# Kernel optimization log

Hardware: AMD Instinct MI355X
Metric: run time of the kernel (lower is better)

The kernel has to match this reference:

```python
"""One inference step of a 2-layer hybrid decoder trunk with Hymba-style parallel head groups.

Per layer (post-norm, DeepNorm residual scaling, adaLN conditioning):
  shift1, scale1, gate1, shift2, scale2, gate2 = split(silu(c) @ W_ada + b_ada)
  u = x * (1 + scale1) + shift1
  one combined input projection u @ W_in whose columns are split between
    - an mLSTM head group (4 heads x 128): q, k, v, output gate, exp input gate, sigmoid forget gate,
      chunkwise-parallel matrix memory with running-max stabiliser, headwise LayerNorm, output gate
    - a native-sparse-attention head group (8 query heads x 64, 2 KV heads per branch): compressed-block,
      selected-block top-k (gathered) and sliding-window (banded) branches, each with its own K/V columns,
      mixed by per-head sigmoid gates; T5 relative-position bias (one table for all layers) on every logit
  concat(mLSTM heads, NSA heads) @ W_out ;  x = LN(alpha * x + gate1 * mix)
  u2 = x * (1 + scale2) + shift2 ;  x = LN(alpha * x + gate2 * (relu(u2 @ W_up)^2 @ W_down))

Inputs: x_prompt (BATCH, SEQ, D_MODEL), x_sample (DEC_BATCH, DEC_SEQ, D_MODEL),
  cache_cmp_kv, cache_slc_kv: (DEPTH, N_PHYS, PAGE_SIZE, 2, KV_HEADS, NSA_HD) paged raw k/v rows (index 0 = k, 1 = v),
  cache_win_kv: (DEPTH, DEC_BATCH, min(WINDOW, PAST_LEN), 2, KV_HEADS, NSA_HD),
  state_mlstm_C: (DEPTH, DEC_BATCH, ML_HEADS, ML_HD, ML_HD), state_mlstm_n: (DEPTH, DEC_BATCH, ML_HEADS, ML_HD),
  state_mlstm_m: (DEPTH, DEC_BATCH, ML_HEADS), page_table: (DEC_BATCH, PAST_LEN // PAGE_SIZE) int32,
  c_prompt: (BATCH, D_MODEL), c_sample: (DEC_BATCH, D_MODEL), then the weights.
Returns (y_prompt (BATCH, SEQ, D_MODEL), y_sample (DEC_BATCH, DEC_SEQ, D_MODEL),
  cmp_rows_prompt (DEPTH, BATCH, SEQ, 2, KV_HEADS, NSA_HD), cmp_rows_sample (DEPTH, DEC_BATCH, DEC_SEQ, 2, KV_HEADS, NSA_HD),
  slc_rows_prompt, slc_rows_sample (same shapes as the cmp rows),
  win_prompt (DEPTH, BATCH, min(WINDOW, SEQ), 2, KV_HEADS, NSA_HD), win_sample (DEPTH, DEC_BATCH, min(WINDOW, PAST_LEN), 2, KV_HEADS, NSA_HD),
  C_prompt (DEPTH, BATCH, ML_HEADS, ML_HD, ML_HD), C_sample (DEPTH, DEC_BATCH, ML_HEADS, ML_HD, ML_HD),
  n_prompt (DEPTH, BATCH, ML_HEADS, ML_HD), n_sample (DEPTH, DEC_BATCH, ML_HEADS, ML_HD),
  m_prompt (DEPTH, BATCH, ML_HEADS), m_sample (DEPTH, DEC_BATCH, ML_HEADS)).
"""
import math
import jax, jax.numpy as jnp
from jax import lax
import numpy as np

D_MODEL = 1024
BATCH = 2
SEQ = 8192
DEPTH = 2
DEC_BATCH = 128
DEC_SEQ = 4
PAST_LEN = 2048
PAGE_SIZE = 128

MIX_W = D_MODEL
ML_W = MIX_W // 2
ML_HEADS = 4
ML_HD = ML_W // ML_HEADS
ML_CHUNK = 64
NSA_W = MIX_W - ML_W
NSA_HEADS = 8
NSA_HD = NSA_W // NSA_HEADS
KV_HEADS = 2
Q_PER_KV = NSA_HEADS // KV_HEADS
KV_W = KV_HEADS * NSA_HD
CMP_BLOCK = 32
CMP_STRIDE = 16
CMP_HIDDEN = 256
SEL_BLOCK = 64
N_SELECT = 16
WINDOW = 512
Q_BLOCK = 128
NUM_BUCKETS = 32
REL_MAX_DIST = 128
D_FF = 4 * D_MODEL
ALPHA = (2 * DEPTH) ** 0.25
BETA = (8 * DEPTH) ** -0.25
LN_EPS = 1e-5
NEG = -1e30
FORCE = 1e9
IN_SIZES = (ML_W, ML_W, ML_W, ML_W, ML_HEADS, ML_HEADS, NSA_W, KV_W, KV_W, KV_W, KV_W, KV_W, KV_W, 3 * NSA_HEADS)
N_IN = sum(IN_SIZES)


def layer_norm(x, g, b):
    xf = x.astype(jnp.float32)
    mu = xf.mean(-1, keepdims=True)
    var = jnp.square(xf - mu).mean(-1, keepdims=True)
    return ((xf - mu) * lax.rsqrt(var + LN_EPS) * g + b).astype(x.dtype)


def head_norm(h, g):
    mu = h.mean(-1, keepdims=True)
    var = jnp.square(h - mu).mean(-1, keepdims=True)
    return (h - mu) * lax.rsqrt(var + LN_EPS) * g.reshape(ML_HEADS, ML_HD).astype(jnp.float32)


def rel_bucket(dist):
    n = jnp.maximum(dist, 0)
    max_exact = NUM_BUCKETS // 2
    nf = jnp.maximum(n, 1).astype(jnp.float32)
    large = max_exact + (jnp.log(nf / max_exact) / math.log(REL_MAX_DIST / max_exact)
                         * (NUM_BUCKETS - max_exact)).astype(jnp.int32)
    large = jnp.minimum(large, NUM_BUCKETS - 1)
    return jnp.where(n < max_exact, n, large)


def masked_softmax(s, mask):
    return jax.nn.softmax(jnp.where(mask, s, NEG), axis=-1) * mask


def mlstm_chunk(carry, inputs):
    C, n, m0 = carry
    q, k, v, ig, lf = inputs
    T = q.shape[1]
    F = jnp.cumsum(lf, axis=1)
    m = F + jnp.maximum(m0[:, None], lax.cummax(ig - F, axis=1))
    causal = (jnp.arange(T)[:, None] >= jnp.arange(T)[None, :])[None, :, :, None]
    log_d = F[:, :, None] - F[:, None, :] + ig[:, None, :] - m[:, :, None]
    dmat = jnp.exp(jnp.where(causal, log_d, NEG))
    w = jnp.einsum('bthd,bshd->btsh', q, k) * dmat
    decay = jnp.exp(F + m0[:, None] - m)
    num = jnp.einsum('btsh,bshd->bthd', w, v) + jnp.einsum('bthk,bhkv->bthv', q, C) * decay[..., None]
    den = w.sum(axis=2) + jnp.einsum('bthk,bhk->bth', q, n) * decay
    h = num / jnp.maximum(jnp.abs(den), jnp.exp(-m))[..., None]
    m_end = m[:, -1]
    f_end = F[:, -1]
    w_end = jnp.exp(f_end[:, None] - F + ig - m_end[:, None])
    carry_decay = jnp.exp(f_end + m0 - m_end)
    C_new = carry_decay[..., None, None] * C + jnp.einsum('bth,bthk,bthv->bhkv', w_end, k, v)
    n_new = carry_decay[..., None] * n + jnp.einsum('bth,bthk->bhk', w_end, k)
    return (C_new, n_new, m_end), h


def mlstm_prompt(q, k, v, ig, lf):
    B, S = q.shape[0], q.shape[1]
    nc = S // ML_CHUNK
    chunks = tuple(a.reshape(B, nc, ML_CHUNK, *a.shape[2:]).swapaxes(0, 1) for a in (q, k, v, ig, lf))
    carry0 = (jnp.zeros((B, ML_HEADS, ML_HD, ML_HD), jnp.float32),
              jnp.zeros((B, ML_HEADS, ML_HD), jnp.float32),
              jnp.zeros((B, ML_HEADS), jnp.float32))
    carry, h = lax.scan(mlstm_chunk, carry0, chunks)
    return h.swapaxes(0, 1).reshape(B, S, ML_HEADS, ML_HD), carry


def mlstm_sample(q, k, v, ig, lf, C, n, m):
    carry = (C.astype(jnp.float32), n.astype(jnp.float32), m.astype(jnp.float32))
    carry, h = mlstm_chunk(carry, (q, k, v, ig, lf))
    return h, carry


def compress_kv(kv, pe, w1, w2):
    L = kv.shape[1]
    n_cmp = (L - CMP_BLOCK) // CMP_STRIDE + 1
    idx = (jnp.arange(n_cmp) * CMP_STRIDE)[:, None] + jnp.arange(CMP_BLOCK)[None, :]
    blocks = kv[:, idx] + pe.transpose(1, 0, 2)[:, :, None, :]
    w1r = w1.reshape(2, CMP_BLOCK, NSA_HD, CMP_HIDDEN)
    hid = jax.nn.gelu(jnp.einsum('bncsgd,scdh->bnsgh', blocks, w1r))
    return jnp.einsum('bnsgh,shd->bnsgd', hid, w2)


def nsa_attend(q, qpos, kc, vc, ks, vs, kw, vw, wpos, gates, rel_bias):
    B, T = q.shape[0], q.shape[1]
    scale = NSA_HD ** -0.5
    tbl = rel_bias.reshape(NUM_BUCKETS, KV_HEADS, Q_PER_KV)
    n_cmp = kc.shape[1]
    c_start = jnp.arange(n_cmp) * CMP_STRIDE
    dist_c = qpos[:, None] - (c_start + CMP_BLOCK - 1)[None, :]
    bias_c = tbl[rel_bucket(dist_c)].transpose(0, 2, 3, 1)[None]
    s_c = jnp.einsum('btgrd,bngd->btgrn', q, kc).astype(jnp.float32) * scale + bias_c
    p_c = masked_softmax(s_c, (dist_c >= 0)[None, :, None, None, :])
    o_c = jnp.einsum('btgrn,bngd->btgrd', p_c.astype(vc.dtype), vc)
    n_sel = ks.shape[1] // SEL_BLOCK
    s_start = jnp.arange(n_sel) * SEL_BLOCK
    cover = ((c_start[:, None] < s_start[None, :] + SEL_BLOCK)
             & (c_start[:, None] + CMP_BLOCK > s_start[None, :])).astype(jnp.float32)
    imp = jnp.einsum('btgrn,nj->btgj', p_c, cover)
    cur = qpos // SEL_BLOCK
    jb = jnp.arange(n_sel)
    forced = (jb[None] == 0) | (jb[None] == cur[:, None]) | (jb[None] == cur[:, None] - 1)
    future = s_start[None, :] > qpos[:, None]
    score = jnp.where(forced[None, :, None, :], FORCE, jnp.where(future[None, :, None, :], -FORCE, imp))
    n_top = min(N_SELECT, n_sel)
    _, top = lax.top_k(score, n_top)
    pos = (top[..., None] * SEL_BLOCK + jnp.arange(SEL_BLOCK)).reshape(B, T, KV_HEADS, n_top * SEL_BLOCK)
    bi = jnp.arange(B)[:, None, None, None]
    gi = jnp.arange(KV_HEADS)[None, None, :, None]
    k_sel = ks[bi, pos, gi]
    v_sel = vs[bi, pos, gi]
    dist_s = qpos[None, :, None, None] - pos
    bias_s = tbl.transpose(1, 0, 2)[gi, rel_bucket(dist_s)]
    s_s = jnp.einsum('btgrd,btgkd->btgrk', q, k_sel).astype(jnp.float32) * scale + jnp.swapaxes(bias_s, -1, -2)
    p_s = masked_softmax(s_s, (dist_s >= 0)[:, :, :, None, :])
    o_s = jnp.einsum('btgrk,btgkd->btgrd', p_s.astype(v_sel.dtype), v_sel)
    dist_w = qpos[:, None] - wpos[None, :]
    valid_w = ((dist_w >= 0) & (dist_w < WINDOW) & (wpos[None, :] >= 0))[None, :, None, None, :]
    bias_w = tbl[rel_bucket(dist_w)].transpose(0, 2, 3, 1)[None]
    s_w = jnp.einsum('btgrd,bwgd->btgrw', q, kw).astype(jnp.float32) * scale + bias_w
    p_w = masked_softmax(s_w, valid_w)
    o_w = jnp.einsum('btgrw,bwgd->btgrd', p_w.astype(vw.dtype), vw)
    return gates[..., 0:1] * o_c + gates[..., 1:2] * o_s + gates[..., 2:3] * o_w


def nsa_prompt(q, kv_c, kv_s, kv_w, gates, pe, w1, w2, rel_bias):
    B, S = q.shape[0], q.shape[1]
    ckv = compress_kv(kv_c, pe, w1, w2)
    kwp = jnp.pad(kv_w, ((0, 0), (WINDOW, 0), (0, 0), (0, 0), (0, 0)))

    def query_block(blk):
        t0 = blk * Q_BLOCK
        qpos = t0 + jnp.arange(Q_BLOCK)
        kw = lax.dynamic_slice_in_dim(kwp, t0, WINDOW + Q_BLOCK, axis=1)
        wpos = t0 - WINDOW + jnp.arange(WINDOW + Q_BLOCK)
        return nsa_attend(lax.dynamic_slice_in_dim(q, t0, Q_BLOCK, axis=1), qpos,
                          ckv[:, :, 0], ckv[:, :, 1], kv_s[:, :, 0], kv_s[:, :, 1],
                          kw[:, :, 0], kw[:, :, 1], wpos,
                          lax.dynamic_slice_in_dim(gates, t0, Q_BLOCK, axis=1), rel_bias)

    o = lax.map(query_block, jnp.arange(S // Q_BLOCK))
    o = jnp.moveaxis(o, 0, 1).reshape(B, S, KV_HEADS, Q_PER_KV, NSA_HD)
    win = min(WINDOW, S)
    return o, (kv_c, kv_s, kv_w[:, S - win:])


def gather_pages(pool, page_table):
    rows = pool[page_table]
    return rows.reshape(page_table.shape[0], page_table.shape[1] * PAGE_SIZE, *pool.shape[2:])


def nsa_sample(q, kv_c, kv_s, kv_w, gates, pool_c, pool_s, win_buf, page_table, pe, w1, w2, rel_bias):
    T = q.shape[1]
    past = page_table.shape[1] * PAGE_SIZE
    full_c = jnp.concatenate([gather_pages(pool_c, page_table), kv_c], axis=1)
    ckv = compress_kv(full_c, pe, w1, w2)
    full_s = jnp.concatenate([gather_pages(pool_s, page_table), kv_s], axis=1)
    pad = -full_s.shape[1] % SEL_BLOCK
    full_s = jnp.pad(full_s, ((0, 0), (0, pad), (0, 0), (0, 0), (0, 0)))
    kw_all = jnp.concatenate([win_buf, kv_w], axis=1)
    wb = win_buf.shape[1]
    wpos = past - wb + jnp.arange(wb + T)
    qpos = past + jnp.arange(T)
    o = nsa_attend(q, qpos, ckv[:, :, 0], ckv[:, :, 1], full_s[:, :, 0], full_s[:, :, 1],
                   kw_all[:, :, 0], kw_all[:, :, 1], wpos, gates, rel_bias)
    return o, (kv_c, kv_s, kw_all[:, -wb:])


def trunk_layer(x, c, w_ada, b_ada, w_in, b_gate, ml_norm_g, w_out, ln_g, ln_b, w_up, w_down, mlstm_fn, nsa_fn):
    B, T = x.shape[0], x.shape[1]
    f32 = jnp.float32
    sh1, sc1, g1, sh2, sc2, g2 = jnp.split((jax.nn.silu(c) @ w_ada + b_ada)[:, None, :], 6, axis=-1)
    u = x * (1 + sc1) + sh1
    split_idx = np.cumsum(IN_SIZES)[:-1].tolist()
    mq, mk, mv, mo, mi, mf, nq, ck, cv, sk, sv, wk, wv, ng = jnp.split(u @ w_in, split_idx, axis=-1)
    heads = (B, T, ML_HEADS, ML_HD)
    q = mq.reshape(heads).astype(f32)
    k = mk.reshape(heads).astype(f32) * ML_HD ** -0.5
    v = mv.reshape(heads).astype(f32)
    ig = (mi + b_gate[:ML_HEADS]).astype(f32)
    lf = jax.nn.log_sigmoid((mf + b_gate[ML_HEADS:]).astype(f32))
    h_ml, ml_state = mlstm_fn(q, k, v, ig, lf)

    def kv_pair(a, b):
        return jnp.stack([a.reshape(B, T, KV_HEADS, NSA_HD), b.reshape(B, T, KV_HEADS, NSA_HD)], axis=2)

    nsa_q = nq.reshape(B, T, KV_HEADS, Q_PER_KV, NSA_HD)
    gates = jax.nn.sigmoid(ng).reshape(B, T, KV_HEADS, Q_PER_KV, 3)
    o_nsa, nsa_state = nsa_fn(nsa_q, kv_pair(ck, cv), kv_pair(sk, sv), kv_pair(wk, wv), gates)
    h_ml = (head_norm(h_ml, ml_norm_g) * jax.nn.sigmoid(mo.reshape(heads).astype(f32))).reshape(B, T, ML_W)
    mixed = jnp.concatenate([h_ml.astype(x.dtype), o_nsa.reshape(B, T, NSA_W).astype(x.dtype)], axis=-1) @ w_out
    x = layer_norm(ALPHA * x + g1 * mixed, ln_g[0], ln_b[0])
    u2 = x * (1 + sc2) + sh2
    ff = jnp.square(jax.nn.relu(u2 @ w_up)) @ w_down
    x = layer_norm(ALPHA * x + g2 * ff, ln_g[1], ln_b[1])
    return x, ml_state, nsa_state


def setup_inputs(seed: int = 0) -> dict:
    key = jax.random.key(seed)
    k = jax.random.split(key, 28)
    nrm = jax.random.normal
    f32 = jnp.float32
    D = D_MODEL
    n_pages = PAST_LEN // PAGE_SIZE
    n_used = DEC_BATCH * n_pages
    n_phys = (5 * n_used + 3) // 4
    win_len = min(WINDOW, PAST_LEN)
    page_table = jax.random.permutation(k[8], n_phys)[:n_used].reshape(DEC_BATCH, n_pages).astype(jnp.int32)
    gate_off = jnp.concatenate([jnp.zeros((2 * D,), f32), jnp.ones((D,), f32),
                                jnp.zeros((2 * D,), f32), jnp.ones((D,), f32)])
    forget_bias = jnp.linspace(3.0, 6.0, ML_HEADS, dtype=f32)
    return {
        'x_prompt': nrm(k[0], (BATCH, SEQ, D), f32),
        'x_sample': nrm(k[1], (DEC_BATCH, DEC_SEQ, D), f32),
        'cache_cmp_kv': nrm(k[2], (DEPTH, n_phys, PAGE_SIZE, 2, KV_HEADS, NSA_HD), f32),
        'cache_slc_kv': nrm(k[3], (DEPTH, n_phys, PAGE_SIZE, 2, KV_HEADS, NSA_HD), f32),
        'cache_win_kv': nrm(k[4], (DEPTH, DEC_BATCH, win_len, 2, KV_HEADS, NSA_HD), f32),
        'state_mlstm_C': 0.3 * nrm(k[5], (DEPTH, DEC_BATCH, ML_HEADS, ML_HD, ML_HD), f32),
        'state_mlstm_n': 0.3 * nrm(k[6], (DEPTH, DEC_BATCH, ML_HEADS, ML_HD), f32),
        'state_mlstm_m': jax.random.uniform(k[7], (DEPTH, DEC_BATCH, ML_HEADS), f32, 0.0, 3.0),
        'page_table': page_table,
        'c_prompt': nrm(k[9], (BATCH, D), f32),
        'c_sample': nrm(k[10], (DEC_BATCH, D), f32),
        'w_ada': 0.2 * D ** -0.5 * nrm(k[11], (DEPTH, D, 6 * D), f32),
        'b_ada': gate_off + 0.02 * nrm(k[12], (DEPTH, 6 * D), f32),
        'w_in': D ** -0.5 * nrm(k[13], (DEPTH, D, N_IN), f32),
        'b_gate': jnp.concatenate([0.1 * nrm(k[14], (DEPTH, ML_HEADS), f32),
                                   forget_bias + 0.1 * nrm(k[15], (DEPTH, ML_HEADS), f32)], axis=1),
        'ml_norm_g': 1.0 + 0.02 * nrm(k[16], (DEPTH, ML_W), f32),
        'cmp_pe': 0.1 * nrm(k[17], (DEPTH, 2, CMP_BLOCK, NSA_HD), f32),
        'cmp_w1': (CMP_BLOCK * NSA_HD) ** -0.5 * nrm(k[18], (DEPTH, 2, CMP_BLOCK * NSA_HD, CMP_HIDDEN), f32),
        'cmp_w2': CMP_HIDDEN ** -0.5 * nrm(k[19], (DEPTH, 2, CMP_HIDDEN, NSA_HD), f32),
        'rel_bias': 0.2 * nrm(k[20], (NUM_BUCKETS, NSA_HEADS), f32),
        'w_out': BETA * MIX_W ** -0.5 * nrm(k[21], (DEPTH, MIX_W, D), f32),
        'ln_g': 1.0 + 0.02 * nrm(k[22], (DEPTH, 2, D), f32),
        'ln_b': 0.02 * nrm(k[23], (DEPTH, 2, D), f32),
        'w_up': D ** -0.5 * nrm(k[24], (DEPTH, D, D_FF), f32),
        'w_down': BETA * D_FF ** -0.5 * nrm(k[25], (DEPTH, D_FF, D), f32),
    }


def reference(x_prompt, x_sample, cache_cmp_kv, cache_slc_kv, cache_win_kv, state_mlstm_C, state_mlstm_n,
              state_mlstm_m, page_table, c_prompt, c_sample, w_ada, b_ada, w_in, b_gate, ml_norm_g, cmp_pe,
              cmp_w1, cmp_w2, rel_bias, w_out, ln_g, ln_b, w_up, w_down):
    xp, xs = x_prompt, x_sample
    cmp_p, cmp_s, slc_p, slc_s, win_p, win_s = [], [], [], [], [], []
    C_p, C_s, n_p, n_s, m_p, m_s = [], [], [], [], [], []
    for l in range(DEPTH):
        lw = (w_ada[l], b_ada[l], w_in[l], b_gate[l], ml_norm_g[l], w_out[l], ln_g[l], ln_b[l], w_up[l], w_down[l])
        cmp_l = (cmp_pe[l], cmp_w1[l], cmp_w2[l])
        xp, mlp_state, nsp_state = trunk_layer(
            xp, c_prompt, *lw, mlstm_prompt,
            lambda *a: nsa_prompt(*a, *cmp_l, rel_bias))
        ml_s = lambda *a: mlstm_sample(*a, state_mlstm_C[l], state_mlstm_n[l], state_mlstm_m[l])
        nsa_s = lambda *a: nsa_sample(*a, cache_cmp_kv[l], cache_slc_kv[l], cache_win_kv[l], page_table,
                                      *cmp_l, rel_bias)
        xs, mls_state, nss_state = trunk_layer(xs, c_sample, *lw, ml_s, nsa_s)
        cmp_p.append(nsp_state[0]); slc_p.append(nsp_state[1]); win_p.append(nsp_state[2])
        cmp_s.append(nss_state[0]); slc_s.append(nss_state[1]); win_s.append(nss_state[2])
        C_p.append(mlp_state[0]); n_p.append(mlp_state[1]); m_p.append(mlp_state[2])
        C_s.append(mls_state[0]); n_s.append(mls_state[1]); m_s.append(mls_state[2])
    return (xp, xs,
            jnp.stack(cmp_p), jnp.stack(cmp_s),
            jnp.stack(slc_p), jnp.stack(slc_s),
            jnp.stack(win_p), jnp.stack(win_s),
            jnp.stack(C_p), jnp.stack(C_s),
            jnp.stack(n_p), jnp.stack(n_s),
            jnp.stack(m_p), jnp.stack(m_s))
```

## Files before the change

kernel.hip:

```cpp
#include <hip/hip_runtime.h>
#include <cstdio>
#include <cstdint>
namespace pg8 {
#define PG8_LAS __attribute__((address_space(3)))
typedef unsigned short bf16_t;
typedef short bf16x8 __attribute__((ext_vector_type(8)));
typedef float f32x4 __attribute__((ext_vector_type(4)));
typedef unsigned u32x4 __attribute__((ext_vector_type(4)));
constexpr int BM = 256, BK = 64, HALF = 128, HTB = HALF * BK * 2  , STAGE_BYTES = 8 * HTB, NXCD = 8, WGM = 8;

__host__ __device__ __forceinline__ int lds_byte(int r, int c) { const int st = (r >> 4) * 2 + (c >> 5), rr = r & 15, cc = c & 31, ob = rr * 64 + cc * 2; return st * 1024 + (ob ^ (((ob >> 9) & 1) << 5)); }
__host__ __device__ __forceinline__ void stage_rc(int b, int& R, int& C) { const int st = b / 1024, sb = b % 1024, swz = sb ^ (((sb >> 9) & 1) << 5); R = (st >> 1) * 16 + swz / 64; C = (st & 1) * 32 + (swz % 64) / 2; }
__host__ __device__ __forceinline__ int perm32(int rho) { const int n = rho >> 4, i = rho & 15; return 8 * (i >> 2) + 4 * n + (i & 3); }

struct Unit { int pm, pn; };
struct Gemm { const bf16_t* A; const bf16_t* Bt; int K, lda, ldb; };

struct StaticOrder {
    int nM, nN, nwg, G, c;
    __host__ __device__ void init(int M, int N, int G_, int c_) { nM = M / BM; nN = N / BM; nwg = nM * nN; G = G_; c = c_; }
    __host__ __device__ bool next(int i, Unit& u) const {
        const long L = (long)i * G + c; if (L >= nwg) return false;
        int wgid = (int)L; { const int q = nwg / NXCD, r = nwg % NXCD, xcd = wgid % NXCD, off = wgid / NXCD; wgid = (xcd < r ? xcd * (q + 1) : r * (q + 1) + (xcd - r) * q) + off; }
        const int nig = WGM * nN, gid = wgid / nig, fm = gid * WGM, gsz = (nM - fm) < WGM ? (nM - fm) : WGM;
        u.pm = fm + ((wgid % nig) % gsz); u.pn = (wgid % nig) / gsz; return true;
    }
    __device__ __forceinline__ void a_ready(const Unit&) const {}
    __device__ __forceinline__ void done(const Unit&) const {}
};

template <class Epi, class Sched, bool ALIGN_EPI = false, bool SP2 = false>
__device__ __forceinline__ void gemm_phase(PG8_LAS unsigned char* lds, const Gemm g, const Sched& S, const Epi& E) {
    const int tid = threadIdx.x, wid = __builtin_amdgcn_readfirstlane(tid >> 6), lane = tid & 63, wr = wid >> 2, wc = wid & 3, fr = lane & 15, fq = lane >> 4;
    const int K = g.K, nt = K / BK;
    unsigned voffA[2], voffB[2];
#pragma unroll
    for (int i = 0; i < 2; ++i) { int R, C; stage_rc(tid * 16 + i * 8192, R, C); const int Rb = Epi::PERM ? ((R & ~31) + perm32(R & 31)) : R;
        voffA[i] = (unsigned)(R * g.lda + C) * 2u; voffB[i] = (unsigned)(Rb * g.ldb + C) * 2u; }
    const size_t kstep = (size_t)(BK * 2);
    const size_t hstepA = (size_t)HALF * g.lda * 2, hstepB = (size_t)HALF * g.ldb * 2;
    const size_t tstepA = 2 * hstepA, tstepB = 2 * hstepB;
    const unsigned ldsw = (unsigned)wid * 1024u;
    const int aoff = lds_byte(wr * 64 + fr, fq * 8), boff = lds_byte(wc * 32 + fr, fq * 8);
#define PG8_SA(b, h) (((b) * 2 + (h)) * HTB)
#define PG8_SB(b, h) ((4 + (b) * 2 + (h)) * HTB)
#define PG8_STAGE(bufoff, gbase, voff) do { _Pragma("unroll") for (int _i = 0; _i < 2; ++_i) \
        __builtin_amdgcn_global_load_lds((const unsigned*)((const char*)(gbase) + (voff)[_i]), (PG8_LAS unsigned*)(lds + (bufoff) + ldsw + _i * 8192), 16, 0, 0); } while (0)
#define PG8_LDA(dst, b, h) do { _Pragma("unroll") for (int m = 0; m < 4; ++m) _Pragma("unroll") for (int k = 0; k < 2; ++k) dst[m][k] = *(const PG8_LAS bf16x8*)(lds + PG8_SA(b, h) + aoff + m * 2048 + k * 1024); } while (0)
#define PG8_LDB(dst, b, h) do { _Pragma("unroll") for (int n = 0; n < 2; ++n) _Pragma("unroll") for (int k = 0; k < 2; ++k) dst[n][k] = *(const PG8_LAS bf16x8*)(lds + PG8_SB(b, h) + boff + n * 2048 + k * 1024); } while (0)
#define PG8_MMA(ai, bj, At, Bt) do { __builtin_amdgcn_s_setprio(1); _Pragma("unroll") for (int m = 0; m < 4; ++m) _Pragma("unroll") for (int n = 0; n < 2; ++n) _Pragma("unroll") for (int k = 0; k < 2; ++k) \
        acc[ai][bj][m][n] = __builtin_amdgcn_mfma_f32_16x16x32_bf16(Bt[n][k], At[m][k], acc[ai][bj][m][n], 0, 0, 0); __builtin_amdgcn_s_setprio(0); } while (0)
#define PG8_WAIT_V(n) asm volatile("s_waitcnt vmcnt(" #n ")" ::: "memory")
#define PG8_WAIT_L(n) asm volatile("s_waitcnt lgkmcnt(" #n ")" ::: "memory")
#define PG8_BAR __builtin_amdgcn_s_barrier()
#define PG8_SCHED __builtin_amdgcn_sched_barrier(0)
    Unit cur, nxt; int ui = 0;
    if (!S.next(0, cur)) return;
    f32x4 acc[2][2][4][2];
#pragma unroll
    for (int a = 0; a < 2; ++a)
#pragma unroll
        for (int b = 0; b < 2; ++b)
#pragma unroll
            for (int m = 0; m < 4; ++m)
#pragma unroll
                for (int n = 0; n < 2; ++n) acc[a][b][m][n] = (f32x4){0.f, 0.f, 0.f, 0.f};
    bf16x8 At[4][2], B0[2][2], B1[2][2];
    const char* cA = (const char*)g.A + (size_t)cur.pm * tstepA; const char* cB = (const char*)g.Bt + (size_t)cur.pn * tstepB;
    S.a_ready(cur);
    if constexpr (SP2) {
        PG8_STAGE(PG8_SB(0, 0), cB, voffB); PG8_STAGE(PG8_SB(0, 1), cB + hstepB, voffB); PG8_STAGE(PG8_SA(0, 0), cA, voffA); PG8_STAGE(PG8_SA(0, 1), cA + hstepA, voffA);
        if (wr == 1) PG8_BAR;
        PG8_WAIT_V(2); PG8_BAR;
        PG8_STAGE(PG8_SB(1, 0), cB + kstep, voffB); PG8_STAGE(PG8_SA(1, 0), cA + kstep, voffA); PG8_STAGE(PG8_SB(1, 1), cB + hstepB + kstep, voffB);
        PG8_WAIT_V(6); PG8_BAR;
    } else {
        PG8_STAGE(PG8_SB(0, 0), cB, voffB); PG8_STAGE(PG8_SA(0, 0), cA, voffA); PG8_STAGE(PG8_SB(0, 1), cB + hstepB, voffB); PG8_STAGE(PG8_SA(0, 1), cA + hstepA, voffA);
        if (wr == 1) PG8_BAR;
        PG8_WAIT_V(4); PG8_BAR;
        PG8_STAGE(PG8_SB(1, 0), cB + kstep, voffB); PG8_STAGE(PG8_SA(1, 0), cA + kstep, voffA); PG8_STAGE(PG8_SB(1, 1), cB + hstepB + kstep, voffB);
        PG8_WAIT_V(6); PG8_BAR;
    }
    for (;;) {
        const bool has_next = S.next(ui + 1, nxt);
        const char* nA = has_next ? (const char*)g.A + (size_t)nxt.pm * tstepA : cA; const char* nB = has_next ? (const char*)g.Bt + (size_t)nxt.pn * tstepB : cB;
        for (int t = 0; t < nt; t += 2) {
            const bool last = (t == nt - 2);
            const char* a1 = cA + (size_t)(t + 1) * kstep;
            const char* a2 = last ? nA : cA + (size_t)(t + 2) * kstep; const char* b2 = last ? nB : cB + (size_t)(t + 2) * kstep;
            const char* a3 = a2 + kstep; const char* b3 = b2 + kstep;
            if (last && has_next) S.a_ready(nxt);
            if constexpr (SP2) {
            PG8_LDB(B0, 0, 0); PG8_LDB(B1, 0, 1); PG8_SCHED; PG8_LDA(At, 0, 0); PG8_STAGE(PG8_SA(1, 1), a1 + hstepA, voffA);
            PG8_WAIT_V(8); PG8_WAIT_L(0); PG8_BAR; PG8_MMA(0, 0, At, B0); PG8_MMA(0, 1, At, B1); PG8_BAR; PG8_SCHED;
            PG8_LDA(At, 0, 1); PG8_STAGE(PG8_SB(0, 0), b2, voffB); PG8_STAGE(PG8_SB(0, 1), b2 + hstepB, voffB); PG8_STAGE(PG8_SA(0, 0), a2, voffA);
            PG8_WAIT_V(8); PG8_WAIT_L(0); PG8_BAR; PG8_MMA(1, 0, At, B0); PG8_MMA(1, 1, At, B1); PG8_BAR; PG8_SCHED;
            PG8_LDB(B0, 1, 0); PG8_LDB(B1, 1, 1); PG8_SCHED; PG8_LDA(At, 1, 0); PG8_STAGE(PG8_SA(0, 1), a2 + hstepA, voffA);
            PG8_WAIT_V(8); PG8_WAIT_L(0); PG8_BAR; PG8_MMA(0, 0, At, B0); PG8_MMA(0, 1, At, B1); PG8_BAR; PG8_SCHED;
            PG8_LDA(At, 1, 1); PG8_STAGE(PG8_SB(1, 0), b3, voffB); PG8_STAGE(PG8_SB(1, 1), b3 + hstepB, voffB); PG8_STAGE(PG8_SA(1, 0), a3, voffA);
            PG8_WAIT_V(8); PG8_WAIT_L(0); PG8_BAR; PG8_MMA(1, 0, At, B0); PG8_MMA(1, 1, At, B1); PG8_BAR; PG8_SCHED;
            } else {
            PG8_LDB(B0, 0, 0); PG8_SCHED; PG8_LDA(At, 0, 0); PG8_STAGE(PG8_SA(1, 1), a1 + hstepA, voffA);
            PG8_WAIT_L(8); PG8_BAR; PG8_WAIT_L(0); PG8_MMA(0, 0, At, B0); PG8_BAR; PG8_SCHED;
            PG8_LDB(B1, 0, 1); PG8_STAGE(PG8_SB(0, 0), b2, voffB);
            PG8_BAR; PG8_WAIT_L(0); PG8_MMA(0, 1, At, B1); PG8_BAR;
            PG8_LDA(At, 0, 1); PG8_STAGE(PG8_SA(0, 0), a2, voffA);
            PG8_BAR; PG8_WAIT_L(0); PG8_MMA(1, 0, At, B0); PG8_BAR; PG8_SCHED;
            PG8_STAGE(PG8_SB(0, 1), b2 + hstepB, voffB);
            PG8_WAIT_V(6); PG8_BAR; PG8_MMA(1, 1, At, B1); PG8_BAR;
            PG8_LDB(B0, 1, 0); PG8_SCHED; PG8_LDA(At, 1, 0); PG8_STAGE(PG8_SA(0, 1), a2 + hstepA, voffA);
            PG8_WAIT_L(8); PG8_BAR; PG8_WAIT_L(0); PG8_MMA(0, 0, At, B0); PG8_BAR; PG8_SCHED;
            PG8_LDB(B1, 1, 1); PG8_STAGE(PG8_SB(1, 0), b3, voffB);
            PG8_BAR; PG8_WAIT_L(0); PG8_MMA(0, 1, At, B1); PG8_BAR;
            PG8_LDA(At, 1, 1); PG8_STAGE(PG8_SA(1, 0), a3, voffA);
            PG8_BAR; PG8_WAIT_L(0); PG8_MMA(1, 0, At, B0); PG8_BAR; PG8_SCHED;
            PG8_STAGE(PG8_SB(1, 1), b3 + hstepB, voffB);
            PG8_WAIT_V(6); PG8_BAR; PG8_MMA(1, 1, At, B1); PG8_BAR;
            }
        }
        if constexpr (ALIGN_EPI) { if (wr == 0) PG8_BAR; }
        if constexpr (!Epi::AFTER_DRAIN) { E(acc, cur, wr, wc, fr, fq); S.done(cur); }
        if (!has_next) break;
#pragma unroll
        for (int a = 0; a < 2; ++a)
#pragma unroll
            for (int b = 0; b < 2; ++b)
#pragma unroll
                for (int m = 0; m < 4; ++m)
#pragma unroll
                    for (int n = 0; n < 2; ++n) acc[a][b][m][n] = (f32x4){0.f, 0.f, 0.f, 0.f};
        cur = nxt; cA = nA; cB = nB; ++ui;
        if constexpr (ALIGN_EPI) { if (wr == 1) PG8_BAR; }
    }
    PG8_WAIT_V(0);
    if constexpr (!ALIGN_EPI) { if (wr == 0) PG8_BAR; }
    PG8_BAR;
    if constexpr (Epi::AFTER_DRAIN) { E.fused(acc, cur, wr, wc, fr, fq, lds, wid, lane); S.done(cur); }
#undef PG8_SA
#undef PG8_SB
#undef PG8_STAGE
#undef PG8_LDA
#undef PG8_LDB
#undef PG8_MMA
#undef PG8_WAIT_V
#undef PG8_WAIT_L
#undef PG8_BAR
#undef PG8_SCHED
}
}

constexpr int D = 1024, BATCH = 2, SEQ = 8192, DEPTH = 2, DB = 128, DS = 4, PAST = 2048, PAGE = 128, NPG = 16, NPHYS = 2560;
constexpr int MP = BATCH * SEQ, MS = DB * DS, M = MP + MS;
constexpr int NINP = 3584, FF = 4096, NCOND = BATCH + DB;
constexpr int NH = 4, HD = 128;
constexpr int LCH = 256, NCH = SEQ / LCH, NUNIT = BATCH * NH * NCH;
constexpr int NCB = 17408;
constexpr int XCP = NCB * 16;
constexpr float ALPHA = 1.4142135623730951f;
constexpr float LN_EPS = 1e-5f;
constexpr size_t O_YP = 0, O_YS = O_YP + (size_t)MP * D, O_CMPP = O_YS + (size_t)MS * D, O_CMPS = O_CMPP + (size_t)DEPTH * MP * 256, O_SLCP = O_CMPS + (size_t)DEPTH * MS * 256,
                 O_SLCS = O_SLCP + (size_t)DEPTH * MP * 256, O_WINP = O_SLCS + (size_t)DEPTH * MS * 256, O_WINS = O_WINP + (size_t)DEPTH * BATCH * 512 * 256,
                 O_CP = O_WINS + (size_t)DEPTH * DB * 512 * 256, O_CS = O_CP + (size_t)DEPTH * BATCH * NH * HD * HD, O_NP = O_CS + (size_t)DEPTH * DB * NH * HD * HD,
                 O_NS = O_NP + (size_t)DEPTH * BATCH * NH * HD, O_MP = O_NS + (size_t)DEPTH * DB * NH * HD, O_MS = O_MP + (size_t)DEPTH * BATCH * NH, O_END = O_MS + (size_t)DEPTH * DB * NH;

constexpr size_t al1m(size_t x) { return (x + 0xFFFFFull) & ~(size_t)0xFFFFFull; }
constexpr size_t WS_CTL = 0, CTL_ZERO_BYTES = 1u << 20;
constexpr size_t WS_WIN  = CTL_ZERO_BYTES;
constexpr size_t WS_WOUT = WS_WIN  + al1m((size_t)DEPTH * NINP * D * 2);
constexpr size_t WS_WUP  = WS_WOUT + al1m((size_t)DEPTH * D * D * 2);
constexpr size_t WS_WDN  = WS_WUP  + al1m((size_t)DEPTH * FF * D * 2);
constexpr size_t WS_W1   = WS_WDN  + al1m((size_t)DEPTH * D * FF * 2);
constexpr size_t WS_ADA  = WS_W1   + al1m((size_t)DEPTH * 2 * 256 * 2048 * 2);
constexpr size_t WS_B1   = WS_ADA  + al1m((size_t)DEPTH * NCOND * 6144 * 4);
constexpr size_t WS_BT   = WS_B1   + al1m(4096);
constexpr size_t WS_X    = WS_BT   + al1m(8 * 132 * 4);
constexpr size_t WS_Z    = WS_X    + al1m((size_t)M * D * 4);
constexpr size_t WS_U    = WS_Z    + al1m((size_t)M * D * 4);
constexpr size_t WS_QKVO = WS_U    + al1m((size_t)M * D * 2);
constexpr size_t WS_NQ   = WS_QKVO + al1m((size_t)M * 2048 * 2);
constexpr size_t WS_GATE = WS_NQ   + al1m((size_t)M * 512 * 2);
constexpr size_t WS_KVR  = WS_GATE + al1m((size_t)M * 32 * 4);
constexpr size_t WS_XC   = WS_KVR  + al1m((size_t)3 * M * 256 * 4);
constexpr size_t WS_HID  = WS_XC   + al1m((size_t)DEPTH * 4 * XCP * 64 * 2 + 4096);
constexpr size_t WS_CKV  = WS_HID  + al1m((size_t)DEPTH * 4 * NCB * 256 * 2);
constexpr size_t WS_KS   = WS_CKV  + al1m((size_t)DEPTH * 4 * NCB * 64 * 4);
constexpr size_t WS_VTS  = WS_KS   + al1m((size_t)DEPTH * 2 * (MP + DB * 2112) * 64 * 2 + 65536);
constexpr size_t WS_KW   = WS_VTS  + al1m((size_t)DEPTH * 2 * (MP + DB * 2112) * 64 * 2 + 65536);
constexpr size_t WS_VTW  = WS_KW   + al1m((size_t)DEPTH * 2 * (MP + DB * 528 + 64) * 64 * 2 + 65536);
constexpr size_t WS_KC   = WS_VTW  + al1m((size_t)DEPTH * 2 * (MP + DB * 528 + 64) * 64 * 2 + 65536);
constexpr size_t WS_VCT  = WS_KC   + al1m((size_t)DEPTH * 2 * NCB * 64 * 2 + 65536);
constexpr size_t WS_W2T  = WS_VCT  + al1m((size_t)DEPTH * 2 * NCB * 64 * 2 + 65536);
constexpr size_t WS_MIX  = WS_W2T  + al1m(65536);
constexpr size_t WS_H    = WS_MIX  + al1m((size_t)M * D * 2);
constexpr size_t WS_DCT  = WS_H    + al1m((size_t)M * FF * 2);
constexpr size_t WS_DN   = WS_DCT  + al1m((size_t)NUNIT * HD * HD * 4);
constexpr size_t WS_CHS  = WS_DN   + al1m((size_t)NUNIT * HD * 4);
constexpr size_t WS_CTP  = WS_CHS  + al1m((size_t)NUNIT * 4 * 4);
constexpr size_t WS_NPV  = WS_CTP  + al1m((size_t)NUNIT * HD * HD * 2);
constexpr size_t WS_WSC  = WS_NPV  + al1m((size_t)NUNIT * HD * 4);
constexpr size_t WS_HRAW = WS_WSC  + al1m((size_t)NUNIT * LCH * LCH * 4);
constexpr size_t WS_END  = WS_HRAW + al1m((size_t)NUNIT * LCH * HD * 4);

constexpr int CW_BAR = 4096;

constexpr int RING_BYTES = 131072, LDSCTL_OFF = RING_BYTES, MISC_OFF = LDSCTL_OFF + 320, LDS_BYTES = 147456;
constexpr int NWAVES = 8, NTHR = NWAVES * 64;

#define GAS __attribute__((address_space(1)))
#define LAS __attribute__((address_space(3)))
typedef unsigned short bf16;
typedef unsigned v4u __attribute__((ext_vector_type(4)));
typedef unsigned v2u __attribute__((ext_vector_type(2)));
typedef float f32x4 __attribute__((ext_vector_type(4)));
typedef float f32x2 __attribute__((ext_vector_type(2)));

__device__ __forceinline__ unsigned f2bf(float f) { unsigned u = __builtin_bit_cast(unsigned, f); return (u + 0x7fffu + ((u >> 16) & 1u)) >> 16; }
__device__ __forceinline__ unsigned pk2(float lo, float hi) { return f2bf(lo) | (f2bf(hi) << 16); }
__device__ __forceinline__ float bflo(unsigned u) { return __builtin_bit_cast(float, u << 16); }
__device__ __forceinline__ float bfhi(unsigned u) { return __builtin_bit_cast(float, u & 0xffff0000u); }
__device__ __forceinline__ float bf2f(bf16 h) { return __builtin_bit_cast(float, (unsigned)h << 16); }
__device__ __forceinline__ float sigmoidf_(float x) { return 1.f / (1.f + __expf(-x)); }
__device__ __forceinline__ float wave_sum(float v) {
#pragma unroll
    for (int o = 1; o < 64; o <<= 1) v += __shfl_xor(v, o);
    return v;
}
__device__ __forceinline__ float wave_max(float v) {
#pragma unroll
    for (int o = 1; o < 64; o <<= 1) v = fmaxf(v, __shfl_xor(v, o));
    return v;
}

#define XB_TMO      128
#define XB_XCNT(j)  (256  + 64 * (j))
#define XB_XSUB(j)  (1280 + 64 * (j))
#define XB_XGEN(j)  (2304 + 64 * (j))
#define XB_TOP      3328
#define XB_TOPGEN   3392
#define XCD_BAR_WORDS 3456
#define XB_SPIN_CAP (1u << 18)

__device__ __forceinline__ unsigned xb_ld(unsigned* p)              { return __hip_atomic_load(p, __ATOMIC_RELAXED, __HIP_MEMORY_SCOPE_AGENT); }
__device__ __forceinline__ unsigned xb_add(unsigned* p, unsigned v) { return __hip_atomic_fetch_add(p, v, __ATOMIC_RELAXED, __HIP_MEMORY_SCOPE_AGENT); }
__device__ __forceinline__ unsigned xb_xcc_id() { return (unsigned)__builtin_amdgcn_s_getreg((3 << 11) | 20) & 0xFu; }
#define XB_SPIN(cond, bar) do { unsigned _sp = 0; while (cond) { __builtin_amdgcn_s_sleep(1); \
    if ((++_sp & 255u) == 0u) { if (xb_ld(&(bar)[XB_TMO])) break; if (_sp > XB_SPIN_CAP) { atomicAdd(&(bar)[XB_TMO], 1u); break; } } } } while (0)

struct XcdBarrier {
    unsigned* bar; unsigned x;
    volatile LAS unsigned* st;
};

__device__ __forceinline__ XcdBarrier xcd_barrier_post(unsigned* bar, volatile LAS unsigned* st) {
    XcdBarrier b; b.bar = bar; b.x = xb_xcc_id(); b.st = st;
    if (threadIdx.x == 0) (void)xb_add(&bar[XB_XCNT(b.x)], 1u);
    return b;
}
__device__ __forceinline__ void xcd_barrier_complete(unsigned* bar, unsigned x, unsigned& nloc, unsigned& nx) {
    const unsigned G = gridDim.x * gridDim.y * gridDim.z;
    unsigned sum, cnt, mine, sp = 0u;
    for (;;) {
        sum = 0u; cnt = 0u; mine = 0u;
#pragma unroll
        for (unsigned j = 0; j < 16; ++j) { const unsigned c = xb_ld(&bar[XB_XCNT(j)]); sum += c; cnt += (c > 0u) ? 1u : 0u; mine = (j == x) ? c : mine; }
        if (sum == G) break;
        __builtin_amdgcn_s_sleep(1);
        if ((++sp & 255u) == 0u) { if (xb_ld(&bar[XB_TMO])) break; if (sp > XB_SPIN_CAP) { atomicAdd(&bar[XB_TMO], 1u); break; } }
    }
    nloc = mine > 0u ? mine : 1u; nx = cnt > 0u ? cnt : 1u;
}

__device__ __forceinline__ void xcd_barrier(const XcdBarrier& b) {
    asm volatile("s_waitcnt vmcnt(0)" ::: "memory");
    __syncthreads();
    if (threadIdx.x == 0) {
        unsigned* bar = b.bar;
        __builtin_amdgcn_s_waitcnt(0);
        unsigned nloc = b.st[0], nx = b.st[1];
        if (nloc == 0u) { xcd_barrier_complete(bar, b.x, nloc, nx); b.st[0] = nloc; b.st[1] = nx; }
        const unsigned old = xb_add(&bar[XB_XSUB(b.x)], 1u);
        const unsigned gen = old / nloc;
        if (old + 1u == (gen + 1u) * nloc) {
            __builtin_amdgcn_fence(__ATOMIC_RELEASE, "agent");
            asm volatile("s_waitcnt vmcnt(0)" ::: "memory");
            const unsigned og = xb_add(&bar[XB_TOP], 1u);
            const unsigned tg = og / nx;
            if (og + 1u == (tg + 1u) * nx) xb_add(&bar[XB_TOPGEN], 1u);
            else XB_SPIN(xb_ld(&bar[XB_TOPGEN]) == tg, bar);
            __builtin_amdgcn_fence(__ATOMIC_ACQUIRE, "agent");
            xb_add(&bar[XB_XGEN(b.x)], 1u);
            asm volatile("s_waitcnt vmcnt(0)" ::: "memory");
        } else {
            XB_SPIN(xb_ld(&bar[XB_XGEN(b.x)]) == gen, bar);
            __builtin_amdgcn_fence(__ATOMIC_ACQUIRE, "agent");
            asm volatile("s_waitcnt vmcnt(0)" ::: "memory");
        }
    }
    __syncthreads();
}

struct Args {
    const float* x_prompt; const float* x_sample; const float* cache_cmp; const float* cache_slc; const float* cache_win;
    const float* st_C; const float* st_n; const float* st_m; const int* page_table; const float* c_prompt; const float* c_sample;
    const float* w_ada; const float* b_ada; const float* w_in; const float* b_gate; const float* ml_norm_g; const float* cmp_pe;
    const float* cmp_w1; const float* cmp_w2; const float* rel_bias; const float* w_out; const float* ln_g; const float* ln_b;
    const float* w_up; const float* w_down;
    float* out; unsigned char* ws; int ph_lo, ph_hi;
};
static_assert(sizeof(Args) == 27 * 8 + 8, "Args has no padding");
typedef const __attribute__((address_space(4))) Args CArgs;

__device__ __forceinline__ int cond_of_row(int r) { return r < MP ? (r >> 13) : BATCH + ((r - MP) >> 2); }

struct EpiInProj {
    static constexpr bool PERM = true, AFTER_DRAIN = false;
    bf16* QKVO; bf16* NQ; float* GATE; float* KVR; bf16* XC; float* out; int l;
    __device__ __forceinline__ void operator()(const f32x4 (&acc)[2][2][4][2], const pg8::Unit& u, int wr, int wc, int fr, int fq) const {
        const int row0 = u.pm * 256 + wr * 64 + fr, pn = u.pn, col8 = wc * 32 + 8 * fq;
#pragma unroll
        for (int ai = 0; ai < 2; ++ai)
#pragma unroll
            for (int m = 0; m < 4; ++m) {
                const int r = row0 + ai * 128 + m * 16;
#pragma unroll
                for (int bj = 0; bj < 2; ++bj) {
                    const f32x4 v0 = acc[ai][bj][m][0], v1 = acc[ai][bj][m][1];
                    const int cc = bj * 128 + col8;
                    if (pn < 10) {
                        v4u w; w.x = pk2(v0[0], v0[1]); w.y = pk2(v0[2], v0[3]); w.z = pk2(v1[0], v1[1]); w.w = pk2(v1[2], v1[3]);
                        if (pn < 8) *(v4u*)(QKVO + (size_t)r * 2048 + pn * 256 + cc) = w;
                        else        *(v4u*)(NQ + (size_t)r * 512 + (pn - 8) * 256 + cc) = w;
                    } else if (pn < 13) {
                        const int kind = pn - 10;
                        float* kr = KVR + ((size_t)kind * M + r) * 256 + cc;
                        *(f32x4*)kr = v0; *(f32x4*)(kr + 4) = v1;
                        float* o = nullptr;
                        if (r < MP) {
                            if (kind < 2) o = out + (kind == 0 ? O_CMPP : O_SLCP) + ((size_t)l * MP + r) * 256 + cc;
                            else { const int t = r & (SEQ - 1); if (t >= SEQ - 512) o = out + O_WINP + (((size_t)l * BATCH + (r >> 13)) * 512 + (t - (SEQ - 512))) * 256 + cc; }
                        } else {
                            const int rs = r - MP;
                            if (kind < 2) o = out + (kind == 0 ? O_CMPS : O_SLCS) + ((size_t)l * MS + rs) * 256 + cc;
                            else o = out + O_WINS + (((size_t)l * DB + (rs >> 2)) * 512 + 508 + (rs & 3)) * 256 + cc;
                        }
                        if (o) { *(f32x4*)o = v0; *(f32x4*)(o + 4) = v1; }
                        if (kind == 0 && r < MP) {
                            v4u w; w.x = pk2(v0[0], v0[1]); w.y = pk2(v0[2], v0[3]); w.z = pk2(v1[0], v1[1]); w.w = pk2(v1[2], v1[3]);
                            *(v4u*)(XC + ((size_t)(bj * 2 + (wc >> 1)) * XCP + r) * 64 + (wc & 1) * 32 + 8 * fq) = w;
                        }
                    } else {
                        if (bj == 0 && wc == 0) { float* gp = GATE + (size_t)r * 32 + 8 * fq; *(f32x4*)gp = v0; *(f32x4*)(gp + 4) = v1; }
                    }
                }
            }
    }
};

struct EpiResid {
    static constexpr bool PERM = true, AFTER_DRAIN = false;
    const float* xa; const float* xb; const float* gate; float* Z;
    __device__ __forceinline__ void operator()(const f32x4 (&acc)[2][2][4][2], const pg8::Unit& u, int wr, int wc, int fr, int fq) const {
        const int row0 = u.pm * 256 + wr * 64 + fr, col0 = u.pn * 256 + wc * 32 + 8 * fq;
#pragma unroll
        for (int ai = 0; ai < 2; ++ai)
#pragma unroll
            for (int m = 0; m < 4; ++m) {
                const int r = row0 + ai * 128 + m * 16;
                const float* xr = (r < MP ? xa + (size_t)r * D : xb + (size_t)(r - MP) * D) + col0;
                const float* gr = gate + (size_t)cond_of_row(r) * 6144 + col0;
                float* zr = Z + (size_t)r * D + col0;
#pragma unroll
                for (int bj = 0; bj < 2; ++bj) {
                    const f32x4 x0 = *(const f32x4*)(xr + bj * 128), x1 = *(const f32x4*)(xr + bj * 128 + 4);
                    const f32x4 g0 = *(const f32x4*)(gr + bj * 128), g1 = *(const f32x4*)(gr + bj * 128 + 4);
                    *(f32x4*)(zr + bj * 128) = x0 * ALPHA + g0 * acc[ai][bj][m][0];
                    *(f32x4*)(zr + bj * 128 + 4) = x1 * ALPHA + g1 * acc[ai][bj][m][1];
                }
            }
    }
};

struct EpiRelu2 {
    static constexpr bool PERM = true, AFTER_DRAIN = false;
    bf16* H;
    __device__ __forceinline__ void operator()(const f32x4 (&acc)[2][2][4][2], const pg8::Unit& u, int wr, int wc, int fr, int fq) const {
        const int row0 = u.pm * 256 + wr * 64 + fr, col0 = u.pn * 256 + wc * 32 + 8 * fq;
#pragma unroll
        for (int ai = 0; ai < 2; ++ai)
#pragma unroll
            for (int m = 0; m < 4; ++m) {
                bf16* hr = H + (size_t)(row0 + ai * 128 + m * 16) * FF + col0;
#pragma unroll
                for (int bj = 0; bj < 2; ++bj) {
                    f32x4 a = acc[ai][bj][m][0], b = acc[ai][bj][m][1];
#pragma unroll
                    for (int i = 0; i < 4; ++i) { a[i] = fmaxf(a[i], 0.f); a[i] *= a[i]; b[i] = fmaxf(b[i], 0.f); b[i] *= b[i]; }
                    v4u w; w.x = pk2(a[0], a[1]); w.y = pk2(a[2], a[3]); w.z = pk2(b[0], b[1]); w.w = pk2(b[2], b[3]);
                    *(v4u*)(hr + bj * 128) = w;
                }
            }
    }
};

__device__ __forceinline__ float gelu_tanh(float x) {
    const float y = 0.7978845608028654f * (x + 0.044715f * x * x * x);
    const float t = 1.f - 2.f / (__expf(2.f * y) + 1.f);
    return 0.5f * x * (1.f + t);
}
struct EpiCmpHid {
    static constexpr bool PERM = true, AFTER_DRAIN = false;
    bf16* HID; const float* B1;
    __device__ __forceinline__ void operator()(const f32x4 (&acc)[2][2][4][2], const pg8::Unit& u, int wr, int wc, int fr, int fq) const {
        const int row0 = u.pm * 256 + wr * 64 + fr, col0 = wc * 32 + 8 * fq;
        const float* bp = B1 + u.pn * 256 + col0;
        f32x4 bv[2][2];
#pragma unroll
        for (int bj = 0; bj < 2; ++bj) { bv[bj][0] = *(const f32x4*)(bp + bj * 128); bv[bj][1] = *(const f32x4*)(bp + bj * 128 + 4); }
#pragma unroll
        for (int ai = 0; ai < 2; ++ai)
#pragma unroll
            for (int m = 0; m < 4; ++m) {
                bf16* hr = HID + (size_t)(row0 + ai * 128 + m * 16) * 256 + col0;
#pragma unroll
                for (int bj = 0; bj < 2; ++bj) {
                    f32x4 a = acc[ai][bj][m][0] + bv[bj][0], b = acc[ai][bj][m][1] + bv[bj][1];
#pragma unroll
                    for (int i = 0; i < 4; ++i) { a[i] = gelu_tanh(a[i]); b[i] = gelu_tanh(b[i]); }
                    v4u w; w.x = pk2(a[0], a[1]); w.y = pk2(a[2], a[3]); w.z = pk2(b[0], b[1]); w.w = pk2(b[2], b[3]);
                    *(v4u*)(hr + bj * 128) = w;
                }
            }
    }
};

struct CmpOrder {
    int G, c, l0, nl, t0, ntile;
    __device__ __forceinline__ bool next(int i, pg8::Unit& u) const {
        const int L = i * G + c; if (L >= nl * 4 * ntile) return false;
        const int blk = L / ntile, tile = L % ntile, l = l0 + (blk >> 2), sg = blk & 3;
        u.pm = (l * 4 + sg) * 68 + t0 + tile; u.pn = l * 2 + (sg >> 1); return true;
    }
    __device__ __forceinline__ void a_ready(const pg8::Unit&) const {}
    __device__ __forceinline__ void done(const pg8::Unit&) const {}
};

typedef short sg_bf16x8 __attribute__((ext_vector_type(8)));
template <class Epi>
__device__ __forceinline__ void small_gemm(const bf16* A, size_t strideA, int lda, const bf16* Bt, size_t strideB, int ldb, int K, int nbatch, int Mrows, int N, const Epi& E, LAS unsigned char* lds, int tid) {
    const int lane = tid & 63, wave = tid >> 6, fr = lane & 15, fq = lane >> 4;
    const int ntn = N / 64, ntm = Mrows / 32, ntask = nbatch * ntm * ntn, kw = K / 8;
    LAS f32x4* red = (LAS f32x4*)lds;
    for (int task = blockIdx.x; task < ntask; task += gridDim.x) {
        const int batch = task / (ntm * ntn), tr = task % (ntm * ntn), tm = tr / ntn, tn = tr % ntn;
        const bf16* ap = A + (size_t)batch * strideA + (size_t)(tm * 32 + fr) * lda + wave * kw + 8 * fq;
        const bf16* bp = Bt + (size_t)E.bsel(batch) * strideB + (size_t)(tn * 64 + fr) * ldb + wave * kw + 8 * fq;
        f32x4 acc[2][4];
#pragma unroll
        for (int i = 0; i < 2; ++i)
#pragma unroll
            for (int j = 0; j < 4; ++j) acc[i][j] = (f32x4){0.f, 0.f, 0.f, 0.f};
#pragma unroll 4
        for (int k = 0; k < kw; k += 32) {
            sg_bf16x8 af[2], bf[4];
#pragma unroll
            for (int i = 0; i < 2; ++i) af[i] = *(const sg_bf16x8*)(ap + (size_t)i * 16 * lda + k);
#pragma unroll
            for (int j = 0; j < 4; ++j) bf[j] = *(const sg_bf16x8*)(bp + (size_t)j * 16 * ldb + k);
#pragma unroll
            for (int i = 0; i < 2; ++i)
#pragma unroll
                for (int j = 0; j < 4; ++j) acc[i][j] = __builtin_amdgcn_mfma_f32_16x16x32_bf16(bf[j], af[i], acc[i][j], 0, 0, 0);
        }
        __syncthreads();
#pragma unroll
        for (int i = 0; i < 2; ++i)
#pragma unroll
            for (int j = 0; j < 4; ++j) red[(wave * 8 + i * 4 + j) * 64 + lane] = acc[i][j];
        __syncthreads();
        f32x4 sum = red[wave * 64 + lane];
#pragma unroll
        for (int w = 1; w < 8; ++w) sum = sum + red[(w * 8 + wave) * 64 + lane];
        E(batch, tm * 32 + (wave >> 2) * 16 + fr, tn * 64 + (wave & 3) * 16 + 4 * fq, sum);
    }
}
struct SgResid {
    const float* xb; const float* gate; float* Z;
    __device__ __forceinline__ int bsel(int) const { return 0; }
    __device__ __forceinline__ void operator()(int, int rl, int c, const f32x4& acc) const {
        const int r = MP + rl;
        const f32x4 x = *(const f32x4*)(xb + (size_t)rl * D + c), gg = *(const f32x4*)(gate + (size_t)cond_of_row(r) * 6144 + c);
        *(f32x4*)(Z + (size_t)r * D + c) = x * ALPHA + gg * acc;
    }
};
struct SgRelu2 {
    bf16* H;
    __device__ __forceinline__ int bsel(int) const { return 0; }
    __device__ __forceinline__ void operator()(int, int rl, int c, const f32x4& acc) const {
        f32x4 a = acc;
#pragma unroll
        for (int i = 0; i < 4; ++i) { a[i] = fmaxf(a[i], 0.f); a[i] *= a[i]; }
        v2u w; w.x = pk2(a[0], a[1]); w.y = pk2(a[2], a[3]);
        *(v2u*)(H + (size_t)(MP + rl) * FF + c) = w;
    }
};
struct SgCmpHid {
    bf16* HIDl; const float* B1l;
    __device__ __forceinline__ int bsel(int img) const { return img >> 1; }
    __device__ __forceinline__ void operator()(int img, int R, int c, const f32x4& acc) const {
        const f32x4 bb = *(const f32x4*)(B1l + (img >> 1) * 256 + c);
        f32x4 a = acc + bb;
#pragma unroll
        for (int i = 0; i < 4; ++i) a[i] = gelu_tanh(a[i]);
        v2u w; w.x = pk2(a[0], a[1]); w.y = pk2(a[2], a[3]);
        *(v2u*)(HIDl + ((size_t)img * NCB + R) * 256 + c) = w;
    }
};

#define LDS_WAIT() asm volatile("s_waitcnt lgkmcnt(0)" ::: "memory")
#define VM_WAIT() asm volatile("s_waitcnt vmcnt(0)" ::: "memory")

template <class CM>
__device__ __forceinline__ void transpose_item(const float* W, int ldw, int K, bf16* WT, LAS float* scr, int item, int nblk, int lane, const CM& cm) {
    const int kb = item / nblk, nb = item % nblk, k0 = 64 * kb, n0 = 32 * nb;
    const int sc = cm.col(n0 + (lane & 31)); const float scl = cm.scl(n0 + (lane & 31));
#pragma unroll 8
    for (int i = 0; i < 32; ++i) { const int kk = 2 * i + (lane >> 5); scr[kk * 33 + (lane & 31)] = sc >= 0 ? W[(size_t)(k0 + kk) * ldw + sc] * scl : 0.f; }
    LDS_WAIT();
    const int c = lane & 7;
#pragma unroll
    for (int j = 0; j < 4; ++j) { const int n = (lane >> 3) + 8 * j; const LAS float* s = scr + (8 * c) * 33 + n;
        v4u o; o.x = pk2(s[0 * 33], s[1 * 33]); o.y = pk2(s[2 * 33], s[3 * 33]); o.z = pk2(s[4 * 33], s[5 * 33]); o.w = pk2(s[6 * 33], s[7 * 33]);
        *(v4u*)(WT + (size_t)(n0 + n) * K + k0 + 8 * c) = o; }
    LDS_WAIT();
}
struct CmId { __device__ __forceinline__ int col(int n) const { return n; } __device__ __forceinline__ float scl(int) const { return 1.f; } };
struct CmIn {
    __device__ __forceinline__ int col(int n) const { return n < 2048 ? n : (n < 3328 ? n + 8 : (n < 3336 ? n - 1280 : (n < 3360 ? n : -1))); }
    __device__ __forceinline__ float scl(int n) const { return (n >= 512 && n < 1024) ? 0.08838834764831845f : ((n >= 2048 && n < 2560) ? 0.18033688011112042f : 1.f); }
};

__device__ __forceinline__ int rel_bucket_dev(int n) {
    if (n < 16) return n;
    const float nf = (float)n;
    int large = 16 + (int)(__logf(nf / 16.f) / 2.0794415416798357f * 16.f);
    return large < 31 ? large : 31;
}

__device__ __forceinline__ void phase_p0a(CArgs& A, LAS unsigned char* lds, int gw, int NGW, int lane, int wave) {
    unsigned char* ws = A.ws;
    LAS float* scr = (LAS float*)(lds + wave * 16384);
    constexpr int I_IN = 16 * 112, I_OUT = 16 * 32, I_UP = 16 * 128, I_DN = 64 * 32, I_W1 = 32 * 8;
    constexpr int I_L = I_IN + I_OUT + I_UP + I_DN + 2 * I_W1;
    for (int it = gw; it < DEPTH * I_L; it += NGW) {
        const int l = it / I_L; int r = it % I_L;
        if (r < I_IN) { transpose_item(A.w_in + (size_t)l * D * 3360, 3360, D, (bf16*)(ws + WS_WIN) + (size_t)l * NINP * D, scr, r, 112, lane, CmIn{}); continue; } r -= I_IN;
        if (r < I_OUT) { transpose_item(A.w_out + (size_t)l * D * D, D, D, (bf16*)(ws + WS_WOUT) + (size_t)l * D * D, scr, r, 32, lane, CmId{}); continue; } r -= I_OUT;
        if (r < I_UP) { transpose_item(A.w_up + (size_t)l * D * FF, FF, D, (bf16*)(ws + WS_WUP) + (size_t)l * FF * D, scr, r, 128, lane, CmId{}); continue; } r -= I_UP;
        if (r < I_DN) { transpose_item(A.w_down + (size_t)l * FF * D, D, FF, (bf16*)(ws + WS_WDN) + (size_t)l * D * FF, scr, r, 32, lane, CmId{}); continue; } r -= I_DN;
        const int s = r / I_W1; r %= I_W1;
        transpose_item(A.cmp_w1 + (size_t)(l * 2 + s) * 2048 * 256, 256, 2048, (bf16*)(ws + WS_W1) + (size_t)(l * 2 + s) * 256 * 2048, scr, r, 8, lane, CmId{});
    }
    for (int it = gw; it < DEPTH * DB * NPG * 2; it += NGW) {
        const int half = it & 1, pg = (it >> 1) & 15, seq = (it >> 5) & 127, l = it >> 12;
        const int phys = A.page_table[seq * NPG + pg];
        const float* src = A.cache_cmp + (((size_t)l * NPHYS + phys) * PAGE + half * 64) * 256 + 4 * lane;
        const int cc = 4 * lane, s = cc >> 7, g = (cc >> 6) & 1, d = cc & 63;
        bf16* dst = (bf16*)(ws + WS_XC) + ((size_t)((l * 2 + s) * 2 + g) * XCP + MP + seq * PAST + pg * PAGE + half * 64) * 64 + d;
#pragma unroll 8
        for (int sl = 0; sl < 64; ++sl) { const f32x4 v = *(const f32x4*)(src + (size_t)sl * 256); v2u w; w.x = pk2(v[0], v[1]); w.y = pk2(v[2], v[3]); *(v2u*)(dst + (size_t)sl * 64) = w; }
    }
    for (int it = gw; it < DEPTH * DB * 8; it += NGW) {
        const int ch = it & 7, ls = it >> 3;
        const float* src = A.cache_win + ((size_t)ls * 512 + 4 + ch * 64) * 256 + 4 * lane;
        float* dst = A.out + O_WINS + ((size_t)ls * 512 + ch * 64) * 256 + 4 * lane;
        const int n = ch == 7 ? 60 : 64;
        for (int i = 0; i < n; ++i) *(f32x4*)(dst + (size_t)i * 256) = *(const f32x4*)(src + (size_t)i * 256);
    }
    for (int it = gw; it < 8; it += NGW) {
        float* BT = (float*)(ws + WS_BT) + it * 132;
        for (int dd = lane; dd < 132; dd += 64) BT[dd] = dd <= 128 ? A.rel_bias[rel_bucket_dev(dd) * 8 + it] * 1.4426950408889634f : -INFINITY;
    }
    for (int it = gw; it < DEPTH * 2 * 4 * 16; it += NGW) {
        const int kp = it & 15, hq = (it >> 4) & 3, ls = it >> 6, h = hq * 64 + lane;
        const float* pe = A.cmp_pe + (size_t)ls * 2048 + kp * 128; const float* w1 = A.cmp_w1 + ((size_t)ls * 2048 + kp * 128) * 256 + h;
        float acc = 0.f;
#pragma unroll 16
        for (int k = 0; k < 128; ++k) acc += pe[k] * w1[(size_t)k * 256];
        ((float*)(ws + WS_B1))[2048 + (ls * 16 + kp) * 256 + h] = acc;
    }
    for (int it = gw; it < DEPTH * 2 * 64; it += NGW) {
        const int d = it & 63, ls = it >> 6;
        for (int h = lane; h < 256; h += 64) ((bf16*)(ws + WS_W2T))[((size_t)ls * 64 + d) * 256 + h] = (bf16)f2bf(A.cmp_w2[((size_t)ls * 256 + h) * 64 + d]);
    }
}

__device__ __forceinline__ void b1_reduce(CArgs& A, int tid) {
    for (int i = blockIdx.x * NTHR + tid; i < DEPTH * 2 * 256; i += gridDim.x * NTHR) { const float* p = (const float*)(A.ws + WS_B1) + 2048 + (i >> 8) * 16 * 256 + (i & 255);
        float acc = 0.f;
#pragma unroll
        for (int kp = 0; kp < 16; ++kp) acc += p[kp * 256];
        ((float*)(A.ws + WS_B1))[i] = acc; }
}
__device__ __forceinline__ void phase_ada(CArgs& A, LAS unsigned char* lds, int tid) {
    LAS float* a = (LAS float*)lds;
    for (int task = blockIdx.x; task < DEPTH * 12 * 10; task += gridDim.x) {
        const int rb = task % 10, cb = (task / 10) % 12, l = task / 120;
        __syncthreads();
        for (int i = tid; i < 13 * 1024; i += NTHR) { const int row = rb * 13 + i / 1024, k = i & 1023;
            const float c = row < BATCH ? A.c_prompt[row * D + k] : A.c_sample[(row - BATCH) * D + k]; a[i] = c / (1.f + __expf(-c)); }
        __syncthreads();
        const int j = cb * 512 + tid;
        const float* w = A.w_ada + (size_t)l * D * 6144 + j;
        float acc[13];
#pragma unroll
        for (int r = 0; r < 13; ++r) acc[r] = 0.f;
        for (int k = 0; k < D; k += 4) { const float w0 = w[(size_t)k * 6144], w1 = w[(size_t)(k + 1) * 6144], w2 = w[(size_t)(k + 2) * 6144], w3 = w[(size_t)(k + 3) * 6144];
#pragma unroll
            for (int r = 0; r < 13; ++r) { const f32x4 a4 = *(const LAS f32x4*)(a + r * 1024 + k); acc[r] += (a4[0] * w0 + a4[1] * w1) + (a4[2] * w2 + a4[3] * w3); } }
        const float bb = A.b_ada[l * 6144 + j];
        float* o = (float*)(A.ws + WS_ADA) + ((size_t)l * NCOND + rb * 13) * 6144 + j;
#pragma unroll
        for (int r = 0; r < 13; ++r) o[(size_t)r * 6144] = acc[r] + bb;
    }
}

__device__ __forceinline__ void mod_row(const float* xrow, const float* sh, const float* sc, bf16* urow, int lane) {
#pragma unroll
    for (int j = 0; j < 4; ++j) { const int c = 4 * lane + 256 * j;
        const f32x4 x = *(const f32x4*)(xrow + c), a = *(const f32x4*)(sh + c), b = *(const f32x4*)(sc + c);
        v2u w; w.x = pk2(x[0] * (1.f + b[0]) + a[0], x[1] * (1.f + b[1]) + a[1]); w.y = pk2(x[2] * (1.f + b[2]) + a[2], x[3] * (1.f + b[3]) + a[3]);
        *(v2u*)(urow + c) = w; }
}
__device__ __forceinline__ void ln_row(const float* zrow, const float* g, const float* b, float* xout, const float* sh, const float* sc, bf16* urow, int lane) {
    f32x4 v[4]; float s = 0.f;
#pragma unroll
    for (int j = 0; j < 4; ++j) { v[j] = *(const f32x4*)(zrow + 4 * lane + 256 * j); s += (v[j][0] + v[j][1]) + (v[j][2] + v[j][3]); }
    const float mean = wave_sum(s) * (1.f / D); float s2 = 0.f;
#pragma unroll
    for (int j = 0; j < 4; ++j) { v[j] = v[j] - mean; s2 += (v[j][0] * v[j][0] + v[j][1] * v[j][1]) + (v[j][2] * v[j][2] + v[j][3] * v[j][3]); }
    const float rstd = 1.f / sqrtf(wave_sum(s2) * (1.f / D) + LN_EPS);
#pragma unroll
    for (int j = 0; j < 4; ++j) { const int c = 4 * lane + 256 * j;
        const f32x4 gg = *(const f32x4*)(g + c), bb = *(const f32x4*)(b + c);
        const f32x4 x = v[j] * rstd * gg + bb;
        *(f32x4*)(xout + c) = x;
        if (urow) { const f32x4 a = *(const f32x4*)(sh + c), q = *(const f32x4*)(sc + c);
            v2u w; w.x = pk2(x[0] * (1.f + q[0]) + a[0], x[1] * (1.f + q[1]) + a[1]); w.y = pk2(x[2] * (1.f + q[2]) + a[2], x[3] * (1.f + q[3]) + a[3]);
            *(v2u*)(urow + c) = w; } }
}

__device__ __forceinline__ float scan_sum256(float v, LAS float* buf, int tid) {
    const int lane = tid & 63, w = tid >> 6;
#pragma unroll
    for (int o = 1; o < 64; o <<= 1) { const float y = __shfl_up(v, o); if (lane >= o) v += y; }
    __syncthreads();
    if (lane == 63) buf[w] = v;
    __syncthreads();
    float add = 0.f;
#pragma unroll
    for (int i = 0; i < 3; ++i) if (i < w) add += buf[i];
    return v + add;
}
__device__ __forceinline__ float scan_max256(float v, LAS float* buf, int tid) {
    const int lane = tid & 63, w = tid >> 6;
#pragma unroll
    for (int o = 1; o < 64; o <<= 1) { const float y = __shfl_up(v, o); if (lane >= o) v = fmaxf(v, y); }
    __syncthreads();
    if (lane == 63) buf[w] = v;
    __syncthreads();
#pragma unroll
    for (int i = 0; i < 3; ++i) if (i < w) v = fmaxf(v, buf[i]);
    return v;
}
__device__ __forceinline__ void ml_gates(CArgs& A, int l, int r, int h, float& ig, float& lf) {
    const float* G = (const float*)(A.ws + WS_GATE) + (size_t)r * 32;
    ig = G[h] + A.b_gate[l * 8 + h];
    const float fr = G[4 + h] + A.b_gate[l * 8 + 4 + h];
    lf = fminf(fr, 0.f) - log1pf(__expf(-fabsf(fr)));
}

__device__ __forceinline__ void phase_m2(CArgs& A, int l, LAS unsigned char* lds, int tid) {
    LAS float* buf = (LAS float*)lds;
    LAS float* wl = (LAS float*)(lds + 1024);
    const bf16* QKVO = (const bf16*)(A.ws + WS_QKVO);
    for (int unit = blockIdx.x; unit < NUNIT; unit += gridDim.x) {
        const int b = unit >> 7, h = (unit >> 5) & 3, c = unit & 31, r0 = b * SEQ + c * LCH;
        float ig = 0.f, lf = 0.f;
        if (tid < 256) ml_gates(A, l, r0 + tid, h, ig, lf);
        const float F = scan_sum256(lf, buf, tid);
        __syncthreads();
        if (tid == 255) buf[16] = F;
        __syncthreads();
        const float Fend = buf[16];
        const float gl = tid < 256 ? Fend - F + ig : -3.0e38f;
        float mw = wave_max(gl);
        if ((tid & 63) == 0) buf[20 + (tid >> 6)] = mw;
        __syncthreads();
        const float mloc = fmaxf(fmaxf(buf[20], buf[21]), fmaxf(buf[22], buf[23]));
        if (tid < 256) wl[tid] = __expf(gl - mloc);
        if (tid == 0) { float* ch = (float*)(A.ws + WS_CHS) + unit * 4; ch[0] = Fend; ch[1] = mloc; }
        __syncthreads();
        const int k = tid & 127, vq = tid >> 7;
        float acc[32]; float accn = 0.f;
#pragma unroll
        for (int i = 0; i < 32; ++i) acc[i] = 0.f;
        const bf16* kp = QKVO + (size_t)r0 * 2048 + 512 + h * HD + k;
        const bf16* vp = QKVO + (size_t)r0 * 2048 + 1024 + h * HD + 32 * vq;
        for (int s = 0; s < LCH; ++s) {
            const float wk = wl[s] * bf2f(kp[(size_t)s * 2048]);
            accn += wk;
            const v4u* v4 = (const v4u*)(vp + (size_t)s * 2048);
#pragma unroll
            for (int q = 0; q < 4; ++q) { const v4u vv = v4[q];
                acc[8 * q + 0] += wk * bflo(vv.x); acc[8 * q + 1] += wk * bfhi(vv.x); acc[8 * q + 2] += wk * bflo(vv.y); acc[8 * q + 3] += wk * bfhi(vv.y);
                acc[8 * q + 4] += wk * bflo(vv.z); acc[8 * q + 5] += wk * bfhi(vv.z); acc[8 * q + 6] += wk * bflo(vv.w); acc[8 * q + 7] += wk * bfhi(vv.w); }
        }
        float* dct = (float*)(A.ws + WS_DCT) + ((size_t)unit * HD + 32 * vq) * HD + k;
#pragma unroll
        for (int i = 0; i < 32; ++i) dct[(size_t)i * HD] = acc[i];
        if (vq == 0) ((float*)(A.ws + WS_DN))[unit * HD + k] = accn;
        __syncthreads();
    }
}

__device__ __forceinline__ void phase_m3(CArgs& A, int l, int tid) {
    for (int task = blockIdx.x; task < BATCH * NH * 33; task += gridDim.x) {
        const int bh = task / 33, part = task % 33;
        const bool isn = part == 32; if (isn && tid >= HD) continue;
        const int e = isn ? tid : part * 512 + tid;
        const float* chs = (const float*)(A.ws + WS_CHS) + (size_t)bh * NCH * 4;
        float st = 0.f, m0 = 0.f;
        for (int c = 0; c < NCH; ++c) {
            const int unit = bh * NCH + c;
            const float Fend = chs[c * 4], mloc = chs[c * 4 + 1];
            float dv;
            if (isn) { ((float*)(A.ws + WS_NPV))[unit * HD + e] = st; dv = ((const float*)(A.ws + WS_DN))[unit * HD + e]; if (tid == 0) ((float*)(A.ws + WS_CHS))[unit * 4 + 2] = m0; }
            else { ((bf16*)(A.ws + WS_CTP))[(size_t)unit * HD * HD + e] = (bf16)f2bf(st); dv = ((const float*)(A.ws + WS_DCT))[(size_t)unit * HD * HD + e]; }
            const float mend = fmaxf(m0 + Fend, mloc);
            st = __expf(m0 + Fend - mend) * st + __expf(mloc - mend) * dv;
            m0 = mend;
        }
        if (isn) { A.out[O_NP + ((size_t)l * BATCH * NH + bh) * HD + e] = st; if (tid == 0) A.out[O_MP + l * BATCH * NH + bh] = m0; }
        else { const int v = e >> 7, k = e & 127; A.out[O_CP + (((size_t)l * BATCH * NH + bh) * HD + k) * HD + v] = st; }
    }
}

__device__ __forceinline__ void phase_m4(CArgs& A, int l, LAS unsigned char* lds, int tid) {
    LAS float* buf = (LAS float*)lds;
    LAS float* sa = (LAS float*)(lds + 1024);
    LAS float* smx = sa + 256;
    LAS float* sdec = smx + 256;
    LAS float* sem = sdec + 256;
    LAS bf16* sv = (LAS bf16*)(lds + 8192);
    const bf16* QKVO = (const bf16*)(A.ws + WS_QKVO);
    const int lane = tid & 63, wave = tid >> 6;
    for (int unit = blockIdx.x; unit < NUNIT; unit += gridDim.x) {
        const int b = unit >> 7, h = (unit >> 5) & 3, c = unit & 31, r0 = b * SEQ + c * LCH;
        float ig = 0.f, lf = 0.f;
        if (tid < 256) ml_gates(A, l, r0 + tid, h, ig, lf);
        const float F = scan_sum256(lf, buf, tid);
        const float a = tid < 256 ? ig - F : -3.0e38f;
        const float cm = scan_max256(a, buf, tid);
        const float m0 = ((const float*)(A.ws + WS_CHS))[unit * 4 + 2];
        if (tid < 256) { const float mx = fmaxf(m0, cm); sa[tid] = a; smx[tid] = mx; sdec[tid] = __expf(m0 - mx); sem[tid] = __expf(-(F + mx)); }
        for (int i = tid; i < LCH * HD / 8; i += NTHR) { const int s = i >> 4, q = i & 15;
            *(LAS v4u*)(sv + s * HD + 8 * q) = *(const v4u*)(QKVO + (size_t)(r0 + s) * 2048 + 1024 + h * HD + 8 * q); }
        __syncthreads();
        float* W = (float*)(A.ws + WS_WSC) + (size_t)unit * LCH * LCH;
        for (int idx = tid; idx < LCH * LCH; idx += NTHR) {
            const int t = idx >> 8, s = idx & 255; float w = 0.f;
            if (s <= t) {
                const v4u* qp = (const v4u*)(QKVO + (size_t)(r0 + t) * 2048 + h * HD); const v4u* kp = (const v4u*)(QKVO + (size_t)(r0 + s) * 2048 + 512 + h * HD);
                float d = 0.f;
#pragma unroll 4
                for (int q = 0; q < 16; ++q) { const v4u x = qp[q], y = kp[q];
                    d += bflo(x.x) * bflo(y.x) + bfhi(x.x) * bfhi(y.x) + bflo(x.y) * bflo(y.y) + bfhi(x.y) * bfhi(y.y)
                       + bflo(x.z) * bflo(y.z) + bfhi(x.z) * bfhi(y.z) + bflo(x.w) * bflo(y.w) + bfhi(x.w) * bfhi(y.w); }
                w = d * __expf(sa[s] - smx[t]);
            }
            W[idx] = w;
        }
        __syncthreads();
        {
            const int v = tid & 127, tq = tid >> 7;
            const bf16* ctp = (const bf16*)(A.ws + WS_CTP) + ((size_t)unit * HD + v) * HD;
            const float* npv = (const float*)(A.ws + WS_NPV) + unit * HD;
            float* hraw = (float*)(A.ws + WS_HRAW) + (size_t)unit * LCH * HD;
            for (int i = 0; i < 64; ++i) {
                const int t = 4 * i + tq;
                float num = 0.f, den = 0.f;
                const float* wr = W + (size_t)t * LCH;
                for (int s = 0; s <= t; s += 4) { const f32x4 w4 = *(const f32x4*)(wr + s);
                    num += w4[0] * bf2f(sv[(s + 0) * HD + v]) + w4[1] * bf2f(sv[(s + 1) * HD + v]) + w4[2] * bf2f(sv[(s + 2) * HD + v]) + w4[3] * bf2f(sv[(s + 3) * HD + v]);
                    den += (w4[0] + w4[1]) + (w4[2] + w4[3]); }
                float qc = 0.f, qn = 0.f;
                const v4u* qp = (const v4u*)(QKVO + (size_t)(r0 + t) * 2048 + h * HD);
#pragma unroll 4
                for (int q = 0; q < 16; ++q) { const v4u x = qp[q], y = *(const v4u*)(ctp + 8 * q); const f32x4 n0 = *(const f32x4*)(npv + 8 * q), n1 = *(const f32x4*)(npv + 8 * q + 4);
                    qc += bflo(x.x) * bflo(y.x) + bfhi(x.x) * bfhi(y.x) + bflo(x.y) * bflo(y.y) + bfhi(x.y) * bfhi(y.y)
                        + bflo(x.z) * bflo(y.z) + bfhi(x.z) * bfhi(y.z) + bflo(x.w) * bflo(y.w) + bfhi(x.w) * bfhi(y.w);
                    qn += bflo(x.x) * n0[0] + bfhi(x.x) * n0[1] + bflo(x.y) * n0[2] + bfhi(x.y) * n0[3] + bflo(x.z) * n1[0] + bfhi(x.z) * n1[1] + bflo(x.w) * n1[2] + bfhi(x.w) * n1[3]; }
                const float dec = sdec[t];
                const float numt = num + dec * qc, dent = den + dec * qn;
                hraw[(size_t)t * HD + v] = numt / fmaxf(fabsf(dent), sem[t]);
            }
        }
        __syncthreads();
        {
            const float* hraw = (const float*)(A.ws + WS_HRAW) + (size_t)unit * LCH * HD;
            const float g0 = A.ml_norm_g[l * 512 + h * HD + lane], g1 = A.ml_norm_g[l * 512 + h * HD + 64 + lane];
            for (int t = wave; t < LCH; t += NWAVES) {
                const float x0 = hraw[(size_t)t * HD + lane], x1 = hraw[(size_t)t * HD + 64 + lane];
                const float mu = wave_sum(x0 + x1) * (1.f / HD);
                const float d0 = x0 - mu, d1 = x1 - mu;
                const float rstd = 1.f / sqrtf(wave_sum(d0 * d0 + d1 * d1) * (1.f / HD) + LN_EPS);
                const bf16* op = QKVO + (size_t)(r0 + t) * 2048 + 1536 + h * HD;
                bf16* mp = (bf16*)(A.ws + WS_MIX) + (size_t)(r0 + t) * D + h * HD;
                mp[lane] = (bf16)f2bf(d0 * rstd * g0 * sigmoidf_(bf2f(op[lane])));
                mp[64 + lane] = (bf16)f2bf(d1 * rstd * g1 * sigmoidf_(bf2f(op[64 + lane])));
            }
        }
        __syncthreads();
    }
}

__device__ __forceinline__ void phase_mls(CArgs& A, int l, LAS unsigned char* lds, int tid) {
    LAS float* sq = (LAS float*)lds;
    LAS float* sc = sq + 1536;
    LAS float* sw = sc + 64;
    LAS float* part = sw + 16;
    LAS float* red = part + 2048;
    const bf16* QKVO = (const bf16*)(A.ws + WS_QKVO);
    for (int task = blockIdx.x; task < DB * NH; task += gridDim.x) {
        const int seq = task >> 2, h = task & 3, r0 = MP + seq * DS, sidx = (l * DB + seq) * NH + h;
        __syncthreads();
        for (int i = tid; i < 1536; i += NTHR) { const int which = i >> 9, t = (i >> 7) & 3, d = i & 127; sq[i] = bf2f(QKVO[(size_t)(r0 + t) * 2048 + which * 512 + h * HD + d]); }
        const float m0 = A.st_m[sidx];
        if (tid == 0) {
            float F = 0.f, cmx = -3.0e38f, Fs[4], igs[4], mlast = 0.f;
#pragma unroll
            for (int t = 0; t < 4; ++t) { float ig, lf; ml_gates(A, l, r0 + t, h, ig, lf); F += lf; Fs[t] = F; igs[t] = ig; const float a = ig - F; cmx = fmaxf(cmx, a); const float mx = fmaxf(m0, cmx);
                sc[8 + t] = a; sc[12 + t] = mx; sc[16 + t] = __expf(m0 - mx); sc[20 + t] = __expf(-(F + mx)); mlast = F + mx; }
#pragma unroll
            for (int t = 0; t < 4; ++t) sc[24 + t] = __expf(Fs[3] - Fs[t] + igs[t] - mlast);
            sc[28] = __expf(Fs[3] + m0 - mlast); sc[29] = mlast;
        }
        __syncthreads();
        if (tid < 16) { const int t = tid >> 2, s = tid & 3; float w = 0.f;
            if (s <= t) { float d = 0.f; for (int k = 0; k < HD; ++k) d += sq[t * HD + k] * sq[512 + s * HD + k]; w = d * __expf(sc[8 + s] - sc[12 + t]); }
            sw[tid] = w; }
        else if (tid < 20) { const int t = tid - 16; const float* n0 = A.st_n + (size_t)sidx * HD; float d = 0.f; for (int k = 0; k < HD; ++k) d += sq[t * HD + k] * n0[k]; sc[32 + t] = d; }
        __syncthreads();
        {
            const int v = tid & 127, kq = tid >> 7;
            const float* C0 = A.st_C + (size_t)sidx * HD * HD; float* Co = A.out + O_CS + (size_t)sidx * HD * HD;
            const float cd = sc[28];
            float wv[4]; float qc[4] = {0.f, 0.f, 0.f, 0.f};
#pragma unroll
            for (int t = 0; t < 4; ++t) wv[t] = sc[24 + t] * sq[1024 + t * HD + v];
            for (int kk = 0; kk < 32; ++kk) { const int k = kq * 32 + kk; const float c0 = C0[(size_t)k * HD + v];
                float cn = cd * c0;
#pragma unroll
                for (int t = 0; t < 4; ++t) { qc[t] += sq[t * HD + k] * c0; cn += wv[t] * sq[512 + t * HD + k]; }
                Co[(size_t)k * HD + v] = cn; }
#pragma unroll
            for (int t = 0; t < 4; ++t) part[(kq * 4 + t) * HD + v] = qc[t];
        }
        __syncthreads();
        float hv[4] = {0.f, 0.f, 0.f, 0.f};
        if (tid < HD) {
            const int v = tid;
#pragma unroll
            for (int t = 0; t < 4; ++t) { const float qct = part[(0 * 4 + t) * HD + v] + part[(1 * 4 + t) * HD + v] + part[(2 * 4 + t) * HD + v] + part[(3 * 4 + t) * HD + v];
                float num = sc[16 + t] * qct, den = sc[16 + t] * sc[32 + t];
#pragma unroll
                for (int s = 0; s < 4; ++s) { num += sw[t * 4 + s] * sq[1024 + s * HD + v]; den += sw[t * 4 + s]; }
                hv[t] = num / fmaxf(fabsf(den), sc[20 + t]); }
        }
#pragma unroll
        for (int t = 0; t < 4; ++t) { const float s1 = wave_sum(hv[t]); if ((tid & 63) == 0 && tid < HD) red[t * 2 + (tid >> 6)] = s1; }
        __syncthreads();
        float dv[4];
#pragma unroll
        for (int t = 0; t < 4; ++t) { dv[t] = hv[t] - (red[t * 2] + red[t * 2 + 1]) * (1.f / HD); const float s2 = wave_sum(dv[t] * dv[t]); if ((tid & 63) == 0 && tid < HD) red[8 + t * 2 + (tid >> 6)] = s2; }
        __syncthreads();
        if (tid < HD) {
            const int v = tid; const float gn = A.ml_norm_g[l * 512 + h * HD + v];
#pragma unroll
            for (int t = 0; t < 4; ++t) { const float rstd = 1.f / sqrtf((red[8 + t * 2] + red[8 + t * 2 + 1]) * (1.f / HD) + LN_EPS);
                const float og = bf2f(QKVO[(size_t)(r0 + t) * 2048 + 1536 + h * HD + v]);
                ((bf16*)(A.ws + WS_MIX))[(size_t)(r0 + t) * D + h * HD + v] = (bf16)f2bf(dv[t] * rstd * gn * sigmoidf_(og)); }
        } else if (tid < 2 * HD) {
            const int k = tid - HD; float nn = sc[28] * A.st_n[(size_t)sidx * HD + k];
#pragma unroll
            for (int t = 0; t < 4; ++t) nn += sc[24 + t] * sq[512 + t * HD + k];
            A.out[O_NS + (size_t)sidx * HD + k] = nn;
        }
        if (tid == 0) A.out[O_MS + sidx] = sc[29];
    }
}

typedef short bf16x8c __attribute__((ext_vector_type(8)));
__device__ __forceinline__ void phase_cmp2(CArgs& A, int l0, int nl, int r_lo, int nrows, int gw, int NGW, int lane) {
    const int fr = lane & 15, fq = lane >> 4, ntile = nrows / 16;
    for (int task = gw; task < nl * 4 * ntile; task += NGW) {
        const int img = task / ntile, tr = task % ntile, l = l0 + (img >> 2), sg = img & 3, s = sg >> 1, g = sg & 1, R0 = r_lo + tr * 16;
        const bf16* hp = (const bf16*)(A.ws + WS_HID) + ((size_t)(l * 4 + sg) * NCB + R0 + fr) * 256 + 8 * fq;
        const bf16* wp = (const bf16*)(A.ws + WS_W2T) + ((size_t)(l * 2 + s) * 64 + fr) * 256 + 8 * fq;
        f32x4 acc[4];
#pragma unroll
        for (int dt = 0; dt < 4; ++dt) acc[dt] = (f32x4){0.f, 0.f, 0.f, 0.f};
#pragma unroll
        for (int ks = 0; ks < 8; ++ks) {
            const bf16x8c hf = *(const bf16x8c*)(hp + 32 * ks);
#pragma unroll
            for (int dt = 0; dt < 4; ++dt) { const bf16x8c wf = *(const bf16x8c*)(wp + (size_t)dt * 16 * 256 + 32 * ks);
                acc[dt] = s == 0 ? __builtin_amdgcn_mfma_f32_16x16x32_bf16(wf, hf, acc[dt], 0, 0, 0) : __builtin_amdgcn_mfma_f32_16x16x32_bf16(hf, wf, acc[dt], 0, 0, 0); }
        }
        if (s == 0) {
            bf16* o = (bf16*)(A.ws + WS_KC) + ((size_t)(l * 2 + g) * NCB + R0 + fr) * 64 + 4 * fq;
#pragma unroll
            for (int dt = 0; dt < 4; ++dt) { v2u w; w.x = pk2(acc[dt][0], acc[dt][1]); w.y = pk2(acc[dt][2], acc[dt][3]); *(v2u*)(o + 16 * dt) = w; }
        } else {
            bf16* o = (bf16*)(A.ws + WS_VCT) + ((size_t)(l * 2 + g) * 64 + fr) * NCB + R0 + 4 * fq;
#pragma unroll
            for (int dt = 0; dt < 4; ++dt) { v2u w; w.x = pk2(acc[dt][0], acc[dt][1]); w.y = pk2(acc[dt][2], acc[dt][3]); *(v2u*)(o + (size_t)dt * 16 * NCB) = w; }
        }
    }
}

__device__ __forceinline__ void topk_sel(float imp0, float imp1, int cur, int lane, unsigned long long& s0, unsigned long long& s1) {
    const int nforced = cur == 0 ? 1 : (cur == 1 ? 2 : 3), need = 16 - nforced, ncand = cur - 2 > 0 ? cur - 2 : 0;
    const unsigned k0 = (lane >= 1 && lane <= cur - 2) ? __builtin_bit_cast(unsigned, imp0) + 1u : 0u;
    const unsigned k1 = (lane + 64 <= cur - 2) ? __builtin_bit_cast(unsigned, imp1) + 1u : 0u;
    unsigned long long c0, c1;
    if (ncand <= need) { c0 = __ballot(k0 != 0u); c1 = __ballot(k1 != 0u); }
    else {
        unsigned T = 0u;
        for (int bit = 31; bit >= 0; --bit) { const unsigned cand = T | (1u << bit);
            const int cnt = __popcll(__ballot(k0 >= cand)) + __popcll(__ballot(k1 >= cand)); if (cnt >= need) T = cand; }
        const unsigned long long g0 = __ballot(k0 > T), g1 = __ballot(k1 > T); unsigned long long e0 = __ballot(k0 == T), e1 = __ballot(k1 == T);
        int rem = need - __popcll(g0) - __popcll(g1);
        unsigned long long t0 = 0ull, t1 = 0ull;
        while (rem > 0 && e0) { const unsigned long long lb = e0 & (~e0 + 1ull); t0 |= lb; e0 ^= lb; --rem; }
        while (rem > 0 && e1) { const unsigned long long lb = e1 & (~e1 + 1ull); t1 |= lb; e1 ^= lb; --rem; }
        c0 = g0 | t0; c1 = g1 | t1;
    }
    unsigned long long f0 = 1ull, f1 = 0ull;
    if (cur < 64) f0 |= 1ull << cur; else f1 |= 1ull << (cur - 64);
    if (cur >= 1) { if (cur - 1 < 64) f0 |= 1ull << (cur - 1); else f1 |= 1ull << (cur - 65); }
    s0 = c0 | f0; s1 = c1 | f1;
}


typedef short bf16x8 __attribute__((ext_vector_type(8)));
#define MFMA16(a, b, c) __builtin_amdgcn_mfma_f32_16x16x32_bf16((a), (b), (c), 0, 0, 0)
constexpr int TOTS = MP + DB * 2112, TOTW = MP + DB * 528, TOTWP = TOTW + 64;
constexpr size_t KS_L = (size_t)2 * TOTS * 64, KW_L = (size_t)2 * TOTWP * 64, KC_L = (size_t)2 * NCB * 64;

__device__ __forceinline__ void kv_tile64(const float* src, bf16* Kimg, size_t kgs, bf16* Vt, size_t vgs, size_t vpitch, size_t gp0, LAS bf16* scr, int lane) {
    const int cc = 4 * lane, s = cc >> 7, g = (cc >> 6) & 1, d = cc & 63;
#pragma unroll 8
    for (int sl = 0; sl < 64; ++sl) {
        const f32x4 v = *(const f32x4*)(src + (size_t)sl * 256 + cc);
        v2u w; w.x = pk2(v[0], v[1]); w.y = pk2(v[2], v[3]);
        if (s == 0) *(v2u*)(Kimg + (size_t)g * kgs + (gp0 + sl) * 64 + d) = w;
        else *(LAS v2u*)(scr + sl * 128 + (cc - 128)) = w;
    }
    LDS_WAIT();
#pragma unroll
    for (int g2 = 0; g2 < 2; ++g2) {
        const int gd = lane + 64 * g2;
        bf16* dst = Vt + (size_t)g2 * vgs + (size_t)lane * vpitch + gp0;
#pragma unroll
        for (int oc = 0; oc < 8; ++oc) {
            const LAS bf16* p = scr + (8 * oc) * 128 + gd;
            v4u o; o.x = (unsigned)p[0] | ((unsigned)p[128] << 16); o.y = (unsigned)p[256] | ((unsigned)p[384] << 16); o.z = (unsigned)p[512] | ((unsigned)p[640] << 16); o.w = (unsigned)p[768] | ((unsigned)p[896] << 16);
            *(v4u*)(dst + 8 * oc) = o;
        }
    }
    LDS_WAIT();
}

__device__ __forceinline__ void prep_cache_images(CArgs& A, LAS unsigned char* lds, int gw, int NGW, int lane, int wave) {
    LAS bf16* scr = (LAS bf16*)(lds + wave * 16384);
    bf16* KS = (bf16*)(A.ws + WS_KS); bf16* VTS = (bf16*)(A.ws + WS_VTS); bf16* KW = (bf16*)(A.ws + WS_KW); bf16* VTW = (bf16*)(A.ws + WS_VTW);
    for (int it = gw; it < DEPTH * DB * 32; it += NGW) {
        const int ti = it & 31, seq = (it >> 5) & 127, l = it >> 12;
        const int phys = A.page_table[seq * NPG + (ti >> 1)];
        const float* src = A.cache_slc + (((size_t)l * NPHYS + phys) * PAGE + (ti & 1) * 64) * 256;
        kv_tile64(src, KS + l * KS_L, (size_t)TOTS * 64, VTS + l * KS_L, (size_t)64 * TOTS, TOTS, (size_t)MP + seq * 2112 + ti * 64, scr, lane);
    }
    for (int it = gw; it < DEPTH * DB * 8; it += NGW) {
        const int ti = it & 7, ls = it >> 3, seq = ls & 127, l = ls >> 7;
        const float* src = A.cache_win + ((size_t)ls * 512 + ti * 64) * 256;
        kv_tile64(src, KW + l * KW_L, (size_t)TOTWP * 64, VTW + l * KW_L, (size_t)64 * TOTWP, TOTWP, (size_t)MP + seq * 528 + ti * 64, scr, lane);
    }
}
__device__ __forceinline__ void prep_layer_images(CArgs& A, int l, LAS unsigned char* lds, int gw, int NGW, int lane, int wave) {
    LAS bf16* scr = (LAS bf16*)(lds + wave * 16384);
    bf16* KS = (bf16*)(A.ws + WS_KS) + l * KS_L; bf16* VTS = (bf16*)(A.ws + WS_VTS) + l * KS_L; bf16* KW = (bf16*)(A.ws + WS_KW) + l * KW_L; bf16* VTW = (bf16*)(A.ws + WS_VTW) + l * KW_L;
    const float* KVR = (const float*)(A.ws + WS_KVR);
    for (int it = gw; it < 2 * (MP / 64); it += NGW) {
        const int kind = it / (MP / 64), ti = it % (MP / 64);
        const float* src = KVR + ((size_t)(1 + kind) * M + ti * 64) * 256;
        if (kind == 0) kv_tile64(src, KS, (size_t)TOTS * 64, VTS, (size_t)64 * TOTS, TOTS, (size_t)ti * 64, scr, lane);
        else           kv_tile64(src, KW, (size_t)TOTWP * 64, VTW, (size_t)64 * TOTWP, TOTWP, (size_t)ti * 64, scr, lane);
    }
    for (int it = gw; it < 2 * DB; it += NGW) {
        const int kind = it / DB, seq = it % DB;
        const float* src = KVR + ((size_t)(1 + kind) * M + MP + seq * DS) * 256;
        bf16* Kimg = kind == 0 ? KS : KW; bf16* Vt = kind == 0 ? VTS : VTW;
        const size_t tot = kind == 0 ? TOTS : TOTWP, gp0 = kind == 0 ? (size_t)MP + seq * 2112 + PAST : (size_t)MP + seq * 528 + 512;
        const int cc = 4 * lane, s = cc >> 7, g = (cc >> 6) & 1, d = cc & 63;
#pragma unroll
        for (int t = 0; t < DS; ++t) {
            const f32x4 v = *(const f32x4*)(src + (size_t)t * 256 + cc);
            if (s == 0) { v2u w; w.x = pk2(v[0], v[1]); w.y = pk2(v[2], v[3]); *(v2u*)(Kimg + (size_t)g * tot * 64 + (gp0 + t) * 64 + d) = w; }
            else {
#pragma unroll
                for (int i = 0; i < 4; ++i) Vt[(size_t)g * 64 * tot + (size_t)(d + i) * tot + gp0 + t] = (bf16)f2bf(v[i]);
            }
        }
    }
}

struct KV { bf16x8 k[8]; v4u v[8]; };
__device__ __forceinline__ void k_load(KV& f, const bf16* Kb, int fr, int fq) {
#pragma unroll
    for (int t = 0; t < 4; ++t) { f.k[2 * t] = *(const bf16x8*)(Kb + (size_t)(16 * t + fr) * 64 + 8 * fq); f.k[2 * t + 1] = *(const bf16x8*)(Kb + (size_t)(16 * t + fr) * 64 + 32 + 8 * fq); }
}
__device__ __forceinline__ void v_load(KV& f, const bf16* Vb, size_t pitch, int fr, int fq) {
#pragma unroll
    for (int h = 0; h < 2; ++h)
#pragma unroll
        for (int dt = 0; dt < 4; ++dt) { const bf16* vp = Vb + (size_t)(16 * dt + fr) * pitch + 32 * h + 4 * fq;
            const v2u a = *(const v2u*)vp, b = *(const v2u*)(vp + 16); v4u w; w.x = a.x; w.y = a.y; w.z = b.x; w.w = b.y; f.v[4 * h + dt] = w; }
}
__device__ __forceinline__ void qk_frag(const KV& f, const bf16x8 (&q)[2], f32x4 (&st)[4]) {
#pragma unroll
    for (int t = 0; t < 4; ++t) { f32x4 z = {0.f, 0.f, 0.f, 0.f}; z = MFMA16(f.k[2 * t], q[0], z); st[t] = MFMA16(f.k[2 * t + 1], q[1], z); }
}
__device__ __forceinline__ void pv_frag(const KV& f, const f32x4 (&st)[4], f32x4 (&o)[4]) {
#pragma unroll
    for (int h = 0; h < 2; ++h) {
        v4u pw; pw.x = pk2(st[2 * h][0], st[2 * h][1]); pw.y = pk2(st[2 * h][2], st[2 * h][3]); pw.z = pk2(st[2 * h + 1][0], st[2 * h + 1][1]); pw.w = pk2(st[2 * h + 1][2], st[2 * h + 1][3]);
        const bf16x8 pf = __builtin_bit_cast(bf16x8, pw);
#pragma unroll
        for (int dt = 0; dt < 4; ++dt) o[dt] = MFMA16(__builtin_bit_cast(bf16x8, f.v[4 * h + dt]), pf, o[dt]);
    }
}
__device__ __forceinline__ float xfq_max(float v) { v = fmaxf(v, __shfl_xor(v, 16)); return fmaxf(v, __shfl_xor(v, 32)); }
__device__ __forceinline__ float xfq_sum(float v) { v += __shfl_xor(v, 16); return v + __shfl_xor(v, 32); }
__device__ __forceinline__ float quad_sum(float v) { v += __shfl_xor(v, 1); return v + __shfl_xor(v, 2); }

__device__ __forceinline__ void softmax_pv(const KV& f, f32x4 (&st)[4], f32x4 (&o)[4], float& m, float& ls) {
    float bm = -INFINITY;
#pragma unroll
    for (int t = 0; t < 4; ++t) bm = fmaxf(bm, fmaxf(fmaxf(st[t][0], st[t][1]), fmaxf(st[t][2], st[t][3])));
    bm = xfq_max(bm);
    const float mn = fmaxf(m, bm), sc = __builtin_amdgcn_exp2f(m - mn);
    m = mn; ls *= sc;
#pragma unroll
    for (int dt = 0; dt < 4; ++dt) o[dt] = o[dt] * sc;
#pragma unroll
    for (int t = 0; t < 4; ++t)
#pragma unroll
        for (int i = 0; i < 4; ++i) { const float p = __builtin_amdgcn_exp2f(st[t][i] - mn); st[t][i] = p; ls += p; }
    pv_frag(f, st, o);
}
template <class Br>
__device__ __forceinline__ void run_branch(Br& br, const bf16x8 (&q)[2], int fr, int fq, f32x4 (&o)[4], float& m, float& ls) {
    int j;
    if (!br.first(j)) return;
    KV cur; k_load(cur, br.kp(j), fr, fq); v_load(cur, br.vp(j), br.pitch, fr, fq);
    for (;;) {
        int jn = 0; const bool hn = br.next(jn);
        KV nxt;
        if (hn) { k_load(nxt, br.kp(jn), fr, fq); v_load(nxt, br.vp(jn), br.pitch, fr, fq); }
        f32x4 st[4]; qk_frag(cur, q, st);
        br.mask(st, j);
        softmax_pv(cur, st, o, m, ls);
        if (!hn) break;
        cur = nxt; j = jn;
    }
}
struct BrSel {
    const bf16* K; const bf16* V; size_t pitch; unsigned long long u0, u1, my0, my1; int cur, qpos, fq; const LAS float* bt; float farb;
    __device__ __forceinline__ bool pop(int& j) { if (u0) { j = __builtin_ctzll(u0); u0 &= u0 - 1ull; return true; } if (u1) { j = 64 + __builtin_ctzll(u1); u1 &= u1 - 1ull; return true; } return false; }
    __device__ __forceinline__ bool first(int& j) { return pop(j); }
    __device__ __forceinline__ bool next(int& j) { return pop(j); }
    __device__ __forceinline__ const bf16* kp(int j) const { return K + (size_t)j * 64 * 64; }
    __device__ __forceinline__ const bf16* vp(int j) const { return V + (size_t)j * 64; }
    __device__ __forceinline__ void mask(f32x4 (&st)[4], int j) const {
        const bool mine = j < 64 ? ((my0 >> j) & 1ull) != 0ull : ((my1 >> (j - 64)) & 1ull) != 0ull;
        if (j >= cur - 2) {
#pragma unroll
            for (int t = 0; t < 4; ++t)
#pragma unroll
                for (int i = 0; i < 4; ++i) { const int dist = qpos - (64 * j + 16 * t + 4 * fq + i); st[t][i] = st[t][i] + bt[(!mine || dist < 0) ? 129 : (dist > 128 ? 128 : dist)]; }
        } else {
#pragma unroll
            for (int t = 0; t < 4; ++t)
#pragma unroll
                for (int i = 0; i < 4; ++i) st[t][i] = mine ? st[t][i] + farb : -INFINITY;
        }
    }
};
struct BrWin {
    const bf16* K; const bf16* V; size_t pitch; int jb, cur, qpos, fq; const LAS float* bt;
    __device__ __forceinline__ bool first(int& j) { j = jb; return jb <= cur; }
    __device__ __forceinline__ bool next(int& j) { ++jb; j = jb; return jb <= cur; }
    __device__ __forceinline__ const bf16* kp(int j) const { return K + (long)j * 64 * 64; }
    __device__ __forceinline__ const bf16* vp(int j) const { return V + (long)j * 64; }
    __device__ __forceinline__ void mask(f32x4 (&st)[4], int j) const {
#pragma unroll
        for (int t = 0; t < 4; ++t)
#pragma unroll
            for (int i = 0; i < 4; ++i) { const int dist = qpos - (64 * j + 16 * t + 4 * fq + i); st[t][i] = st[t][i] + bt[(unsigned)dist >= 512u ? 129 : (dist > 128 ? 128 : dist)]; }
    }
};

__device__ __forceinline__ void nsa_tile(CArgs& A, int l, bool smp, int bs, int g, int tq, LAS float* wl, const LAS float* BT, int lane) {
    asm volatile("" : "+v"(lane));
    const int fr = lane & 15, fq = lane >> 4, tl = fr >> 2, rr = fr & 3;
    const int qpos0 = smp ? PAST : 4 * tq, row0 = smp ? MP + bs * DS : bs * SEQ + qpos0;
    const int qpos = qpos0 + tl, cur = qpos0 >> 6, h = g * 4 + rr;
    const size_t sbase = smp ? (size_t)MP + bs * 2112 : (size_t)bs * SEQ;
    const long wbase = smp ? (long)MP + bs * 528 - (PAST - 512) : (long)bs * SEQ;
    const size_t cbase = smp ? (size_t)1024 + bs * 128 : (size_t)bs * 512;
    const bf16* KS = (const bf16*)(A.ws + WS_KS) + l * KS_L + (size_t)g * TOTS * 64; const bf16* VTS = (const bf16*)(A.ws + WS_VTS) + l * KS_L + (size_t)g * 64 * TOTS;
    const bf16* KW = (const bf16*)(A.ws + WS_KW) + l * KW_L + (size_t)g * TOTWP * 64; const bf16* VTW = (const bf16*)(A.ws + WS_VTW) + l * KW_L + (size_t)g * 64 * TOTWP;
    const bf16* KC = (const bf16*)(A.ws + WS_KC) + l * KC_L + (size_t)g * NCB * 64 + cbase * 64; const bf16* VCT = (const bf16*)(A.ws + WS_VCT) + l * KC_L + (size_t)g * 64 * NCB + cbase;
    const LAS float* bt = BT + h * 132;
    const float farb = bt[128];
    bf16x8 q[2];
    {   const bf16* qp = (const bf16*)(A.ws + WS_NQ) + (size_t)(row0 + tl) * 512 + g * 256 + rr * 64 + 8 * fq;
        q[0] = *(const bf16x8*)qp; q[1] = *(const bf16x8*)(qp + 32); }
    const float* gt = (const float*)(A.ws + WS_GATE) + (size_t)(row0 + tl) * 32 + 8 + h * 3;
    const float gc = sigmoidf_(gt[0]), gs = sigmoidf_(gt[1]), gwn = sigmoidf_(gt[2]);
    f32x4 out[4];
#pragma unroll
    for (int dt = 0; dt < 4; ++dt) out[dt] = (f32x4){0.f, 0.f, 0.f, 0.f};
    LAS float* impA = wl;
    LAS float* impB = wl + 544;
    for (int i = lane; i < 1088; i += 64) wl[i] = 0.f;
    LDS_WAIT();

    {
        const int ncv_max = qpos0 + 3 >= 31 ? ((qpos0 + 3 - 31) >> 4) + 1 : 0, nb64 = (ncv_max + 63) >> 6;
        float m = -1.0e30f, ls = 0.f;
        {
            for (int ib = 0; ib < nb64; ++ib) {
                KV cur; k_load(cur, KC + (size_t)ib * 64 * 64, fr, fq);
                f32x4 st[4]; qk_frag(cur, q, st);
                float bm = -INFINITY;
#pragma unroll
                for (int t = 0; t < 4; ++t)
#pragma unroll
                    for (int i = 0; i < 4; ++i) { const int n = 64 * ib + 16 * t + 4 * fq + i; const int dist = qpos - 16 * n - 31;
                        const float s = st[t][i] + bt[dist < 0 ? 129 : (dist > 128 ? 128 : dist)]; st[t][i] = s; bm = fmaxf(bm, s); }
                bm = xfq_max(bm);
                const float mn = fmaxf(m, bm); ls *= __builtin_amdgcn_exp2f(m - mn); m = mn;
#pragma unroll
                for (int t = 0; t < 4; ++t)
#pragma unroll
                    for (int i = 0; i < 4; ++i) ls += __builtin_amdgcn_exp2f(st[t][i] - mn);
            }
        }
        ls = xfq_sum(ls);
        const float inv = ls > 0.f ? 1.f / ls : 0.f;
        f32x4 o[4];
#pragma unroll
        for (int dt = 0; dt < 4; ++dt) o[dt] = (f32x4){0.f, 0.f, 0.f, 0.f};
        {
            for (int ib = 0; ib < nb64; ++ib) {
                KV cur; k_load(cur, KC + (size_t)ib * 64 * 64, fr, fq); v_load(cur, VCT + ib * 64, NCB, fr, fq);
                f32x4 st[4]; qk_frag(cur, q, st);
#pragma unroll
                for (int t = 0; t < 4; ++t) {
#pragma unroll
                    for (int i = 0; i < 4; ++i) { const int n = 64 * ib + 16 * t + 4 * fq + i; const int dist = qpos - 16 * n - 31;
                        st[t][i] = __builtin_amdgcn_exp2f(st[t][i] + bt[dist < 0 ? 129 : (dist > 128 ? 128 : dist)] - m) * inv; }
                    const float s4 = quad_sum((st[t][0] + st[t][1]) + (st[t][2] + st[t][3])), s3 = quad_sum(st[t][3]);
                    const int j0 = 16 * ib + 4 * t + fq;
                    if (rr == 0) { impA[tl * 136 + j0] = s4; impB[tl * 136 + j0 + 1] = s3; }
                }
                pv_frag(cur, st, o);
            }
        }
#pragma unroll
        for (int dt = 0; dt < 4; ++dt) out[dt] = out[dt] + o[dt] * gc;
    }
    LDS_WAIT();
    unsigned long long s0[4], s1[4];
#pragma unroll
    for (int t = 0; t < 4; ++t) topk_sel(impA[t * 136 + lane] + impB[t * 136 + lane], impA[t * 136 + 64 + lane] + impB[t * 136 + 64 + lane], cur, lane, s0[t], s1[t]);
    {
        float m = -1.0e30f, ls = 0.f; f32x4 o[4];
#pragma unroll
        for (int dt = 0; dt < 4; ++dt) o[dt] = (f32x4){0.f, 0.f, 0.f, 0.f};
        BrSel br{KS + sbase * 64, VTS + sbase, (size_t)TOTS, (s0[0] | s0[1]) | (s0[2] | s0[3]), (s1[0] | s1[1]) | (s1[2] | s1[3]),
                 tl == 0 ? s0[0] : (tl == 1 ? s0[1] : (tl == 2 ? s0[2] : s0[3])), tl == 0 ? s1[0] : (tl == 1 ? s1[1] : (tl == 2 ? s1[2] : s1[3])), cur, qpos, fq, bt, farb};
        run_branch(br, q, fr, fq, o, m, ls);
        ls = xfq_sum(ls);
        const float w = ls > 0.f ? gs / ls : 0.f;
#pragma unroll
        for (int dt = 0; dt < 4; ++dt) out[dt] = out[dt] + o[dt] * w;
    }
    {
        float m = -1.0e30f, ls = 0.f; f32x4 o[4];
#pragma unroll
        for (int dt = 0; dt < 4; ++dt) o[dt] = (f32x4){0.f, 0.f, 0.f, 0.f};
        const int lo_blk = smp ? (PAST - 512) >> 6 : 0; int jb = (qpos0 - 511) >> 6; if (jb < lo_blk) jb = lo_blk;
        BrWin br{KW + wbase * 64, VTW + wbase, (size_t)TOTWP, jb, cur, qpos, fq, bt};
        run_branch(br, q, fr, fq, o, m, ls);
        ls = xfq_sum(ls);
        const float w = ls > 0.f ? gwn / ls : 0.f;
#pragma unroll
        for (int dt = 0; dt < 4; ++dt) out[dt] = out[dt] + o[dt] * w;
    }
    bf16* mp = (bf16*)(A.ws + WS_MIX) + (size_t)(row0 + tl) * D + 512 + h * 64 + 4 * fq;
#pragma unroll
    for (int dt = 0; dt < 4; ++dt) { v2u w; w.x = pk2(out[dt][0], out[dt][1]); w.y = pk2(out[dt][2], out[dt][3]); *(v2u*)(mp + 16 * dt) = w; }
}
__device__ __forceinline__ void phase_nsa(CArgs& A, int l, LAS float* wl, const LAS float* BT, int lane, int wave) {
    const int G = gridDim.x, bx = blockIdx.x;
    const bool xmap = (G & 7) == 0;
    const int x = bx & 7, nw = (G >> 3) * NWAVES, ww = (bx >> 3) * NWAVES + wave;
    const int gwv = bx * NWAVES + wave, ngw = G * NWAVES;
    for (int it = 0;; ++it) {
        bool smp; int bs, g, tq;
        if (xmap) {
            const int np = ww < 512 ? 2 * ((512 - ww + nw - 1) / nw) : 0;
            if (it < np) { const int i = ww + nw * (it >> 1), tq2 = (it & 1) ? 1023 - i : i; smp = false; bs = x >> 2; g = (x >> 1) & 1; tq = 2 * tq2 + (x & 1); }
            else { const int t = ww * 8 + x + 8 * nw * (it - np); if (t >= 2 * DB) break; smp = true; bs = t >> 1; g = t & 1; tq = 0; }
        } else {
            const int t = gwv + ngw * it; if (t >= 4 * 2048 + 2 * DB) break;
            if (t < 4 * 2048) { smp = false; bs = t >> 12; g = (t >> 11) & 1; tq = t & 2047; } else { smp = true; bs = (t - 4 * 2048) >> 1; g = t & 1; tq = 0; }
        }
        nsa_tile(A, l, smp, bs, g, tq, wl, BT, lane);
    }
}

__device__ __forceinline__ void phase_m2x(CArgs& A, int l, LAS unsigned char* lds, int tid) {
    LAS float* buf = (LAS float*)lds;
    LAS float* wl = (LAS float*)(lds + 1024);
    LAS float* red = (LAS float*)(lds + 2048);
    LAS bf16* kt = (LAS bf16*)(lds + 8192);
    LAS bf16* vt = (LAS bf16*)(lds + 8192 + 34816);
    const bf16* QKVO = (const bf16*)(A.ws + WS_QKVO);
    const int lane = tid & 63, wave = tid >> 6, fr = lane & 15, fq = lane >> 4;
    for (int unit = blockIdx.x; unit < NUNIT; unit += gridDim.x) {
        const int b = unit >> 7, h = (unit >> 5) & 3, c = unit & 31, r0 = b * SEQ + c * LCH;
        float ig = 0.f, lf = 0.f;
        if (tid < 256) ml_gates(A, l, r0 + tid, h, ig, lf);
        const float F = scan_sum256(lf, buf, tid);
        __syncthreads();
        if (tid == 255) buf[16] = F;
        __syncthreads();
        const float Fend = buf[16];
        const float gl = tid < 256 ? Fend - F + ig : -3.0e38f;
        const float mw = wave_max(gl);
        if (lane == 0) buf[20 + wave] = mw;
        __syncthreads();
        const float mloc = fmaxf(fmaxf(buf[20], buf[21]), fmaxf(buf[22], buf[23]));
        if (tid < 256) wl[tid] = __expf(gl - mloc);
        if (tid == 0) { float* ch = (float*)(A.ws + WS_CHS) + unit * 4; ch[0] = Fend; ch[1] = mloc; }
        f32x4 acc[8];
#pragma unroll
        for (int kt_ = 0; kt_ < 8; ++kt_) acc[kt_] = (f32x4){0.f, 0.f, 0.f, 0.f};
        float dnp = 0.f;
        for (int half = 0; half < 2; ++half) {
            __syncthreads();
            for (int i = tid; i < 4096; i += NTHR) { const int which = i >> 11, oc = (i >> 7) & 15, s = i & 127;
                const v4u x = *(const v4u*)(QKVO + (size_t)(r0 + 128 * half + s) * 2048 + (which ? 1024 : 512) + h * HD + 8 * oc);
                LAS bf16* dst = (which ? vt : kt) + (8 * oc) * 136 + s;
                dst[0] = (bf16)x.x; dst[136] = (bf16)(x.x >> 16); dst[272] = (bf16)x.y; dst[408] = (bf16)(x.y >> 16); dst[544] = (bf16)x.z; dst[680] = (bf16)(x.z >> 16); dst[816] = (bf16)x.w; dst[952] = (bf16)(x.w >> 16); }
            __syncthreads();
#pragma unroll
            for (int ks = 0; ks < 4; ++ks) {
                const int s0 = 32 * ks + 8 * fq;
                const v4u xv = *(const LAS v4u*)(vt + (16 * wave + fr) * 136 + s0);
                const f32x4 w0 = *(const LAS f32x4*)(wl + 128 * half + s0), w1 = *(const LAS f32x4*)(wl + 128 * half + s0 + 4);
                v4u av; av.x = pk2(bflo(xv.x) * w0[0], bfhi(xv.x) * w0[1]); av.y = pk2(bflo(xv.y) * w0[2], bfhi(xv.y) * w0[3]); av.z = pk2(bflo(xv.z) * w1[0], bfhi(xv.z) * w1[1]); av.w = pk2(bflo(xv.w) * w1[2], bfhi(xv.w) * w1[3]);
                const bf16x8 af = __builtin_bit_cast(bf16x8, av);
#pragma unroll
                for (int kt_ = 0; kt_ < 8; ++kt_) { const bf16x8 bfr = *(const LAS bf16x8*)(kt + (16 * kt_ + fr) * 136 + s0); acc[kt_] = MFMA16(af, bfr, acc[kt_]); }
            }
            {   const int k = tid & 127, q = tid >> 7;
#pragma unroll
                for (int e = 0; e < 4; ++e) { const v4u x = *(const LAS v4u*)(kt + k * 136 + 32 * q + 8 * e); const LAS float* w = wl + 128 * half + 32 * q + 8 * e;
                    dnp += bflo(x.x) * w[0] + bfhi(x.x) * w[1] + bflo(x.y) * w[2] + bfhi(x.y) * w[3] + bflo(x.z) * w[4] + bfhi(x.z) * w[5] + bflo(x.w) * w[6] + bfhi(x.w) * w[7]; } }
        }
        float* dct = (float*)(A.ws + WS_DCT) + ((size_t)unit * HD + 16 * wave + 4 * fq) * HD + fr;
#pragma unroll
        for (int kt_ = 0; kt_ < 8; ++kt_)
#pragma unroll
            for (int i = 0; i < 4; ++i) dct[(size_t)i * HD + 16 * kt_] = acc[kt_][i];
        red[(tid >> 7) * 128 + (tid & 127)] = dnp;
        __syncthreads();
        if (tid < HD) ((float*)(A.ws + WS_DN))[unit * HD + tid] = (red[tid] + red[128 + tid]) + (red[256 + tid] + red[384 + tid]);
        __syncthreads();
    }
}

__device__ __forceinline__ void phase_m4x(CArgs& A, int l, LAS unsigned char* lds, int tid) {
    LAS float* buf = (LAS float*)lds;
    LAS float* sa = (LAS float*)(lds + 1024);
    LAS float* smx = sa + 256;
    LAS float* sdec = smx + 256;
    LAS float* sem = sdec + 256;
    LAS bf16* vt = (LAS bf16*)(lds + 8192);
    const bf16* QKVO = (const bf16*)(A.ws + WS_QKVO);
    const int lane = tid & 63, wave = tid >> 6, fr = lane & 15, fq = lane >> 4;
    for (int unit = blockIdx.x; unit < NUNIT; unit += gridDim.x) {
        const int b = unit >> 7, h = (unit >> 5) & 3, c = unit & 31, r0 = b * SEQ + c * LCH;
        float ig = 0.f, lf = 0.f;
        if (tid < 256) ml_gates(A, l, r0 + tid, h, ig, lf);
        const float F = scan_sum256(lf, buf, tid);
        const float a = tid < 256 ? ig - F : -3.0e38f;
        const float cm = scan_max256(a, buf, tid);
        const float m0 = ((const float*)(A.ws + WS_CHS))[unit * 4 + 2];
        if (tid < 256) { const float mx = fmaxf(m0, cm); sa[tid] = a; smx[tid] = mx; sdec[tid] = __expf(m0 - mx); sem[tid] = __expf(-(F + mx)); }
        for (int i = tid; i < 4096; i += NTHR) { const int oc = i >> 8, s = i & 255;
            const v4u x = *(const v4u*)(QKVO + (size_t)(r0 + s) * 2048 + 1024 + h * HD + 8 * oc);
            LAS bf16* dst = vt + (8 * oc) * 264 + s;
            dst[0] = (bf16)x.x; dst[264] = (bf16)(x.x >> 16); dst[528] = (bf16)x.y; dst[792] = (bf16)(x.y >> 16); dst[1056] = (bf16)x.z; dst[1320] = (bf16)(x.z >> 16); dst[1584] = (bf16)x.w; dst[1848] = (bf16)(x.w >> 16); }
        __syncthreads();
        const bf16* ctp = (const bf16*)(A.ws + WS_CTP) + (size_t)unit * HD * HD;
        const float* npv = (const float*)(A.ws + WS_NPV) + unit * HD;
        for (int pass = 0; pass < 2; ++pass) {
            const int sub = pass == 0 ? wave : 15 - wave, t0 = 16 * sub, t = t0 + fr;
            const float mxt = smx[t], dect = sdec[t], emt = sem[t];
            bf16x8 qf[4];
#pragma unroll
            for (int kk = 0; kk < 4; ++kk) qf[kk] = *(const bf16x8*)(QKVO + (size_t)(r0 + t) * 2048 + h * HD + 32 * kk + 8 * fq);
            f32x4 ah[8], ac[8];
#pragma unroll
            for (int v = 0; v < 8; ++v) { ah[v] = (f32x4){0.f, 0.f, 0.f, 0.f}; ac[v] = (f32x4){0.f, 0.f, 0.f, 0.f}; }
            float den = 0.f;
            const int nblk = (t0 + 47) >> 5;
            for (int ib = 0; ib < nblk; ++ib) {
                const int s0 = 32 * ib;
                f32x4 st[2];
#pragma unroll
                for (int j = 0; j < 2; ++j) {
                    f32x4 z = {0.f, 0.f, 0.f, 0.f};
                    const bf16* kp = QKVO + (size_t)(r0 + s0 + 16 * j + fr) * 2048 + 512 + h * HD + 8 * fq;
#pragma unroll
                    for (int kk = 0; kk < 4; ++kk) z = MFMA16(*(const bf16x8*)(kp + 32 * kk), qf[kk], z);
                    const f32x4 a4 = *(const LAS f32x4*)(sa + s0 + 16 * j + 4 * fq);
#pragma unroll
                    for (int i = 0; i < 4; ++i) { const float w = (s0 + 16 * j + 4 * fq + i <= t) ? z[i] * __expf(a4[i] - mxt) : 0.f; z[i] = w; den += w; }
                    st[j] = z;
                }
                v4u pw; pw.x = pk2(st[0][0], st[0][1]); pw.y = pk2(st[0][2], st[0][3]); pw.z = pk2(st[1][0], st[1][1]); pw.w = pk2(st[1][2], st[1][3]);
                const bf16x8 pf = __builtin_bit_cast(bf16x8, pw);
#pragma unroll
                for (int v = 0; v < 8; ++v) { const LAS bf16* vp = vt + (16 * v + fr) * 264 + s0 + 4 * fq;
                    const v2u x = *(const LAS v2u*)vp, y = *(const LAS v2u*)(vp + 16);
                    v4u vw; vw.x = x.x; vw.y = x.y; vw.z = y.x; vw.w = y.y;
                    ah[v] = MFMA16(__builtin_bit_cast(bf16x8, vw), pf, ah[v]); }
            }
            float qn = 0.f;
#pragma unroll
            for (int kk = 0; kk < 4; ++kk) {
                const v4u qx = __builtin_bit_cast(v4u, qf[kk]); const f32x4 n0 = *(const f32x4*)(npv + 32 * kk + 8 * fq), n1 = *(const f32x4*)(npv + 32 * kk + 8 * fq + 4);
                qn += bflo(qx.x) * n0[0] + bfhi(qx.x) * n0[1] + bflo(qx.y) * n0[2] + bfhi(qx.y) * n0[3] + bflo(qx.z) * n1[0] + bfhi(qx.z) * n1[1] + bflo(qx.w) * n1[2] + bfhi(qx.w) * n1[3];
#pragma unroll
                for (int v = 0; v < 8; ++v) ac[v] = MFMA16(*(const bf16x8*)(ctp + (size_t)(16 * v + fr) * HD + 32 * kk + 8 * fq), qf[kk], ac[v]);
            }
            const float dent = xfq_sum(den) + dect * xfq_sum(qn);
            const float rden = 1.f / fmaxf(fabsf(dent), emt);
            float s1 = 0.f;
#pragma unroll
            for (int v = 0; v < 8; ++v) { ah[v] = (ah[v] + ac[v] * dect) * rden; s1 += (ah[v][0] + ah[v][1]) + (ah[v][2] + ah[v][3]); }
            const float mu = xfq_sum(s1) * (1.f / HD);
            float s2 = 0.f;
#pragma unroll
            for (int v = 0; v < 8; ++v) { ah[v] = ah[v] - mu; s2 += (ah[v][0] * ah[v][0] + ah[v][1] * ah[v][1]) + (ah[v][2] * ah[v][2] + ah[v][3] * ah[v][3]); }
            const float rstd = 1.f / sqrtf(xfq_sum(s2) * (1.f / HD) + LN_EPS);
            const bf16* op = QKVO + (size_t)(r0 + t) * 2048 + 1536 + h * HD + 4 * fq;
            bf16* mp = (bf16*)(A.ws + WS_MIX) + (size_t)(r0 + t) * D + h * HD + 4 * fq;
            const float* gp = A.ml_norm_g + l * 512 + h * HD + 4 * fq;
#pragma unroll
            for (int v = 0; v < 8; ++v) { const v2u og = *(const v2u*)(op + 16 * v); const f32x4 gn = *(const f32x4*)(gp + 16 * v);
                v2u w; w.x = pk2(ah[v][0] * rstd * gn[0] * sigmoidf_(bflo(og.x)), ah[v][1] * rstd * gn[1] * sigmoidf_(bfhi(og.x)));
                w.y = pk2(ah[v][2] * rstd * gn[2] * sigmoidf_(bflo(og.y)), ah[v][3] * rstd * gn[3] * sigmoidf_(bfhi(og.y)));
                *(v2u*)(mp + 16 * v) = w; }
        }
        __syncthreads();
    }
}

constexpr int SKP = 72;
constexpr int NG_KB = 0, NG_IMP = 2 * 4 * 64 * SKP * 2, NG_BT = NG_IMP + NWAVES * 1088 * 4, NG_MSK = NG_BT + 8 * 132 * 4, NG_TASK = NG_MSK + NWAVES * 16, NG_JL = NG_TASK + 16, NG_END = NG_JL + 136 * 4;
static_assert(NG_END <= RING_BYTES, "NSA LDS map");
constexpr int CW_NSAQ = 8192;

__device__ __forceinline__ v4u stage_issue(const bf16* src, unsigned pitch, int tid) { const unsigned off = (unsigned)(tid >> 3) * pitch + (unsigned)(tid & 7) * 8u; return *(const v4u*)(src + off); }
__device__ __forceinline__ void stage_commit(LAS bf16* buf, const v4u& r, int tid) { *(LAS v4u*)(buf + (tid >> 3) * SKP + (tid & 7) * 8) = r; }
__device__ __forceinline__ void qk_lds(const LAS bf16* kb, const bf16x8 (&q)[2], int fr, int fq, f32x4 (&st)[4]) {
#pragma unroll
    for (int t = 0; t < 4; ++t) { const LAS bf16* p = kb + (16 * t + fr) * SKP + 8 * fq;
        f32x4 z = {0.f, 0.f, 0.f, 0.f}; z = MFMA16(*(const LAS bf16x8*)p, q[0], z); st[t] = MFMA16(*(const LAS bf16x8*)(p + 32), q[1], z); }
}
__device__ __forceinline__ void pv_lds(const LAS bf16* vb, int fr, int fq, const f32x4 (&st)[4], f32x4 (&o)[4]) {
#pragma unroll
    for (int h = 0; h < 2; ++h) {
        v4u pw; pw.x = pk2(st[2 * h][0], st[2 * h][1]); pw.y = pk2(st[2 * h][2], st[2 * h][3]); pw.z = pk2(st[2 * h + 1][0], st[2 * h + 1][1]); pw.w = pk2(st[2 * h + 1][2], st[2 * h + 1][3]);
        const bf16x8 pf = __builtin_bit_cast(bf16x8, pw);
#pragma unroll
        for (int dt = 0; dt < 4; ++dt) { const LAS bf16* p = vb + (16 * dt + fr) * SKP + 32 * h + 4 * fq;
            const v2u a = *(const LAS v2u*)p, b = *(const LAS v2u*)(p + 16); v4u w; w.x = a.x; w.y = a.y; w.z = b.x; w.w = b.y;
            o[dt] = MFMA16(__builtin_bit_cast(bf16x8, w), pf, o[dt]); }
    }
}
__device__ __forceinline__ void softmax_pv_lds(const LAS bf16* vb, int fr, int fq, f32x4 (&st)[4], float c, f32x4 (&o)[4], float& m, float& ls) {
    float bm = fmaxf(fmaxf(st[0][0], st[0][1]), fmaxf(st[0][2], st[0][3]));
#pragma unroll
    for (int t = 1; t < 4; ++t) bm = fmaxf(bm, fmaxf(fmaxf(st[t][0], st[t][1]), fmaxf(st[t][2], st[t][3])));
    bm = xfq_max(bm + c);
    if (__any(bm > m)) {
        const float mn = fmaxf(m, bm), sc = __builtin_amdgcn_exp2f(m - mn);
        m = mn; ls *= sc;
#pragma unroll
        for (int dt = 0; dt < 4; ++dt) o[dt] = o[dt] * sc;
    }
    const float d = c - m;
#pragma unroll
    for (int t = 0; t < 4; ++t)
#pragma unroll
        for (int i = 0; i < 4; ++i) { const float p = __builtin_amdgcn_exp2f(st[t][i] + d); st[t][i] = p; ls += p; }
    pv_lds(vb, fr, fq, st, o);
}

template <bool HASK, bool HASV, class Addr, class Body>
__device__ __forceinline__ void staged_sweep2(int n, const Addr& ad, Body& body, LAS bf16* sbuf, int tid) {
    if (n <= 0) return;
    constexpr int BLK = 64 * SKP, SET = 4 * BLK;
    {   v4u k0, k1, v0, v1;
        if (HASK) { k0 = ad.k(0, tid); if (1 < n) k1 = ad.k(1, tid); }
        if (HASV) { v0 = ad.v(0, tid); if (1 < n) v1 = ad.v(1, tid); }
        if (HASK) { stage_commit(sbuf, k0, tid); if (1 < n) stage_commit(sbuf + BLK, k1, tid); }
        if (HASV) { stage_commit(sbuf + 2 * BLK, v0, tid); if (1 < n) stage_commit(sbuf + 3 * BLK, v1, tid); } }
    __syncthreads();
    const int nstep = (n + 1) >> 1;
    for (int s = 0; s < nstep; ++s) {
        const int i0 = 2 * s, i2 = i0 + 2, i3 = i0 + 3;
        v4u k0, k1, v0, v1;
        if (i2 < n) { if (HASK) k0 = ad.k(i2, tid); if (HASV) v0 = ad.v(i2, tid); }
        if (i3 < n) { if (HASK) k1 = ad.k(i3, tid); if (HASV) v1 = ad.v(i3, tid); }
        LAS bf16* cur = sbuf + (s & 1) * SET; LAS bf16* nxt = sbuf + ((s & 1) ^ 1) * SET;
        body(i0, cur, cur + 2 * BLK);
        if (i0 + 1 < n) body(i0 + 1, cur + BLK, cur + 3 * BLK);
        if (i2 < n) { if (HASK) stage_commit(nxt, k0, tid); if (HASV) stage_commit(nxt + 2 * BLK, v0, tid); }
        if (i3 < n) { if (HASK) stage_commit(nxt + BLK, k1, tid); if (HASV) stage_commit(nxt + 3 * BLK, v1, tid); }
        __syncthreads();
    }
}
struct AdLin {
    const bf16* K; const bf16* V; unsigned vpitch;
    __device__ __forceinline__ v4u k(int i, int tid) const { return stage_issue(K + (size_t)i * 64 * 64, 64, tid); }
    __device__ __forceinline__ v4u v(int i, int tid) const { return stage_issue(V + (size_t)i * 64, vpitch, tid); }
};
struct AdList {
    const bf16* K; const bf16* V; unsigned vpitch; const LAS int* jl;
    __device__ __forceinline__ v4u k(int i, int tid) const { const int j = __builtin_amdgcn_readfirstlane(jl[i]); return stage_issue(K + (size_t)j * 64 * 64, 64, tid); }
    __device__ __forceinline__ v4u v(int i, int tid) const { const int j = __builtin_amdgcn_readfirstlane(jl[i]); return stage_issue(V + (size_t)j * 64, vpitch, tid); }
};
struct TileCtx { int fr, fq, qposA, qposB, qpos0, cur; const LAS float* bt; float farb; };
struct KF { bf16x8 k[8]; };
struct VF { v4u v[8]; };
__device__ __forceinline__ void kf_load(KF& f, const LAS bf16* kb, int fr, int fq) {
#pragma unroll
    for (int t = 0; t < 4; ++t) { const LAS bf16* p = kb + (16 * t + fr) * SKP + 8 * fq; f.k[2 * t] = *(const LAS bf16x8*)p; f.k[2 * t + 1] = *(const LAS bf16x8*)(p + 32); }
}
__device__ __forceinline__ void vf_load(VF& f, const LAS bf16* vb, int fr, int fq) {
#pragma unroll
    for (int h = 0; h < 2; ++h)
#pragma unroll
        for (int dt = 0; dt < 4; ++dt) { const LAS bf16* p = vb + (16 * dt + fr) * SKP + 32 * h + 4 * fq;
            const v2u a = *(const LAS v2u*)p, b = *(const LAS v2u*)(p + 16); v4u w; w.x = a.x; w.y = a.y; w.z = b.x; w.w = b.y; f.v[4 * h + dt] = w; }
}
__device__ __forceinline__ void qk2(const KF& f, const bf16x8 (&qa)[2], const bf16x8 (&qb)[2], f32x4 (&sa)[4], f32x4 (&sb)[4]) {
#pragma unroll
    for (int t = 0; t < 4; ++t) { const f32x4 z = {0.f, 0.f, 0.f, 0.f};
        sa[t] = MFMA16(f.k[2 * t + 1], qa[1], MFMA16(f.k[2 * t], qa[0], z)); sb[t] = MFMA16(f.k[2 * t + 1], qb[1], MFMA16(f.k[2 * t], qb[0], z)); }
}
__device__ __forceinline__ void pv2(const VF& f, const f32x4 (&sa)[4], const f32x4 (&sb)[4], f32x4 (&oa)[4], f32x4 (&ob)[4]) {
#pragma unroll
    for (int h = 0; h < 2; ++h) {
        v4u pa, pb;
        pa.x = pk2(sa[2 * h][0], sa[2 * h][1]); pa.y = pk2(sa[2 * h][2], sa[2 * h][3]); pa.z = pk2(sa[2 * h + 1][0], sa[2 * h + 1][1]); pa.w = pk2(sa[2 * h + 1][2], sa[2 * h + 1][3]);
        pb.x = pk2(sb[2 * h][0], sb[2 * h][1]); pb.y = pk2(sb[2 * h][2], sb[2 * h][3]); pb.z = pk2(sb[2 * h + 1][0], sb[2 * h + 1][1]); pb.w = pk2(sb[2 * h + 1][2], sb[2 * h + 1][3]);
        const bf16x8 fa = __builtin_bit_cast(bf16x8, pa), fb = __builtin_bit_cast(bf16x8, pb);
#pragma unroll
        for (int dt = 0; dt < 4; ++dt) { const bf16x8 vv = __builtin_bit_cast(bf16x8, f.v[4 * h + dt]); oa[dt] = MFMA16(vv, fa, oa[dt]); ob[dt] = MFMA16(vv, fb, ob[dt]); }
    }
}
__device__ __forceinline__ float max16(const f32x4 (&st)[4]) {
    float bm = fmaxf(fmaxf(st[0][0], st[0][1]), fmaxf(st[0][2], st[0][3]));
#pragma unroll
    for (int t = 1; t < 4; ++t) bm = fmaxf(bm, fmaxf(fmaxf(st[t][0], st[t][1]), fmaxf(st[t][2], st[t][3])));
    return bm;
}
__device__ __forceinline__ void softmax_pv2(const LAS bf16* vb, int fr, int fq, f32x4 (&sa)[4], f32x4 (&sb)[4], float ca, float cb, f32x4 (&oa)[4], f32x4 (&ob)[4], float (&m)[2], float (&ls)[2]) {
    float ba = max16(sa) + ca, bb = max16(sb) + cb;
    ba = fmaxf(ba, __shfl_xor(ba, 16)); bb = fmaxf(bb, __shfl_xor(bb, 16)); ba = fmaxf(ba, __shfl_xor(ba, 32)); bb = fmaxf(bb, __shfl_xor(bb, 32));
    const float ma = fmaxf(m[0], ba), mb = fmaxf(m[1], bb), xa = __builtin_amdgcn_exp2f(m[0] - ma), xb = __builtin_amdgcn_exp2f(m[1] - mb);
    m[0] = ma; m[1] = mb; ls[0] *= xa; ls[1] *= xb;
#pragma unroll
    for (int dt = 0; dt < 4; ++dt) { oa[dt] = oa[dt] * xa; ob[dt] = ob[dt] * xb; }
    const float da = ca - ma, db = cb - mb;
#pragma unroll
    for (int t = 0; t < 4; ++t)
#pragma unroll
        for (int i = 0; i < 4; ++i) { const float pa = __builtin_amdgcn_exp2f(sa[t][i] + da), pb = __builtin_amdgcn_exp2f(sb[t][i] + db); sa[t][i] = pa; sb[t][i] = pb; ls[0] += pa; ls[1] += pb; }
    VF vf; vf_load(vf, vb, fr, fq);
    pv2(vf, sa, sb, oa, ob);
}
struct BodyCmpStat2 {
    const bf16x8 (&qa)[2]; const bf16x8 (&qb)[2]; const TileCtx& c; float (&ml)[2]; float (&lsl)[2];
    __device__ __forceinline__ void operator()(int ib, const LAS bf16* kb, const LAS bf16*) {
        KF kf; kf_load(kf, kb, c.fr, c.fq);
        f32x4 sa[4], sb[4]; qk2(kf, qa, qb, sa, sb);
        if (c.qpos0 - 16 * (64 * ib + 63) - 31 >= 128) {
#pragma unroll
            for (int t = 0; t < 4; ++t) { sa[t] = sa[t] + c.farb; sb[t] = sb[t] + c.farb; }
        } else {
#pragma unroll
            for (int t = 0; t < 4; ++t)
#pragma unroll
                for (int i = 0; i < 4; ++i) { const int n = 64 * ib + 16 * t + 4 * c.fq + i; const int da = c.qposA - 16 * n - 31, db = c.qposB - 16 * n - 31;
                    sa[t][i] += c.bt[da < 0 ? 129 : (da > 128 ? 128 : da)]; sb[t][i] += c.bt[db < 0 ? 129 : (db > 128 ? 128 : db)]; }
        }
        const float ma = fmaxf(ml[0], max16(sa)), mb = fmaxf(ml[1], max16(sb));
        lsl[0] *= __builtin_amdgcn_exp2f(ml[0] - ma); lsl[1] *= __builtin_amdgcn_exp2f(ml[1] - mb); ml[0] = ma; ml[1] = mb;
#pragma unroll
        for (int t = 0; t < 4; ++t)
#pragma unroll
            for (int i = 0; i < 4; ++i) { lsl[0] += __builtin_amdgcn_exp2f(sa[t][i] - ma); lsl[1] += __builtin_amdgcn_exp2f(sb[t][i] - mb); }
    }
};
struct BodyCmpProb2 {
    const bf16x8 (&qa)[2]; const bf16x8 (&qb)[2]; const TileCtx& c; f32x4 (&oa)[4]; f32x4 (&ob)[4]; float m0, m1, inv0, inv1; LAS float* imp; int tl, rr;
    __device__ __forceinline__ void operator()(int ib, const LAS bf16* kb, const LAS bf16* vb) {
        KF kf; kf_load(kf, kb, c.fr, c.fq);
        f32x4 sa[4], sb[4]; qk2(kf, qa, qb, sa, sb);
        if (c.qpos0 - 16 * (64 * ib + 63) - 31 >= 128) {
            const float da = c.farb - m0, db = c.farb - m1;
#pragma unroll
            for (int t = 0; t < 4; ++t)
#pragma unroll
                for (int i = 0; i < 4; ++i) { sa[t][i] = __builtin_amdgcn_exp2f(sa[t][i] + da) * inv0; sb[t][i] = __builtin_amdgcn_exp2f(sb[t][i] + db) * inv1; }
        } else {
#pragma unroll
            for (int t = 0; t < 4; ++t)
#pragma unroll
                for (int i = 0; i < 4; ++i) { const int n = 64 * ib + 16 * t + 4 * c.fq + i; const int da = c.qposA - 16 * n - 31, db = c.qposB - 16 * n - 31;
                    sa[t][i] = __builtin_amdgcn_exp2f(sa[t][i] + c.bt[da < 0 ? 129 : (da > 128 ? 128 : da)] - m0) * inv0;
                    sb[t][i] = __builtin_amdgcn_exp2f(sb[t][i] + c.bt[db < 0 ? 129 : (db > 128 ? 128 : db)] - m1) * inv1; }
        }
#pragma unroll
        for (int t = 0; t < 4; ++t) {
            const float a4 = quad_sum((sa[t][0] + sa[t][1]) + (sa[t][2] + sa[t][3])), a3 = quad_sum(sa[t][3]), b4 = quad_sum((sb[t][0] + sb[t][1]) + (sb[t][2] + sb[t][3])), b3 = quad_sum(sb[t][3]);
            const int j0 = 16 * ib + 4 * t + c.fq;
            if (rr == 0) { LAS float* ip = imp + tl * 136 + j0;
                __hip_atomic_fetch_add(ip, a4, __ATOMIC_RELAXED, __HIP_MEMORY_SCOPE_WORKGROUP); __hip_atomic_fetch_add(ip + 1, a3, __ATOMIC_RELAXED, __HIP_MEMORY_SCOPE_WORKGROUP);
                __hip_atomic_fetch_add(ip + 4 * 136, b4, __ATOMIC_RELAXED, __HIP_MEMORY_SCOPE_WORKGROUP); __hip_atomic_fetch_add(ip + 4 * 136 + 1, b3, __ATOMIC_RELAXED, __HIP_MEMORY_SCOPE_WORKGROUP); }
        }
        VF vf; vf_load(vf, vb, c.fr, c.fq);
        pv2(vf, sa, sb, oa, ob);
    }
};
struct BodySel2 {
    const bf16x8 (&qa)[2]; const bf16x8 (&qb)[2]; const TileCtx& c; f32x4 (&oa)[4]; f32x4 (&ob)[4]; float (&m)[2]; float (&ls)[2]; const LAS int* jl;
    unsigned long long wu0, wu1, my0a, my1a, my0b, my1b;
    __device__ __forceinline__ void operator()(int i, const LAS bf16* kb, const LAS bf16* vb) {
        const int j = __builtin_amdgcn_readfirstlane(jl[i]);
        const bool wave_has = j < 64 ? ((wu0 >> j) & 1ull) != 0ull : ((wu1 >> (j - 64)) & 1ull) != 0ull;
        if (!wave_has) return;
        const bool minea = j < 64 ? ((my0a >> j) & 1ull) != 0ull : ((my1a >> (j - 64)) & 1ull) != 0ull, mineb = j < 64 ? ((my0b >> j) & 1ull) != 0ull : ((my1b >> (j - 64)) & 1ull) != 0ull;
        KF kf; kf_load(kf, kb, c.fr, c.fq);
        f32x4 sa[4], sb[4]; qk2(kf, qa, qb, sa, sb);
        float ca = minea ? c.farb : -INFINITY, cb = mineb ? c.farb : -INFINITY;
        if (j >= c.cur - 2) {
            ca = minea ? 0.f : -INFINITY; cb = mineb ? 0.f : -INFINITY;
#pragma unroll
            for (int t = 0; t < 4; ++t)
#pragma unroll
                for (int e = 0; e < 4; ++e) { const int key = 64 * j + 16 * t + 4 * c.fq + e; const int da = c.qposA - key, db = c.qposB - key;
                    sa[t][e] += c.bt[da < 0 ? 129 : (da > 128 ? 128 : da)]; sb[t][e] += c.bt[db < 0 ? 129 : (db > 128 ? 128 : db)]; }
        }
        softmax_pv2(vb, c.fr, c.fq, sa, sb, ca, cb, oa, ob, m, ls);
    }
};
struct BodyWin2 {
    const bf16x8 (&qa)[2]; const bf16x8 (&qb)[2]; const TileCtx& c; f32x4 (&oa)[4]; f32x4 (&ob)[4]; float (&m)[2]; float (&ls)[2]; int j0;
    __device__ __forceinline__ void operator()(int i, const LAS bf16* kb, const LAS bf16* vb) {
        const int j = j0 + i;
        if (c.qpos0 + 7 - 64 * j < 0 || c.qpos0 - (64 * j + 63) >= 512) return;
        KF kf; kf_load(kf, kb, c.fr, c.fq);
        f32x4 sa[4], sb[4]; qk2(kf, qa, qb, sa, sb);
        float ca = c.farb, cb = c.farb;
        const bool interior = (c.qpos0 + 7 - 64 * j < 512) && (c.qpos0 - (64 * j + 63) >= 128);
        if (!interior) {
            ca = 0.f; cb = 0.f;
#pragma unroll
            for (int t = 0; t < 4; ++t)
#pragma unroll
                for (int e = 0; e < 4; ++e) { const int key = 64 * j + 16 * t + 4 * c.fq + e; const int da = c.qposA - key, db = c.qposB - key;
                    sa[t][e] += c.bt[(unsigned)da >= 512u ? 129 : (da > 128 ? 128 : da)]; sb[t][e] += c.bt[(unsigned)db >= 512u ? 129 : (db > 128 ? 128 : db)]; }
        }
        softmax_pv2(vb, c.fr, c.fq, sa, sb, ca, cb, oa, ob, m, ls);
    }
};

__device__ __forceinline__ void nsa_group(CArgs& A, int l, int b, int g, int tg, LAS unsigned char* lds, int tid) {
    asm volatile("" : "+v"(tid));
    const int lane = tid & 63, wave = tid >> 6, fr = lane & 15, fq = lane >> 4, tl = fr >> 2, rr = fr & 3;
    LAS bf16* sbuf = (LAS bf16*)(lds + NG_KB);
    LAS float* imp = (LAS float*)(lds + NG_IMP) + wave * 1088; const LAS float* BT = (const LAS float*)(lds + NG_BT);
    LAS unsigned long long* msk = (LAS unsigned long long*)(lds + NG_MSK);
    LAS int* jl = (LAS int*)(lds + NG_JL);
    const int qpos0 = 64 * tg + 8 * wave, cur = tg, row0 = b * SEQ + qpos0, h = g * 4 + rr;
    const LAS float* bt = BT + h * 132;
    const TileCtx cx{fr, fq, qpos0 + tl, qpos0 + 4 + tl, qpos0, cur, bt, bt[128]};
    bf16x8 qa[2], qb[2];
    {   const bf16* qp = (const bf16*)(A.ws + WS_NQ) + (size_t)(row0 + tl) * 512 + g * 256 + rr * 64 + 8 * fq;
        qa[0] = *(const bf16x8*)qp; qa[1] = *(const bf16x8*)(qp + 32); qb[0] = *(const bf16x8*)(qp + 4 * 512); qb[1] = *(const bf16x8*)(qp + 4 * 512 + 32); }
    f32x4 outa[4], outb[4];
    for (int i = lane; i < 1088; i += 64) imp[i] = 0.f;

    {
        const int nb64 = (4 * tg + 3 + 63) >> 6;
        const AdLin ad{(const bf16*)(A.ws + WS_KC) + l * KC_L + (size_t)g * NCB * 64 + (size_t)b * 512 * 64, (const bf16*)(A.ws + WS_VCT) + l * KC_L + (size_t)g * 64 * NCB + (size_t)b * 512, (unsigned)NCB};
        float ml[2] = {-1.0e30f, -1.0e30f}, lsl[2] = {0.f, 0.f};
        { BodyCmpStat2 bd{qa, qb, cx, ml, lsl}; staged_sweep2<true, false>(nb64, ad, bd, sbuf, tid); }
        const float m0 = xfq_max(ml[0]), m1 = xfq_max(ml[1]);
        const float l0 = xfq_sum(lsl[0] * __builtin_amdgcn_exp2f(ml[0] - m0)), l1 = xfq_sum(lsl[1] * __builtin_amdgcn_exp2f(ml[1] - m1));
        f32x4 oa[4], ob[4];
#pragma unroll
        for (int dt = 0; dt < 4; ++dt) { oa[dt] = (f32x4){0.f, 0.f, 0.f, 0.f}; ob[dt] = (f32x4){0.f, 0.f, 0.f, 0.f}; }
        { BodyCmpProb2 bd{qa, qb, cx, oa, ob, m0, m1, l0 > 0.f ? 1.f / l0 : 0.f, l1 > 0.f ? 1.f / l1 : 0.f, imp, tl, rr}; staged_sweep2<true, true>(nb64, ad, bd, sbuf, tid); }
        const float* gt = (const float*)(A.ws + WS_GATE) + (size_t)(row0 + tl) * 32 + 8 + h * 3;
        const float ga = sigmoidf_(gt[0]), gb = sigmoidf_(gt[4 * 32]);
#pragma unroll
        for (int dt = 0; dt < 4; ++dt) { outa[dt] = oa[dt] * ga; outb[dt] = ob[dt] * gb; }
    }
    unsigned long long s0[8], s1[8];
#pragma unroll
    for (int t = 0; t < 8; ++t) topk_sel(imp[t * 136 + lane], imp[t * 136 + 64 + lane], cur, lane, s0[t], s1[t]);
    const unsigned long long wu0a = (s0[0] | s0[1]) | (s0[2] | s0[3]), wu1a = (s1[0] | s1[1]) | (s1[2] | s1[3]), wu0b = (s0[4] | s0[5]) | (s0[6] | s0[7]), wu1b = (s1[4] | s1[5]) | (s1[6] | s1[7]);
    const unsigned long long my0a = tl == 0 ? s0[0] : (tl == 1 ? s0[1] : (tl == 2 ? s0[2] : s0[3])), my1a = tl == 0 ? s1[0] : (tl == 1 ? s1[1] : (tl == 2 ? s1[2] : s1[3]));
    const unsigned long long my0b = tl == 0 ? s0[4] : (tl == 1 ? s0[5] : (tl == 2 ? s0[6] : s0[7])), my1b = tl == 0 ? s1[4] : (tl == 1 ? s1[5] : (tl == 2 ? s1[6] : s1[7]));
    if (lane == 0) { msk[2 * wave] = wu0a | wu0b; msk[2 * wave + 1] = wu1a | wu1b; }
    __syncthreads();
    unsigned long long gu0 = 0ull, gu1 = 0ull;
#pragma unroll
    for (int w = 0; w < NWAVES; ++w) { gu0 |= msk[2 * w]; gu1 |= msk[2 * w + 1]; }
    gu0 = __builtin_amdgcn_readfirstlane((unsigned)gu0) | ((unsigned long long)__builtin_amdgcn_readfirstlane((unsigned)(gu0 >> 32)) << 32);
    gu1 = __builtin_amdgcn_readfirstlane((unsigned)gu1) | ((unsigned long long)__builtin_amdgcn_readfirstlane((unsigned)(gu1 >> 32)) << 32);
    const int nsel0 = __popcll(gu0), nsel = nsel0 + __popcll(gu1);
    if (wave == 0) {
        const unsigned long long below = (1ull << lane) - 1ull;
        if ((gu0 >> lane) & 1ull) jl[__popcll(gu0 & below)] = lane;
        if ((gu1 >> lane) & 1ull) jl[nsel0 + __popcll(gu1 & below)] = 64 + lane;
    }
    __syncthreads();
    const float* gt = (const float*)(A.ws + WS_GATE) + (size_t)(row0 + tl) * 32 + 8 + h * 3;
    {
        float m[2] = {-1.0e30f, -1.0e30f}, ls[2] = {0.f, 0.f}; f32x4 oa[4], ob[4];
#pragma unroll
        for (int dt = 0; dt < 4; ++dt) { oa[dt] = (f32x4){0.f, 0.f, 0.f, 0.f}; ob[dt] = (f32x4){0.f, 0.f, 0.f, 0.f}; }
        const AdList ad{(const bf16*)(A.ws + WS_KS) + l * KS_L + (size_t)g * TOTS * 64 + (size_t)b * SEQ * 64, (const bf16*)(A.ws + WS_VTS) + l * KS_L + (size_t)g * 64 * TOTS + (size_t)b * SEQ, (unsigned)TOTS, jl};
        { BodySel2 bd{qa, qb, cx, oa, ob, m, ls, jl, wu0a | wu0b, wu1a | wu1b, my0a, my1a, my0b, my1b}; staged_sweep2<true, true>(nsel, ad, bd, sbuf, tid); }
        const float la = xfq_sum(ls[0]), lb = xfq_sum(ls[1]);
        const float wa = la > 0.f ? sigmoidf_(gt[1]) / la : 0.f, wb = lb > 0.f ? sigmoidf_(gt[4 * 32 + 1]) / lb : 0.f;
#pragma unroll
        for (int dt = 0; dt < 4; ++dt) { outa[dt] = outa[dt] + oa[dt] * wa; outb[dt] = outb[dt] + ob[dt] * wb; }
    }
    {
        float m[2] = {-1.0e30f, -1.0e30f}, ls[2] = {0.f, 0.f}; f32x4 oa[4], ob[4];
#pragma unroll
        for (int dt = 0; dt < 4; ++dt) { oa[dt] = (f32x4){0.f, 0.f, 0.f, 0.f}; ob[dt] = (f32x4){0.f, 0.f, 0.f, 0.f}; }
        int j0 = (64 * tg - 511) >> 6; if (j0 < 0) j0 = 0;
        const AdLin ad{(const bf16*)(A.ws + WS_KW) + l * KW_L + (size_t)g * TOTWP * 64 + ((size_t)b * SEQ + (size_t)j0 * 64) * 64, (const bf16*)(A.ws + WS_VTW) + l * KW_L + (size_t)g * 64 * TOTWP + (size_t)b * SEQ + (size_t)j0 * 64, (unsigned)TOTWP};
        { BodyWin2 bd{qa, qb, cx, oa, ob, m, ls, j0}; staged_sweep2<true, true>(cur - j0 + 1, ad, bd, sbuf, tid); }
        const float la = xfq_sum(ls[0]), lb = xfq_sum(ls[1]);
        const float wa = la > 0.f ? sigmoidf_(gt[2]) / la : 0.f, wb = lb > 0.f ? sigmoidf_(gt[4 * 32 + 2]) / lb : 0.f;
#pragma unroll
        for (int dt = 0; dt < 4; ++dt) { outa[dt] = outa[dt] + oa[dt] * wa; outb[dt] = outb[dt] + ob[dt] * wb; }
    }
    bf16* mp = (bf16*)(A.ws + WS_MIX) + (size_t)(row0 + tl) * D + 512 + h * 64 + 4 * fq;
#pragma unroll
    for (int dt = 0; dt < 4; ++dt) { v2u w; w.x = pk2(outa[dt][0], outa[dt][1]); w.y = pk2(outa[dt][2], outa[dt][3]); *(v2u*)(mp + 16 * dt) = w;
        v2u w2; w2.x = pk2(outb[dt][0], outb[dt][1]); w2.y = pk2(outb[dt][2], outb[dt][3]); *(v2u*)(mp + 4 * D + 16 * dt) = w2; }
}

__device__ __forceinline__ void phase_nsa2(CArgs& A, int l, int rep, LAS unsigned char* lds, int tid) {
    const int lane = tid & 63, wave = tid >> 6;
    LAS float* btl = (LAS float*)(lds + NG_BT);
    LAS int* tw = (LAS int*)(lds + NG_TASK);
    for (int i = tid; i < 8 * 132; i += NTHR) btl[i] = ((const float*)(A.ws + WS_BT))[i];
    unsigned* qh = (unsigned*)(A.ws + WS_CTL) + CW_NSAQ + (l * 2 + rep) * 5 * 64;
    const int own = (blockIdx.x & 7) >> 1;
    for (int qi = 0; qi < 5; ++qi) {
        const int qsel = qi == 0 ? 4 : (qi == 1 ? own : ((own + qi - 1) & 3));
        const int qlen = qsel == 4 ? 2 * DB / NWAVES : 128;
        for (;;) {
            __syncthreads();
            if (tid == 0) tw[0] = (int)__hip_atomic_fetch_add(qh + qsel * 64, 1u, __ATOMIC_RELAXED, __HIP_MEMORY_SCOPE_AGENT);
            __syncthreads();
            const int t = tw[0];
            if (t >= qlen) break;
            if (qsel < 4) nsa_group(A, l, qsel >> 1, qsel & 1, 127 - t, lds, tid);
            else { const int tt = t * NWAVES + wave; nsa_tile(A, l, true, tt >> 1, tt & 1, 0, (LAS float*)(lds + NG_IMP) + wave * 1088, btl, lane); }
        }
    }
}

constexpr int PH_PER_LAYER = 9, PH_L0 = 3, N_PHASES = PH_L0 + DEPTH * PH_PER_LAYER;
#ifndef REP_MASK
#define REP_MASK 0
#endif
__device__ __forceinline__ int rep_count(int b) { int n = (((REP_MASK) >> b) & 1) + 1; asm volatile("" : "+s"(n)); return n; }
#if REP_MASK
#define REPS(b) _Pragma("unroll 1") for (int rep_ = 0, nrep_ = rep_count(b); rep_ < nrep_; ++rep_)
#else
#define REPS(b) for (int rep_ = 0; rep_ < 1; ++rep_)
#endif
#ifndef MK_PER_PHASE
#define MK_PER_PHASE 0
#endif

__device__ __forceinline__ int fresh_tid() { int t = threadIdx.x; asm volatile("" : "+v"(t)); return t; }
__device__ __forceinline__ CArgs* kargs() { unsigned long long p = (unsigned long long)__builtin_amdgcn_kernarg_segment_ptr(); asm volatile("" : "+s"(p)); return (CArgs*)p; }
#define A (*kargs())
#define IN(k) (lo <= (k) && (k) < hi)
#define SEAM(k) do { if (IN(k) && IN((k) + 1)) xcd_barrier(bar); } while (0)
template <int l>
__device__ __forceinline__ void layer_phases(LAS unsigned char* lds, const XcdBarrier& bar, int G, int NGW, int lo, int hi) {
    unsigned char* ws = A.ws;
    float* const ADA = (float*)(ws + WS_ADA);
    float* const X = (float*)(ws + WS_X);
    float* const Z = (float*)(ws + WS_Z);
    bf16* const U = (bf16*)(ws + WS_U);
        const int pb_ = PH_L0 + l * PH_PER_LAYER;
        const float* adal = ADA + (size_t)l * NCOND * 6144;
        const float* xa = l == 0 ? A.x_prompt : X; const float* xb = l == 0 ? A.x_sample : X + (size_t)MP * D;
        if (IN(pb_ + 0)) {
            const int tid = fresh_tid(), lane = tid & 63, wave = __builtin_amdgcn_readfirstlane(tid >> 6), gw = blockIdx.x * NWAVES + wave; (void)lane; (void)gw;
            {
                pg8::Gemm g{U, (const bf16*)(ws + WS_WIN) + (size_t)l * NINP * D, D, D, D};
                pg8::StaticOrder S; S.init(M, NINP, G, (int)blockIdx.x);
                EpiInProj E{(bf16*)(ws + WS_QKVO), (bf16*)(ws + WS_NQ), (float*)(ws + WS_GATE), (float*)(ws + WS_KVR), (bf16*)(ws + WS_XC) + (size_t)l * 4 * XCP * 64, A.out, l};
                REPS(8) pg8::gemm_phase<EpiInProj, pg8::StaticOrder, true, true>(lds, g, S, E);
            }
            if (l == 0) {
                __syncthreads();
                pg8::Gemm g{(const bf16*)(ws + WS_XC), (const bf16*)(ws + WS_W1), 2048, 1024, 2048};
                CmpOrder S{G, (int)blockIdx.x, 0, DEPTH, 4, 64};
                EpiCmpHid E{(bf16*)(ws + WS_HID), (const float*)(ws + WS_B1)};
                REPS(14) pg8::gemm_phase<EpiCmpHid, CmpOrder, true, true>(lds, g, S, E);
            }
        }
        SEAM(pb_ + 0);
        if (IN(pb_ + 1)) {
            const int tid = fresh_tid(), lane = tid & 63, wave = __builtin_amdgcn_readfirstlane(tid >> 6), gw = blockIdx.x * NWAVES + wave; (void)lane; (void)gw;
            {
                SgCmpHid E{(bf16*)(ws + WS_HID) + (size_t)l * 4 * NCB * 256, (const float*)(ws + WS_B1) + l * 2 * 256};
                REPS(12) small_gemm(((const bf16*)(ws + WS_XC)) + (size_t)l * 4 * XCP * 64, (size_t)XCP * 64, 1024, ((const bf16*)(ws + WS_W1)) + (size_t)l * 2 * 256 * 2048, (size_t)256 * 2048, 2048, 2048, 4, 1024, 256, E, lds, tid);
            }
            REPS(1) { phase_m2x(A, l, lds, tid);
            __syncthreads();
            prep_layer_images(A, l, lds, gw, NGW, lane, wave); __syncthreads(); }
            if (l == 0) phase_cmp2(A, 0, DEPTH, 1024, NCB - 1024, gw, NGW, lane);
        }
        SEAM(pb_ + 1);
        if (IN(pb_ + 2)) {
            const int tid = fresh_tid(), lane = tid & 63, wave = __builtin_amdgcn_readfirstlane(tid >> 6), gw = blockIdx.x * NWAVES + wave; (void)lane; (void)gw;
            REPS(2) phase_m3(A, l, tid);
            phase_cmp2(A, l, 1, 0, 1024, gw, NGW, lane);
        }
        SEAM(pb_ + 2);
        if (IN(pb_ + 3)) {
            const int tid = fresh_tid(), lane = tid & 63, wave = __builtin_amdgcn_readfirstlane(tid >> 6), gw = blockIdx.x * NWAVES + wave; (void)lane; (void)gw;
            REPS(3) { phase_m4x(A, l, lds, tid);
            __syncthreads(); }
            REPS(4) { phase_mls(A, l, lds, tid);
            __syncthreads(); }
            REPS(5) phase_nsa2(A, l, rep_, lds, tid);
        }
        SEAM(pb_ + 3);
        if (IN(pb_ + 4)) {
            const int tid = fresh_tid(), lane = tid & 63, wave = __builtin_amdgcn_readfirstlane(tid >> 6), gw = blockIdx.x * NWAVES + wave; (void)lane; (void)gw;
            pg8::Gemm g{(const bf16*)(ws + WS_MIX), (const bf16*)(ws + WS_WOUT) + (size_t)l * D * D, D, D, D};
            pg8::StaticOrder S; S.init(MP, D, G, (int)blockIdx.x);
            EpiResid E{xa, xb, adal + 2048, Z};
            REPS(9) pg8::gemm_phase<EpiResid, pg8::StaticOrder, true, true>(lds, g, S, E);
            REPS(13) { SgResid E2{xb, adal + 2048, Z}; small_gemm(((const bf16*)(ws + WS_MIX)) + (size_t)MP * D, 0, D, (const bf16*)(ws + WS_WOUT) + (size_t)l * D * D, 0, D, D, 1, MS, D, E2, lds, tid); }
        }
        SEAM(pb_ + 4);
        if (IN(pb_ + 5)) {
            const int tid = fresh_tid(), lane = tid & 63, wave = __builtin_amdgcn_readfirstlane(tid >> 6), gw = blockIdx.x * NWAVES + wave; (void)lane; (void)gw;
            REPS(6) for (int r = gw; r < M; r += NGW) {
                const float* ad = adal + (size_t)cond_of_row(r) * 6144;
                ln_row(Z + (size_t)r * D, A.ln_g + (size_t)(l * 2 + 0) * D, A.ln_b + (size_t)(l * 2 + 0) * D, X + (size_t)r * D, ad + 3072, ad + 4096, U + (size_t)r * D, lane);
            }
        }
        SEAM(pb_ + 5);
        if (IN(pb_ + 6)) {
            const int tid = fresh_tid(), lane = tid & 63, wave = __builtin_amdgcn_readfirstlane(tid >> 6), gw = blockIdx.x * NWAVES + wave; (void)lane; (void)gw;
            pg8::Gemm g{U, (const bf16*)(ws + WS_WUP) + (size_t)l * FF * D, D, D, D};
            pg8::StaticOrder S; S.init(MP, FF, G, (int)blockIdx.x);
            EpiRelu2 E{(bf16*)(ws + WS_H)};
            REPS(10) pg8::gemm_phase<EpiRelu2, pg8::StaticOrder, true, true>(lds, g, S, E);
            REPS(13) { SgRelu2 E2{(bf16*)(ws + WS_H)}; small_gemm(U + (size_t)MP * D, 0, D, (const bf16*)(ws + WS_WUP) + (size_t)l * FF * D, 0, D, D, 1, MS, FF, E2, lds, tid); }
        }
        SEAM(pb_ + 6);
        if (IN(pb_ + 7)) {
            const int tid = fresh_tid(), lane = tid & 63, wave = __builtin_amdgcn_readfirstlane(tid >> 6), gw = blockIdx.x * NWAVES + wave; (void)lane; (void)gw;
            pg8::Gemm g{(const bf16*)(ws + WS_H), (const bf16*)(ws + WS_WDN) + (size_t)l * D * FF, FF, FF, FF};
            pg8::StaticOrder S; S.init(MP, D, G, (int)blockIdx.x);
            EpiResid E{X, X + (size_t)MP * D, adal + 5120, Z};
            REPS(11) pg8::gemm_phase<EpiResid, pg8::StaticOrder, true, true>(lds, g, S, E);
            REPS(13) { SgResid E2{X + (size_t)MP * D, adal + 5120, Z}; small_gemm(((const bf16*)(ws + WS_H)) + (size_t)MP * FF, 0, FF, (const bf16*)(ws + WS_WDN) + (size_t)l * D * FF, 0, FF, FF, 1, MS, D, E2, lds, tid); }
        }
        SEAM(pb_ + 7);
        if (IN(pb_ + 8)) {
            const int tid = fresh_tid(), lane = tid & 63, wave = __builtin_amdgcn_readfirstlane(tid >> 6), gw = blockIdx.x * NWAVES + wave; (void)lane; (void)gw;
            const bool last = l == DEPTH - 1;
            REPS(6) for (int r = gw; r < M; r += NGW) {
                const float* ad = adal + (size_t)NCOND * 6144 + (size_t)cond_of_row(r) * 6144;
                float* xo = last ? (r < MP ? A.out + O_YP + (size_t)r * D : A.out + O_YS + (size_t)(r - MP) * D) : X + (size_t)r * D;
                ln_row(Z + (size_t)r * D, A.ln_g + (size_t)(l * 2 + 1) * D, A.ln_b + (size_t)(l * 2 + 1) * D, xo, ad, ad + 1024, last ? (bf16*)nullptr : U + (size_t)r * D, lane);
            }
        }
        SEAM(pb_ + 8);
    }
__global__ void __launch_bounds__(NTHR, 2) fwd_kernel(Args A_unused) {
    extern __shared__ __attribute__((aligned(16))) unsigned char lds_raw[];
    LAS unsigned char* lds = (LAS unsigned char*)lds_raw;
    const int G = gridDim.x, NGW = G * NWAVES;
    unsigned char* ws = A.ws;
    for (int u = threadIdx.x; u < (LDS_BYTES - LDSCTL_OFF) / 4; u += NTHR) ((LAS unsigned*)(lds + LDSCTL_OFF))[u] = 0u;
    __syncthreads();
    XcdBarrier bar; bar.bar = (unsigned*)(ws + WS_CTL) + CW_BAR; bar.x = 0; bar.st = nullptr;
    if (!MK_PER_PHASE) bar = xcd_barrier_post((unsigned*)(ws + WS_CTL) + CW_BAR, (volatile LAS unsigned*)(lds + MISC_OFF) + 8);
    const int lo = A.ph_lo, hi = A.ph_hi;

    float* const ADA = (float*)(ws + WS_ADA);
    float* const X = (float*)(ws + WS_X);
    float* const Z = (float*)(ws + WS_Z);
    bf16* const U = (bf16*)(ws + WS_U);

    if (IN(0)) { const int tid = fresh_tid(), lane = tid & 63, wave = __builtin_amdgcn_readfirstlane(tid >> 6), gw = blockIdx.x * NWAVES + wave;
        REPS(7) { phase_ada(A, lds, tid); } __syncthreads();
        REPS(0) { phase_p0a(A, lds, gw, NGW, lane, wave); prep_cache_images(A, lds, gw, NGW, lane, wave); } }
    SEAM(0);
    if (IN(2)) {
        const int tid = fresh_tid(), lane = tid & 63, wave = __builtin_amdgcn_readfirstlane(tid >> 6), gw = blockIdx.x * NWAVES + wave;
        b1_reduce(A, tid);
        for (int r = gw; r < M; r += NGW) {
            const float* ad = ADA + (size_t)cond_of_row(r) * 6144;
            mod_row(r < MP ? A.x_prompt + (size_t)r * D : A.x_sample + (size_t)(r - MP) * D, ad, ad + 1024, U + (size_t)r * D, lane);
        }
    }
    SEAM(2);

    layer_phases<0>(lds, bar, G, NGW, lo, hi);
    layer_phases<1>(lds, bar, G, NGW, lo, hi);
    static_assert(DEPTH == 2, "two layers");
#undef IN
#undef SEAM
#undef A
}

extern "C" void kernel_launch(void* const* d_in, const int* in_sizes, int n_in, void* d_out, int out_size, void* d_ws, size_t ws_size, hipStream_t stream) {
    static int grid = 0;
    if (grid == 0) {
        if (n_in != 25 || (size_t)out_size != O_END || ws_size < WS_END) { fprintf(stderr, "kernel_launch: unexpected shapes: n_in %d out %d (want %zu) ws %zu (want >= %zu)\n", n_in, out_size, (size_t)O_END, ws_size, (size_t)WS_END); grid = -1; return; }
        int dev = 0, cus = 0, per_cu = 0;
        if (hipGetDevice(&dev) != hipSuccess || hipDeviceGetAttribute(&cus, hipDeviceAttributeMultiprocessorCount, dev) != hipSuccess) { grid = -1; return; }
        if (hipFuncSetAttribute((const void*)fwd_kernel, hipFuncAttributeMaxDynamicSharedMemorySize, LDS_BYTES) != hipSuccess) { fprintf(stderr, "kernel_launch: hipFuncSetAttribute failed\n"); grid = -1; return; }
        if (hipOccupancyMaxActiveBlocksPerMultiprocessor(&per_cu, (const void*)fwd_kernel, NTHR, LDS_BYTES) != hipSuccess || per_cu < 1) fprintf(stderr, "kernel_launch: occupancy query reports %d blocks per CU\n", per_cu);
        (void)hipGetLastError();
        grid = cus;
    }
    if (grid < 0) return;
    (void)hipMemsetAsync((char*)d_ws + WS_CTL, 0, CTL_ZERO_BYTES, stream);
    Args a{};
    a.x_prompt = (const float*)d_in[0]; a.x_sample = (const float*)d_in[1]; a.cache_cmp = (const float*)d_in[2]; a.cache_slc = (const float*)d_in[3]; a.cache_win = (const float*)d_in[4];
    a.st_C = (const float*)d_in[5]; a.st_n = (const float*)d_in[6]; a.st_m = (const float*)d_in[7]; a.page_table = (const int*)d_in[8]; a.c_prompt = (const float*)d_in[9]; a.c_sample = (const float*)d_in[10];
    a.w_ada = (const float*)d_in[11]; a.b_ada = (const float*)d_in[12]; a.w_in = (const float*)d_in[13]; a.b_gate = (const float*)d_in[14]; a.ml_norm_g = (const float*)d_in[15]; a.cmp_pe = (const float*)d_in[16];
    a.cmp_w1 = (const float*)d_in[17]; a.cmp_w2 = (const float*)d_in[18]; a.rel_bias = (const float*)d_in[19]; a.w_out = (const float*)d_in[20]; a.ln_g = (const float*)d_in[21]; a.ln_b = (const float*)d_in[22];
    a.w_up = (const float*)d_in[23]; a.w_down = (const float*)d_in[24];
    a.out = (float*)d_out; a.ws = (unsigned char*)d_ws;
#if MK_PER_PHASE
    for (int ph = 0; ph < N_PHASES; ++ph) { a.ph_lo = ph; a.ph_hi = ph + 1; hipLaunchKernelGGL(fwd_kernel, dim3(grid), dim3(NTHR), LDS_BYTES, stream, a); }
#else
    a.ph_lo = 0; a.ph_hi = N_PHASES;
    hipLaunchKernelGGL(fwd_kernel, dim3(grid), dim3(NTHR), LDS_BYTES, stream, a);
#endif
    const hipError_t le = hipPeekAtLastError();
    if (le != hipSuccess) fprintf(stderr, "kernel_launch: launch failed: %s\n", hipGetErrorName(le));
}
```

Before: 3.386 ms.

## Single-query path in selected-block attention, finer KV tiles, thread-id rematerialisation

Selected-block attention now tracks per-query block usage for the two query rows separately. When only one of the two needs a block, it runs a single-query QK and softmax-PV path and skips the wasted second MFMA stream. Prompt KV image building uses 16-row tiles instead of 64-row tiles to spread work over more waves. Thread ids are rebuilt from a scalar wave index plus mbcnt and passed into the GEMM, likely to cut VGPR pressure. Several copy loops also get larger unroll factors. The extra branch in the selection body may cost some divergence and code size.

Result: no change. 3.352 ms (-1.0%).

```diff
diff --git a/kernel.hip b/kernel.hip
--- a/kernel.hip
+++ b/kernel.hip
@@ -30,8 +30,8 @@
 };
 
 template <class Epi, class Sched, bool ALIGN_EPI = false, bool SP2 = false>
-__device__ __forceinline__ void gemm_phase(PG8_LAS unsigned char* lds, const Gemm g, const Sched& S, const Epi& E) {
-    const int tid = threadIdx.x, wid = __builtin_amdgcn_readfirstlane(tid >> 6), lane = tid & 63, wr = wid >> 2, wc = wid & 3, fr = lane & 15, fq = lane >> 4;
+__device__ __forceinline__ void gemm_phase(PG8_LAS unsigned char* lds, const Gemm g, const Sched& S, const Epi& E, const int tid) {
+    const int wid = __builtin_amdgcn_readfirstlane(tid >> 6), lane = tid & 63, wr = wid >> 2, wc = wid & 3, fr = lane & 15, fq = lane >> 4;
     const int K = g.K, nt = K / BK;
     unsigned voffA[2], voffB[2];
 #pragma unroll
@@ -566,7 +566,7 @@
         const float* src = A.cache_cmp + (((size_t)l * NPHYS + phys) * PAGE + half * 64) * 256 + 4 * lane;
         const int cc = 4 * lane, s = cc >> 7, g = (cc >> 6) & 1, d = cc & 63;
         bf16* dst = (bf16*)(ws + WS_XC) + ((size_t)((l * 2 + s) * 2 + g) * XCP + MP + seq * PAST + pg * PAGE + half * 64) * 64 + d;
-#pragma unroll 8
+#pragma unroll 16
         for (int sl = 0; sl < 64; ++sl) { const f32x4 v = *(const f32x4*)(src + (size_t)sl * 256); v2u w; w.x = pk2(v[0], v[1]); w.y = pk2(v[2], v[3]); *(v2u*)(dst + (size_t)sl * 64) = w; }
     }
     for (int it = gw; it < DEPTH * DB * 8; it += NGW) {
@@ -574,6 +574,7 @@
         const float* src = A.cache_win + ((size_t)ls * 512 + 4 + ch * 64) * 256 + 4 * lane;
         float* dst = A.out + O_WINS + ((size_t)ls * 512 + ch * 64) * 256 + 4 * lane;
         const int n = ch == 7 ? 60 : 64;
+#pragma unroll 12
         for (int i = 0; i < n; ++i) *(f32x4*)(dst + (size_t)i * 256) = *(const f32x4*)(src + (size_t)i * 256);
     }
     for (int it = gw; it < 8; it += NGW) {
@@ -958,10 +959,11 @@
 constexpr int TOTS = MP + DB * 2112, TOTW = MP + DB * 528, TOTWP = TOTW + 64;
 constexpr size_t KS_L = (size_t)2 * TOTS * 64, KW_L = (size_t)2 * TOTWP * 64, KC_L = (size_t)2 * NCB * 64;
 
-__device__ __forceinline__ void kv_tile64(const float* src, bf16* Kimg, size_t kgs, bf16* Vt, size_t vgs, size_t vpitch, size_t gp0, LAS bf16* scr, int lane) {
+template <int NP>
+__device__ __forceinline__ void kv_tile(const float* src, bf16* Kimg, size_t kgs, bf16* Vt, size_t vgs, size_t vpitch, size_t gp0, LAS bf16* scr, int lane) {
     const int cc = 4 * lane, s = cc >> 7, g = (cc >> 6) & 1, d = cc & 63;
-#pragma unroll 8
-    for (int sl = 0; sl < 64; ++sl) {
+#pragma unroll 16
+    for (int sl = 0; sl < NP; ++sl) {
         const f32x4 v = *(const f32x4*)(src + (size_t)sl * 256 + cc);
         v2u w; w.x = pk2(v[0], v[1]); w.y = pk2(v[2], v[3]);
         if (s == 0) *(v2u*)(Kimg + (size_t)g * kgs + (gp0 + sl) * 64 + d) = w;
@@ -973,7 +975,7 @@
         const int gd = lane + 64 * g2;
         bf16* dst = Vt + (size_t)g2 * vgs + (size_t)lane * vpitch + gp0;
 #pragma unroll
-        for (int oc = 0; oc < 8; ++oc) {
+        for (int oc = 0; oc < NP / 8; ++oc) {
             const LAS bf16* p = scr + (8 * oc) * 128 + gd;
             v4u o; o.x = (unsigned)p[0] | ((unsigned)p[128] << 16); o.y = (unsigned)p[256] | ((unsigned)p[384] << 16); o.z = (unsigned)p[512] | ((unsigned)p[640] << 16); o.w = (unsigned)p[768] | ((unsigned)p[896] << 16);
             *(v4u*)(dst + 8 * oc) = o;
@@ -981,6 +983,7 @@
     }
     LDS_WAIT();
 }
+#define kv_tile64 kv_tile<64>
 
 __device__ __forceinline__ void prep_cache_images(CArgs& A, LAS unsigned char* lds, int gw, int NGW, int lane, int wave) {
     LAS bf16* scr = (LAS bf16*)(lds + wave * 16384);
@@ -1001,11 +1004,11 @@
     LAS bf16* scr = (LAS bf16*)(lds + wave * 16384);
     bf16* KS = (bf16*)(A.ws + WS_KS) + l * KS_L; bf16* VTS = (bf16*)(A.ws + WS_VTS) + l * KS_L; bf16* KW = (bf16*)(A.ws + WS_KW) + l * KW_L; bf16* VTW = (bf16*)(A.ws + WS_VTW) + l * KW_L;
     const float* KVR = (const float*)(A.ws + WS_KVR);
-    for (int it = gw; it < 2 * (MP / 64); it += NGW) {
-        const int kind = it / (MP / 64), ti = it % (MP / 64);
-        const float* src = KVR + ((size_t)(1 + kind) * M + ti * 64) * 256;
-        if (kind == 0) kv_tile64(src, KS, (size_t)TOTS * 64, VTS, (size_t)64 * TOTS, TOTS, (size_t)ti * 64, scr, lane);
-        else           kv_tile64(src, KW, (size_t)TOTWP * 64, VTW, (size_t)64 * TOTWP, TOTWP, (size_t)ti * 64, scr, lane);
+    for (int it = gw; it < 2 * (MP / 16); it += NGW) {
+        const int kind = it / (MP / 16), ti = it % (MP / 16);
+        const float* src = KVR + ((size_t)(1 + kind) * M + ti * 16) * 256;
+        if (kind == 0) kv_tile<16>(src, KS, (size_t)TOTS * 64, VTS, (size_t)64 * TOTS, TOTS, (size_t)ti * 16, scr, lane);
+        else           kv_tile<16>(src, KW, (size_t)TOTWP * 64, VTW, (size_t)64 * TOTWP, TOTWP, (size_t)ti * 16, scr, lane);
     }
     for (int it = gw; it < 2 * DB; it += NGW) {
         const int kind = it / DB, seq = it % DB;
@@ -1521,6 +1524,24 @@
     VF vf; vf_load(vf, vb, fr, fq);
     pv2(vf, sa, sb, oa, ob);
 }
+__device__ __forceinline__ void qk1(const KF& f, const bf16x8 (&q)[2], f32x4 (&st)[4]) {
+#pragma unroll
+    for (int t = 0; t < 4; ++t) { const f32x4 z = {0.f, 0.f, 0.f, 0.f}; st[t] = MFMA16(f.k[2 * t + 1], q[1], MFMA16(f.k[2 * t], q[0], z)); }
+}
+__device__ __forceinline__ void softmax_pv1(const LAS bf16* vb, int fr, int fq, f32x4 (&st)[4], float c, f32x4 (&o)[4], float& m, float& ls) {
+    float bm = max16(st) + c;
+    bm = fmaxf(bm, __shfl_xor(bm, 16)); bm = fmaxf(bm, __shfl_xor(bm, 32));
+    const float mn = fmaxf(m, bm), x = __builtin_amdgcn_exp2f(m - mn);
+    m = mn; ls *= x;
+#pragma unroll
+    for (int dt = 0; dt < 4; ++dt) o[dt] = o[dt] * x;
+    const float d = c - mn;
+#pragma unroll
+    for (int t = 0; t < 4; ++t)
+#pragma unroll
+        for (int i = 0; i < 4; ++i) { const float p = __builtin_amdgcn_exp2f(st[t][i] + d); st[t][i] = p; ls += p; }
+    pv_lds(vb, fr, fq, st, o);
+}
 struct BodyCmpStat2 {
     const bf16x8 (&qa)[2]; const bf16x8 (&qb)[2]; const TileCtx& c; float (&ml)[2]; float (&lsl)[2];
     __device__ __forceinline__ void operator()(int ib, const LAS bf16* kb, const LAS bf16*) {
@@ -1577,24 +1598,40 @@
 };
 struct BodySel2 {
     const bf16x8 (&qa)[2]; const bf16x8 (&qb)[2]; const TileCtx& c; f32x4 (&oa)[4]; f32x4 (&ob)[4]; float (&m)[2]; float (&ls)[2]; const LAS int* jl;
-    unsigned long long wu0, wu1, my0a, my1a, my0b, my1b;
+    unsigned long long wu0a, wu1a, wu0b, wu1b, my0a, my1a, my0b, my1b;
     __device__ __forceinline__ void operator()(int i, const LAS bf16* kb, const LAS bf16* vb) {
         const int j = __builtin_amdgcn_readfirstlane(jl[i]);
-        const bool wave_has = j < 64 ? ((wu0 >> j) & 1ull) != 0ull : ((wu1 >> (j - 64)) & 1ull) != 0ull;
-        if (!wave_has) return;
+        const bool hasa = j < 64 ? ((wu0a >> j) & 1ull) != 0ull : ((wu1a >> (j - 64)) & 1ull) != 0ull, hasb = j < 64 ? ((wu0b >> j) & 1ull) != 0ull : ((wu1b >> (j - 64)) & 1ull) != 0ull;
+        if (!(hasa || hasb)) return;
         const bool minea = j < 64 ? ((my0a >> j) & 1ull) != 0ull : ((my1a >> (j - 64)) & 1ull) != 0ull, mineb = j < 64 ? ((my0b >> j) & 1ull) != 0ull : ((my1b >> (j - 64)) & 1ull) != 0ull;
-        KF kf; kf_load(kf, kb, c.fr, c.fq);
-        f32x4 sa[4], sb[4]; qk2(kf, qa, qb, sa, sb);
-        float ca = minea ? c.farb : -INFINITY, cb = mineb ? c.farb : -INFINITY;
-        if (j >= c.cur - 2) {
-            ca = minea ? 0.f : -INFINITY; cb = mineb ? 0.f : -INFINITY;
-#pragma unroll
-            for (int t = 0; t < 4; ++t)
-#pragma unroll
-                for (int e = 0; e < 4; ++e) { const int key = 64 * j + 16 * t + 4 * c.fq + e; const int da = c.qposA - key, db = c.qposB - key;
-                    sa[t][e] += c.bt[da < 0 ? 129 : (da > 128 ? 128 : da)]; sb[t][e] += c.bt[db < 0 ? 129 : (db > 128 ? 128 : db)]; }
-        }
-        softmax_pv2(vb, c.fr, c.fq, sa, sb, ca, cb, oa, ob, m, ls);
+        const bool near = j >= c.cur - 2;
+        if (hasa && hasb) {
+            KF kf; kf_load(kf, kb, c.fr, c.fq);
+            f32x4 sa[4], sb[4]; qk2(kf, qa, qb, sa, sb);
+            float ca = minea ? c.farb : -INFINITY, cb = mineb ? c.farb : -INFINITY;
+            if (near) {
+                ca = minea ? 0.f : -INFINITY; cb = mineb ? 0.f : -INFINITY;
+#pragma unroll
+                for (int t = 0; t < 4; ++t)
+#pragma unroll
+                    for (int e = 0; e < 4; ++e) { const int key = 64 * j + 16 * t + 4 * c.fq + e; const int da = c.qposA - key, db = c.qposB - key;
+                        sa[t][e] += c.bt[da < 0 ? 129 : (da > 128 ? 128 : da)]; sb[t][e] += c.bt[db < 0 ? 129 : (db > 128 ? 128 : db)]; }
+            }
+            softmax_pv2(vb, c.fr, c.fq, sa, sb, ca, cb, oa, ob, m, ls);
+        } else {
+            const bool mine = hasa ? minea : mineb; const int qpos = hasa ? c.qposA : c.qposB;
+            f32x4 st[4];
+            if (hasa) qk_lds(kb, qa, c.fr, c.fq, st); else qk_lds(kb, qb, c.fr, c.fq, st);
+            float cc = mine ? c.farb : -INFINITY;
+            if (near) {
+                cc = mine ? 0.f : -INFINITY;
+#pragma unroll
+                for (int t = 0; t < 4; ++t)
+#pragma unroll
+                    for (int e = 0; e < 4; ++e) { const int d1 = qpos - (64 * j + 16 * t + 4 * c.fq + e); st[t][e] += c.bt[d1 < 0 ? 129 : (d1 > 128 ? 128 : d1)]; }
+            }
+            if (hasa) softmax_pv1(vb, c.fr, c.fq, st, cc, oa, m[0], ls[0]); else softmax_pv1(vb, c.fr, c.fq, st, cc, ob, m[1], ls[1]);
+        }
     }
 };
 struct BodyWin2 {
@@ -1676,7 +1713,7 @@
 #pragma unroll
         for (int dt = 0; dt < 4; ++dt) { oa[dt] = (f32x4){0.f, 0.f, 0.f, 0.f}; ob[dt] = (f32x4){0.f, 0.f, 0.f, 0.f}; }
         const AdList ad{(const bf16*)(A.ws + WS_KS) + l * KS_L + (size_t)g * TOTS * 64 + (size_t)b * SEQ * 64, (const bf16*)(A.ws + WS_VTS) + l * KS_L + (size_t)g * 64 * TOTS + (size_t)b * SEQ, (unsigned)TOTS, jl};
-        { BodySel2 bd{qa, qb, cx, oa, ob, m, ls, jl, wu0a | wu0b, wu1a | wu1b, my0a, my1a, my0b, my1b}; staged_sweep2<true, true>(nsel, ad, bd, sbuf, tid); }
+        { BodySel2 bd{qa, qb, cx, oa, ob, m, ls, jl, wu0a, wu1a, wu0b, wu1b, my0a, my1a, my0b, my1b}; staged_sweep2<true, true>(nsel, ad, bd, sbuf, tid); }
         const float la = xfq_sum(ls[0]), lb = xfq_sum(ls[1]);
         const float wa = la > 0.f ? sigmoidf_(gt[1]) / la : 0.f, wb = lb > 0.f ? sigmoidf_(gt[4 * 32 + 1]) / lb : 0.f;
 #pragma unroll
@@ -1736,13 +1773,13 @@
 #define MK_PER_PHASE 0
 #endif
 
-__device__ __forceinline__ int fresh_tid() { int t = threadIdx.x; asm volatile("" : "+v"(t)); return t; }
+__device__ __forceinline__ int fresh_tid(int wave_s) { int lane = __builtin_amdgcn_mbcnt_hi(~0u, __builtin_amdgcn_mbcnt_lo(~0u, 0u)); asm volatile("" : "+v"(lane)); return wave_s * 64 + lane; }
 __device__ __forceinline__ CArgs* kargs() { unsigned long long p = (unsigned long long)__builtin_amdgcn_kernarg_segment_ptr(); asm volatile("" : "+s"(p)); return (CArgs*)p; }
 #define A (*kargs())
 #define IN(k) (lo <= (k) && (k) < hi)
 #define SEAM(k) do { if (IN(k) && IN((k) + 1)) xcd_barrier(bar); } while (0)
 template <int l>
-__device__ __forceinline__ void layer_phases(LAS unsigned char* lds, const XcdBarrier& bar, int G, int NGW, int lo, int hi) {
+__device__ __forceinline__ void layer_phases(LAS unsigned char* lds, const XcdBarrier& bar, int wave_s, int G, int NGW, int lo, int hi) {
     unsigned char* ws = A.ws;
     float* const ADA = (float*)(ws + WS_ADA);
     float* const X = (float*)(ws + WS_X);
@@ -1752,24 +1789,24 @@
         const float* adal = ADA + (size_t)l * NCOND * 6144;
         const float* xa = l == 0 ? A.x_prompt : X; const float* xb = l == 0 ? A.x_sample : X + (size_t)MP * D;
         if (IN(pb_ + 0)) {
-            const int tid = fresh_tid(), lane = tid & 63, wave = __builtin_amdgcn_readfirstlane(tid >> 6), gw = blockIdx.x * NWAVES + wave; (void)lane; (void)gw;
+            const int tid = fresh_tid(wave_s), lane = tid & 63, wave = __builtin_amdgcn_readfirstlane(tid >> 6), gw = blockIdx.x * NWAVES + wave; (void)lane; (void)gw;
             {
                 pg8::Gemm g{U, (const bf16*)(ws + WS_WIN) + (size_t)l * NINP * D, D, D, D};
                 pg8::StaticOrder S; S.init(M, NINP, G, (int)blockIdx.x);
                 EpiInProj E{(bf16*)(ws + WS_QKVO), (bf16*)(ws + WS_NQ), (float*)(ws + WS_GATE), (float*)(ws + WS_KVR), (bf16*)(ws + WS_XC) + (size_t)l * 4 * XCP * 64, A.out, l};
-                REPS(8) pg8::gemm_phase<EpiInProj, pg8::StaticOrder, true, true>(lds, g, S, E);
+                REPS(8) pg8::gemm_phase<EpiInProj, pg8::StaticOrder, true, true>(lds, g, S, E, tid);
             }
             if (l == 0) {
                 __syncthreads();
                 pg8::Gemm g{(const bf16*)(ws + WS_XC), (const bf16*)(ws + WS_W1), 2048, 1024, 2048};
                 CmpOrder S{G, (int)blockIdx.x, 0, DEPTH, 4, 64};
                 EpiCmpHid E{(bf16*)(ws + WS_HID), (const float*)(ws + WS_B1)};
-                REPS(14) pg8::gemm_phase<EpiCmpHid, CmpOrder, true, true>(lds, g, S, E);
+                REPS(14) pg8::gemm_phase<EpiCmpHid, CmpOrder, true, true>(lds, g, S, E, tid);
             }
         }
         SEAM(pb_ + 0);
         if (IN(pb_ + 1)) {
-            const int tid = fresh_tid(), lane = tid & 63, wave = __builtin_amdgcn_readfirstlane(tid >> 6), gw = blockIdx.x * NWAVES + wave; (void)lane; (void)gw;
+            const int tid = fresh_tid(wave_s), lane = tid & 63, wave = __builtin_amdgcn_readfirstlane(tid >> 6), gw = blockIdx.x * NWAVES + wave; (void)lane; (void)gw;
             {
                 SgCmpHid E{(bf16*)(ws + WS_HID) + (size_t)l * 4 * NCB * 256, (const float*)(ws + WS_B1) + l * 2 * 256};
                 REPS(12) small_gemm(((const bf16*)(ws + WS_XC)) + (size_t)l * 4 * XCP * 64, (size_t)XCP * 64, 1024, ((const bf16*)(ws + WS_W1)) + (size_t)l * 2 * 256 * 2048, (size_t)256 * 2048, 2048, 2048, 4, 1024, 256, E, lds, tid);
@@ -1781,13 +1818,13 @@
         }
         SEAM(pb_ + 1);
         if (IN(pb_ + 2)) {
-            const int tid = fresh_tid(), lane = tid & 63, wave = __builtin_amdgcn_readfirstlane(tid >> 6), gw = blockIdx.x * NWAVES + wave; (void)lane; (void)gw;
+            const int tid = fresh_tid(wave_s), lane = tid & 63, wave = __builtin_amdgcn_readfirstlane(tid >> 6), gw = blockIdx.x * NWAVES + wave; (void)lane; (void)gw;
             REPS(2) phase_m3(A, l, tid);
             phase_cmp2(A, l, 1, 0, 1024, gw, NGW, lane);
         }
         SEAM(pb_ + 2);
         if (IN(pb_ + 3)) {
-            const int tid = fresh_tid(), lane = tid & 63, wave = __builtin_amdgcn_readfirstlane(tid >> 6), gw = blockIdx.x * NWAVES + wave; (void)lane; (void)gw;
+            const int tid = fresh_tid(wave_s), lane = tid & 63, wave = __builtin_amdgcn_readfirstlane(tid >> 6), gw = blockIdx.x * NWAVES + wave; (void)lane; (void)gw;
             REPS(3) { phase_m4x(A, l, lds, tid);
             __syncthreads(); }
             REPS(4) { phase_mls(A, l, lds, tid);
@@ -1796,16 +1833,16 @@
         }
         SEAM(pb_ + 3);
         if (IN(pb_ + 4)) {
-            const int tid = fresh_tid(), lane = tid & 63, wave = __builtin_amdgcn_readfirstlane(tid >> 6), gw = blockIdx.x * NWAVES + wave; (void)lane; (void)gw;
+            const int tid = fresh_tid(wave_s), lane = tid & 63, wave = __builtin_amdgcn_readfirstlane(tid >> 6), gw = blockIdx.x * NWAVES + wave; (void)lane; (void)gw;
             pg8::Gemm g{(const bf16*)(ws + WS_MIX), (const bf16*)(ws + WS_WOUT) + (size_t)l * D * D, D, D, D};
             pg8::StaticOrder S; S.init(MP, D, G, (int)blockIdx.x);
             EpiResid E{xa, xb, adal + 2048, Z};
-            REPS(9) pg8::gemm_phase<EpiResid, pg8::StaticOrder, true, true>(lds, g, S, E);
+            REPS(9) pg8::gemm_phase<EpiResid, pg8::StaticOrder, true, true>(lds, g, S, E, tid);
             REPS(13) { SgResid E2{xb, adal + 2048, Z}; small_gemm(((const bf16*)(ws + WS_MIX)) + (size_t)MP * D, 0, D, (const bf16*)(ws + WS_WOUT) + (size_t)l * D * D, 0, D, D, 1, MS, D, E2, lds, tid); }
         }
         SEAM(pb_ + 4);
         if (IN(pb_ + 5)) {
-            const int tid = fresh_tid(), lane = tid & 63, wave = __builtin_amdgcn_readfirstlane(tid >> 6), gw = blockIdx.x * NWAVES + wave; (void)lane; (void)gw;
+            const int tid = fresh_tid(wave_s), lane = tid & 63, wave = __builtin_amdgcn_readfirstlane(tid >> 6), gw = blockIdx.x * NWAVES + wave; (void)lane; (void)gw;
             REPS(6) for (int r = gw; r < M; r += NGW) {
                 const float* ad = adal + (size_t)cond_of_row(r) * 6144;
                 ln_row(Z + (size_t)r * D, A.ln_g + (size_t)(l * 2 + 0) * D, A.ln_b + (size_t)(l * 2 + 0) * D, X + (size_t)r * D, ad + 3072, ad + 4096, U + (size_t)r * D, lane);
@@ -1813,25 +1850,25 @@
         }
         SEAM(pb_ + 5);
         if (IN(pb_ + 6)) {
-            const int tid = fresh_tid(), lane = tid & 63, wave = __builtin_amdgcn_readfirstlane(tid >> 6), gw = blockIdx.x * NWAVES + wave; (void)lane; (void)gw;
+            const int tid = fresh_tid(wave_s), lane = tid & 63, wave = __builtin_amdgcn_readfirstlane(tid >> 6), gw = blockIdx.x * NWAVES + wave; (void)lane; (void)gw;
             pg8::Gemm g{U, (const bf16*)(ws + WS_WUP) + (size_t)l * FF * D, D, D, D};
             pg8::StaticOrder S; S.init(MP, FF, G, (int)blockIdx.x);
             EpiRelu2 E{(bf16*)(ws + WS_H)};
-            REPS(10) pg8::gemm_phase<EpiRelu2, pg8::StaticOrder, true, true>(lds, g, S, E);
+            REPS(10) pg8::gemm_phase<EpiRelu2, pg8::StaticOrder, true, true>(lds, g, S, E, tid);
             REPS(13) { SgRelu2 E2{(bf16*)(ws + WS_H)}; small_gemm(U + (size_t)MP * D, 0, D, (const bf16*)(ws + WS_WUP) + (size_t)l * FF * D, 0, D, D, 1, MS, FF, E2, lds, tid); }
         }
         SEAM(pb_ + 6);
         if (IN(pb_ + 7)) {
-            const int tid = fresh_tid(), lane = tid & 63, wave = __builtin_amdgcn_readfirstlane(tid >> 6), gw = blockIdx.x * NWAVES + wave; (void)lane; (void)gw;
+            const int tid = fresh_tid(wave_s), lane = tid & 63, wave = __builtin_amdgcn_readfirstlane(tid >> 6), gw = blockIdx.x * NWAVES + wave; (void)lane; (void)gw;
             pg8::Gemm g{(const bf16*)(ws + WS_H), (const bf16*)(ws + WS_WDN) + (size_t)l * D * FF, FF, FF, FF};
             pg8::StaticOrder S; S.init(MP, D, G, (int)blockIdx.x);
             EpiResid E{X, X + (size_t)MP * D, adal + 5120, Z};
-            REPS(11) pg8::gemm_phase<EpiResid, pg8::StaticOrder, true, true>(lds, g, S, E);
+            REPS(11) pg8::gemm_phase<EpiResid, pg8::StaticOrder, true, true>(lds, g, S, E, tid);
             REPS(13) { SgResid E2{X + (size_t)MP * D, adal + 5120, Z}; small_gemm(((const bf16*)(ws + WS_H)) + (size_t)MP * FF, 0, FF, (const bf16*)(ws + WS_WDN) + (size_t)l * D * FF, 0, FF, FF, 1, MS, D, E2, lds, tid); }
         }
         SEAM(pb_ + 7);
         if (IN(pb_ + 8)) {
-            const int tid = fresh_tid(), lane = tid & 63, wave = __builtin_amdgcn_readfirstlane(tid >> 6), gw = blockIdx.x * NWAVES + wave; (void)lane; (void)gw;
+            const int tid = fresh_tid(wave_s), lane = tid & 63, wave = __builtin_amdgcn_readfirstlane(tid >> 6), gw = blockIdx.x * NWAVES + wave; (void)lane; (void)gw;
             const bool last = l == DEPTH - 1;
             REPS(6) for (int r = gw; r < M; r += NGW) {
                 const float* ad = adal + (size_t)NCOND * 6144 + (size_t)cond_of_row(r) * 6144;
@@ -1844,7 +1881,7 @@
 __global__ void __launch_bounds__(NTHR, 2) fwd_kernel(Args A_unused) {
     extern __shared__ __attribute__((aligned(16))) unsigned char lds_raw[];
     LAS unsigned char* lds = (LAS unsigned char*)lds_raw;
-    const int G = gridDim.x, NGW = G * NWAVES;
+    const int G = gridDim.x, NGW = G * NWAVES, wave_s = __builtin_amdgcn_readfirstlane(threadIdx.x >> 6);
     unsigned char* ws = A.ws;
     for (int u = threadIdx.x; u < (LDS_BYTES - LDSCTL_OFF) / 4; u += NTHR) ((LAS unsigned*)(lds + LDSCTL_OFF))[u] = 0u;
     __syncthreads();
@@ -1857,12 +1894,12 @@
     float* const Z = (float*)(ws + WS_Z);
     bf16* const U = (bf16*)(ws + WS_U);
 
-    if (IN(0)) { const int tid = fresh_tid(), lane = tid & 63, wave = __builtin_amdgcn_readfirstlane(tid >> 6), gw = blockIdx.x * NWAVES + wave;
+    if (IN(0)) { const int tid = fresh_tid(wave_s), lane = tid & 63, wave = __builtin_amdgcn_readfirstlane(tid >> 6), gw = blockIdx.x * NWAVES + wave;
         REPS(7) { phase_ada(A, lds, tid); } __syncthreads();
         REPS(0) { phase_p0a(A, lds, gw, NGW, lane, wave); prep_cache_images(A, lds, gw, NGW, lane, wave); } }
     SEAM(0);
     if (IN(2)) {
-        const int tid = fresh_tid(), lane = tid & 63, wave = __builtin_amdgcn_readfirstlane(tid >> 6), gw = blockIdx.x * NWAVES + wave;
+        const int tid = fresh_tid(wave_s), lane = tid & 63, wave = __builtin_amdgcn_readfirstlane(tid >> 6), gw = blockIdx.x * NWAVES + wave;
         b1_reduce(A, tid);
         for (int r = gw; r < M; r += NGW) {
             const float* ad = ADA + (size_t)cond_of_row(r) * 6144;
@@ -1871,8 +1908,8 @@
     }
     SEAM(2);
 
-    layer_phases<0>(lds, bar, G, NGW, lo, hi);
-    layer_phases<1>(lds, bar, G, NGW, lo, hi);
+    layer_phases<0>(lds, bar, wave_s, G, NGW, lo, hi);
+    layer_phases<1>(lds, bar, wave_s, G, NGW, lo, hi);
     static_assert(DEPTH == 2, "two layers");
 #undef IN
 #undef SEAM
```
